# Kernel optimization log

Hardware: AMD Instinct MI355X
Metric: run time of the kernel (lower is better)

The kernel has to match this reference:

```python
"""One inference step of a 2-layer hybrid decoder. Every layer uses parallel head groups
(Mamba-2 SSD | mLSTM | RG-LRU) that read the same adaLN-modulated RMSNorm input and are merged
by one output projection, followed by an adaLN-modulated squared-ReLU MLP. The prompt group and
the sample group share the same weights.

Inputs:
  x_prompt (BATCH, SEQ, D_MODEL), x_sample (DEC_BATCH, DEC_SEQ, D_MODEL)
  c_prompt (BATCH, D_MODEL), c_sample (DEC_BATCH, D_MODEL)
  state_ssm      (DEPTH, DEC_BATCH, SSD_HEADS, SSD_HEAD_DIM, SSD_STATE)
  state_ssd_conv (DEPTH, DEC_BATCH, CONV_W-1, SSD_CONV_DIM)   last pre-conv x/B/C rows
  state_mlstm_c  (DEPTH, DEC_BATCH, ML_HEADS, ML_HEAD_DIM, ML_HEAD_DIM)  stabilised C (value x key)
  state_mlstm_n  (DEPTH, DEC_BATCH, ML_HEADS, ML_HEAD_DIM)   stabilised normaliser
  state_mlstm_m  (DEPTH, DEC_BATCH, ML_HEADS)                running-max stabiliser (log scale)
  state_lru_h    (DEPTH, DEC_BATCH, LRU_WIDTH)
  state_lru_conv (DEPTH, DEC_BATCH, CONV_W-1, LRU_WIDTH)      last pre-conv RG-LRU input rows
  then per-layer weights (leading DEPTH axis) and final_norm_w (D_MODEL,).
Output tuple (16 arrays):
  y_prompt (BATCH, SEQ, D_MODEL), y_sample (DEC_BATCH, DEC_SEQ, D_MODEL),
  prompt states ssm, ssd_conv, mlstm_c, mlstm_n, mlstm_m, lru_h, lru_conv (shapes as above with BATCH),
  sample states ssm, ssd_conv, mlstm_c, mlstm_n, mlstm_m, lru_h, lru_conv (shapes as above, DEC_BATCH).
"""
import math
import jax, jax.numpy as jnp
from jax import lax

D_MODEL = 1024
BATCH = 8
SEQ = 2048
DEPTH = 2
DEC_BATCH = 128
DEC_SEQ = 8
PAST_LEN = 16384

MIX_WIDTH = 2 * D_MODEL
SSD_WIDTH = MIX_WIDTH // 2
SSD_HEAD_DIM = 64
SSD_HEADS = SSD_WIDTH // SSD_HEAD_DIM
SSD_GROUPS = 2
SSD_HPG = SSD_HEADS // SSD_GROUPS
SSD_STATE = 128
SSD_CONV_DIM = SSD_WIDTH + 2 * SSD_GROUPS * SSD_STATE
ML_WIDTH = MIX_WIDTH // 4
ML_HEADS = 4
ML_HEAD_DIM = ML_WIDTH // ML_HEADS
LRU_WIDTH = MIX_WIDTH // 4
LRU_BLOCKS = 4
LRU_BLOCK_DIM = LRU_WIDTH // LRU_BLOCKS
LRU_C = 8.0
CONV_W = 4
CHUNK = 128
D_FF = 4 * D_MODEL
EPS = 1e-6
IN_SEGMENTS = (SSD_WIDTH, SSD_CONV_DIM, SSD_HEADS, ML_WIDTH, ML_WIDTH, ML_WIDTH, ML_WIDTH, ML_HEADS, ML_HEADS, LRU_WIDTH, LRU_WIDTH)
IN_DIM = sum(IN_SEGMENTS)


def _split_points():
    pts, acc = [], 0
    for s in IN_SEGMENTS[:-1]:
        acc += s
        pts.append(acc)
    return pts


def rmsnorm(x, w):
    xf = x.astype(jnp.float32)
    return xf * lax.rsqrt(jnp.mean(xf * xf, axis=-1, keepdims=True) + EPS) * w.astype(jnp.float32)


def causal_conv(x, buf, w, b):
    T = x.shape[1]
    xpad = jnp.concatenate([buf.astype(jnp.float32), x], axis=1)
    w = w.astype(jnp.float32)
    out = b.astype(jnp.float32) + xpad[:, 0:T] * w[0]
    for j in range(1, CONV_W):
        out = out + xpad[:, j:j + T] * w[j]
    return out, xpad[:, xpad.shape[1] - (CONV_W - 1):]


def causal_mask(L):
    i = jnp.arange(L)
    return i[:, None] >= i[None, :]


def to_chunks(a, L):
    return a.reshape((a.shape[0], a.shape[1] // L, L) + a.shape[2:]).swapaxes(0, 1)


def from_chunks(a):
    a = a.swapaxes(0, 1)
    return a.reshape((a.shape[0], a.shape[1] * a.shape[2]) + a.shape[3:])


def ssd_chunked(x, dt, a, bm, cm, s0):
    L = math.gcd(x.shape[1], CHUNK)
    mask = causal_mask(L)[None, :, :, None, None]

    def step(s, inp):
        xc, dtc, bc, cc = inp
        cum = jnp.cumsum(dtc * a, axis=1)
        decay = jnp.exp(jnp.where(mask, cum[:, :, None] - cum[:, None, :], -jnp.inf))
        att = jnp.einsum('btgn,bsgn->btsg', cc, bc)[..., None] * decay
        xdt = xc * dtc[..., None]
        y = (jnp.einsum('btsge,bsgep->btgep', att, xdt)
             + jnp.einsum('btgn,bgepn->btgep', cc, s) * jnp.exp(cum)[..., None])
        xend = xdt * jnp.exp(cum[:, -1:] - cum)[..., None]
        s = jnp.exp(cum[:, -1])[..., None, None] * s + jnp.einsum('bsgn,bsgep->bgepn', bc, xend)
        return s, y

    s, ys = lax.scan(step, s0, tuple(to_chunks(t, L) for t in (x, dt, bm, cm)))
    return from_chunks(ys), s


def mlstm_chunked(q, k, v, ig, lf, c0, n0, m0):
    L = math.gcd(q.shape[1], CHUNK)
    mask = causal_mask(L)[None, :, :, None]

    def step(carry, inp):
        c, n, m = carry
        qc, kc, vc, ic, fc = inp
        bc = jnp.cumsum(fc, axis=1)
        dmat = jnp.where(mask, bc[:, :, None] - bc[:, None, :] + ic[:, None, :], -jnp.inf)
        g = bc + m[:, None]
        mt = jnp.maximum(g, jnp.max(dmat, axis=2))
        w = jnp.exp(dmat - mt[:, :, None]) * jnp.einsum('bthd,bshd->btsh', qc, kc)
        inter = jnp.exp(g - mt)
        num = jnp.einsum('btsh,bshd->bthd', w, vc) + inter[..., None] * jnp.einsum('bhvd,bthd->bthv', c, qc)
        den = jnp.sum(w, axis=2) + inter * jnp.einsum('bhd,bthd->bth', n, qc)
        hout = num / jnp.maximum(jnp.abs(den), jnp.exp(-mt))[..., None]
        m_new = mt[:, -1]
        w_end = jnp.exp(bc[:, -1:] - bc + ic - m_new[:, None])
        dc = jnp.exp(bc[:, -1] + m - m_new)
        c = dc[..., None, None] * c + jnp.einsum('bshv,bshd->bhvd', vc * w_end[..., None], kc)
        n = dc[..., None] * n + jnp.einsum('bsh,bshd->bhd', w_end, kc)
        return (c, n, m_new), hout

    (c, n, m), hs = lax.scan(step, (c0, n0, m0), tuple(to_chunks(t, L) for t in (q, k, v, ig, lf)))
    return from_chunks(hs), c, n, m


def block_diag(x, w):
    b, T = x.shape[0], x.shape[1]
    xb = x.reshape(b, T, LRU_BLOCKS, LRU_BLOCK_DIM)
    return jnp.einsum('btkc,kcd->btkd', xb, w.astype(jnp.float32)).reshape(b, T, LRU_WIDTH)


def lru_scan(a, u, h0):
    u = u.at[:, 0].add(a[:, 0] * h0)

    def combine(left, right):
        return left[0] * right[0], right[0] * left[1] + right[1]

    _, hs = lax.associative_scan(combine, (a, u), axis=1)
    return hs, hs[:, -1]


def mixer(h, l, P, st, start_pos):
    f32 = jnp.float32
    b, T = h.shape[0], h.shape[1]
    ssm0, sconv0, mc0, mn0, mm0, lh0, lconv0 = (s.astype(f32) for s in st)
    u = jnp.matmul(h, P['w_in'][l]).astype(f32)
    z, xbc, dt_raw, q, k, v, o, ig, fg, xr, gr = jnp.split(u, _split_points(), axis=-1)

    xbc, sconv = causal_conv(xbc, sconv0, P['ssd_conv_w'][l], P['ssd_conv_b'][l])
    xbc = jax.nn.silu(xbc)
    xs, bm, cm = jnp.split(xbc, [SSD_WIDTH, SSD_WIDTH + SSD_GROUPS * SSD_STATE], axis=-1)
    dt = jax.nn.softplus(dt_raw + P['ssd_dt_bias'][l].astype(f32))
    a = -jnp.exp(P['ssd_a_log'][l].astype(f32))
    y, ssm = ssd_chunked(
        xs.reshape(b, T, SSD_GROUPS, SSD_HPG, SSD_HEAD_DIM),
        dt.reshape(b, T, SSD_GROUPS, SSD_HPG),
        a.reshape(SSD_GROUPS, SSD_HPG),
        bm.reshape(b, T, SSD_GROUPS, SSD_STATE),
        cm.reshape(b, T, SSD_GROUPS, SSD_STATE),
        ssm0.reshape(b, SSD_GROUPS, SSD_HPG, SSD_HEAD_DIM, SSD_STATE))
    y = y.reshape(b, T, SSD_WIDTH) + xs * jnp.repeat(P['ssd_d'][l].astype(f32), SSD_HEAD_DIM)
    y_ssd = rmsnorm(y * jax.nn.silu(z), P['ssd_norm_w'][l])
    ssm = ssm.reshape(b, SSD_HEADS, SSD_HEAD_DIM, SSD_STATE)

    hd = (b, T, ML_HEADS, ML_HEAD_DIM)
    hm, mc, mn, mm = mlstm_chunked(
        q.reshape(hd), k.reshape(hd) * (ML_HEAD_DIM ** -0.5), v.reshape(hd),
        ig + P['ml_i_bias'][l].astype(f32),
        jax.nn.log_sigmoid(fg + P['ml_f_bias'][l].astype(f32)),
        mc0, mn0, mm0)
    y_ml = rmsnorm(hm, P['ml_norm_w'][l].reshape(ML_HEADS, ML_HEAD_DIM)).reshape(b, T, ML_WIDTH) * jax.nn.sigmoid(o)

    xr, lconv = causal_conv(xr, lconv0, P['lru_conv_w'][l], P['lru_conv_b'][l])
    r = jax.nn.sigmoid(block_diag(xr, P['lru_wa'][l]) + P['lru_ba'][l].astype(f32))
    i = jax.nn.sigmoid(block_diag(xr, P['lru_wx'][l]) + P['lru_bx'][l].astype(f32))
    log_a = -LRU_C * r * jax.nn.softplus(-P['lru_lambda'][l].astype(f32))
    pos = start_pos + jnp.arange(T)
    mult = jnp.where((pos == 0)[None, :, None], 1.0, jnp.sqrt(-jnp.expm1(2.0 * log_a)))
    hr, lh = lru_scan(jnp.exp(log_a), mult * i * xr, lh0)
    y_lru = hr * jax.nn.gelu(gr)

    ycat = jnp.concatenate([y_ssd, y_ml, y_lru], axis=-1).astype(h.dtype)
    out = jnp.matmul(ycat, P['w_out'][l])
    return out, (ssm, sconv, mc, mn, mm, lh, lconv)


def zero_states(b):
    z = lambda s: jnp.zeros(s, jnp.float32)
    return (z((DEPTH, b, SSD_HEADS, SSD_HEAD_DIM, SSD_STATE)),
            z((DEPTH, b, CONV_W - 1, SSD_CONV_DIM)),
            z((DEPTH, b, ML_HEADS, ML_HEAD_DIM, ML_HEAD_DIM)),
            z((DEPTH, b, ML_HEADS, ML_HEAD_DIM)),
            z((DEPTH, b, ML_HEADS)),
            z((DEPTH, b, LRU_WIDTH)),
            z((DEPTH, b, CONV_W - 1, LRU_WIDTH)))


def trunk(x, c, states, P, start_pos):
    f32 = jnp.float32
    new = [[] for _ in states]
    cs = jax.nn.silu(c.astype(f32))
    for l in range(DEPTH):
        mod = jnp.matmul(cs, P['ada_w'][l].astype(f32)) + P['ada_b'][l].astype(f32)
        sh1, sc1, g1, sh2, sc2, g2 = (m[:, None, :] for m in jnp.split(mod, 6, axis=-1))
        hn = (rmsnorm(x, P['norm1_w'][l]) * (1.0 + sc1) + sh1).astype(x.dtype)
        mix, st_new = mixer(hn, l, P, tuple(s[l] for s in states), start_pos)
        x = (x.astype(f32) + g1 * mix.astype(f32)).astype(x.dtype)
        hn = (rmsnorm(x, P['norm2_w'][l]) * (1.0 + sc2) + sh2).astype(x.dtype)
        ff = jnp.matmul(jnp.square(jax.nn.relu(jnp.matmul(hn, P['mlp_up'][l]))), P['mlp_down'][l])
        x = (x.astype(f32) + g2 * ff.astype(f32)).astype(x.dtype)
        for lst, s in zip(new, st_new):
            lst.append(s)
    y = rmsnorm(x, P['final_norm_w']).astype(x.dtype)
    return y, tuple(jnp.stack(lst) for lst in new)


def setup_inputs(seed: int = 0) -> dict:
    key = jax.random.key(seed)
    ks = iter(jax.random.split(key, 48))
    f32 = jnp.float32

    def nrm(shape, scale):
        return scale * jax.random.normal(next(ks), shape, f32)

    def unif(shape, lo, hi):
        return jax.random.uniform(next(ks), shape, f32, lo, hi)

    dt0 = jnp.exp(unif((DEPTH, SSD_HEADS), math.log(1e-3), math.log(1e-1)))
    lam_a = unif((DEPTH, LRU_WIDTH), 0.9, 0.999)
    return {
        'x_prompt': nrm((BATCH, SEQ, D_MODEL), 1.0),
        'x_sample': nrm((DEC_BATCH, DEC_SEQ, D_MODEL), 1.0),
        'c_prompt': nrm((BATCH, D_MODEL), 1.0),
        'c_sample': nrm((DEC_BATCH, D_MODEL), 1.0),
        'state_ssm': nrm((DEPTH, DEC_BATCH, SSD_HEADS, SSD_HEAD_DIM, SSD_STATE), 0.1),
        'state_ssd_conv': nrm((DEPTH, DEC_BATCH, CONV_W - 1, SSD_CONV_DIM), 1.0),
        'state_mlstm_c': nrm((DEPTH, DEC_BATCH, ML_HEADS, ML_HEAD_DIM, ML_HEAD_DIM), 0.1),
        'state_mlstm_n': nrm((DEPTH, DEC_BATCH, ML_HEADS, ML_HEAD_DIM), 0.1),
        'state_mlstm_m': nrm((DEPTH, DEC_BATCH, ML_HEADS), 1.0),
        'state_lru_h': nrm((DEPTH, DEC_BATCH, LRU_WIDTH), 0.5),
        'state_lru_conv': nrm((DEPTH, DEC_BATCH, CONV_W - 1, LRU_WIDTH), 1.0),
        'ada_w': nrm((DEPTH, D_MODEL, 6 * D_MODEL), D_MODEL ** -0.5),
        'ada_b': nrm((DEPTH, 6 * D_MODEL), 0.01),
        'norm1_w': 1.0 + nrm((DEPTH, D_MODEL), 0.01),
        'norm2_w': 1.0 + nrm((DEPTH, D_MODEL), 0.01),
        'w_in': nrm((DEPTH, D_MODEL, IN_DIM), D_MODEL ** -0.5),
        'ssd_conv_w': nrm((DEPTH, CONV_W, SSD_CONV_DIM), CONV_W ** -0.5),
        'ssd_conv_b': nrm((DEPTH, SSD_CONV_DIM), 0.01),
        'ssd_dt_bias': dt0 + jnp.log(-jnp.expm1(-dt0)),
        'ssd_a_log': jnp.log(unif((DEPTH, SSD_HEADS), 1.0, 16.0)),
        'ssd_d': 1.0 + nrm((DEPTH, SSD_HEADS), 0.1),
        'ssd_norm_w': 1.0 + nrm((DEPTH, SSD_WIDTH), 0.01),
        'ml_i_bias': nrm((DEPTH, ML_HEADS), 0.1),
        'ml_f_bias': jnp.linspace(3.0, 6.0, ML_HEADS, dtype=f32)[None, :] + nrm((DEPTH, ML_HEADS), 0.1),
        'ml_norm_w': 1.0 + nrm((DEPTH, ML_WIDTH), 0.01),
        'lru_conv_w': nrm((DEPTH, CONV_W, LRU_WIDTH), CONV_W ** -0.5),
        'lru_conv_b': nrm((DEPTH, LRU_WIDTH), 0.01),
        'lru_wa': nrm((DEPTH, LRU_BLOCKS, LRU_BLOCK_DIM, LRU_BLOCK_DIM), LRU_BLOCK_DIM ** -0.5),
        'lru_ba': nrm((DEPTH, LRU_WIDTH), 0.01),
        'lru_wx': nrm((DEPTH, LRU_BLOCKS, LRU_BLOCK_DIM, LRU_BLOCK_DIM), LRU_BLOCK_DIM ** -0.5),
        'lru_bx': nrm((DEPTH, LRU_WIDTH), 0.01),
        'lru_lambda': jnp.log(lam_a) - jnp.log1p(-lam_a),
        'w_out': nrm((DEPTH, MIX_WIDTH, D_MODEL), MIX_WIDTH ** -0.5),
        'mlp_up': nrm((DEPTH, D_MODEL, D_FF), D_MODEL ** -0.5),
        'mlp_down': nrm((DEPTH, D_FF, D_MODEL), D_FF ** -0.5),
        'final_norm_w': 1.0 + nrm((D_MODEL,), 0.01),
    }


def reference(x_prompt, x_sample, c_prompt, c_sample,
              state_ssm, state_ssd_conv, state_mlstm_c, state_mlstm_n, state_mlstm_m,
              state_lru_h, state_lru_conv,
              ada_w, ada_b, norm1_w, norm2_w, w_in,
              ssd_conv_w, ssd_conv_b, ssd_dt_bias, ssd_a_log, ssd_d, ssd_norm_w,
              ml_i_bias, ml_f_bias, ml_norm_w,
              lru_conv_w, lru_conv_b, lru_wa, lru_ba, lru_wx, lru_bx, lru_lambda,
              w_out, mlp_up, mlp_down, final_norm_w):
    P = dict(ada_w=ada_w, ada_b=ada_b, norm1_w=norm1_w, norm2_w=norm2_w, w_in=w_in,
             ssd_conv_w=ssd_conv_w, ssd_conv_b=ssd_conv_b, ssd_dt_bias=ssd_dt_bias,
             ssd_a_log=ssd_a_log, ssd_d=ssd_d, ssd_norm_w=ssd_norm_w,
             ml_i_bias=ml_i_bias, ml_f_bias=ml_f_bias, ml_norm_w=ml_norm_w,
             lru_conv_w=lru_conv_w, lru_conv_b=lru_conv_b, lru_wa=lru_wa, lru_ba=lru_ba,
             lru_wx=lru_wx, lru_bx=lru_bx, lru_lambda=lru_lambda,
             w_out=w_out, mlp_up=mlp_up, mlp_down=mlp_down, final_norm_w=final_norm_w)
    y_prompt, (p_ssm, p_sconv, p_mc, p_mn, p_mm, p_lh, p_lconv) = trunk(
        x_prompt, c_prompt, zero_states(x_prompt.shape[0]), P, 0)
    y_sample, (s_ssm, s_sconv, s_mc, s_mn, s_mm, s_lh, s_lconv) = trunk(
        x_sample, c_sample,
        (state_ssm, state_ssd_conv, state_mlstm_c, state_mlstm_n, state_mlstm_m, state_lru_h, state_lru_conv),
        P, PAST_LEN)
    return (y_prompt, y_sample,
            p_ssm, p_sconv, p_mc, p_mn, p_mm, p_lh, p_lconv,
            s_ssm, s_sconv, s_mc, s_mn, s_mm, s_lh, s_lconv)
```

## Files before the change

### kernel.hip

```cpp
#include <hip/hip_runtime.h>
#include <cstdio>
#include <cstdint>
namespace pg8 {
#define PG8_LAS __attribute__((address_space(3)))
typedef unsigned short bf16_t;
typedef short bf16x8 __attribute__((ext_vector_type(8)));
typedef float f32x4 __attribute__((ext_vector_type(4)));
typedef unsigned u32x4 __attribute__((ext_vector_type(4)));
constexpr int BM = 256, BK = 64, HALF = 128, HTB = HALF * BK * 2  , STAGE_BYTES = 8 * HTB, NXCD = 8, WGM = 8;

__host__ __device__ __forceinline__ int lds_byte(int r, int c) { const int st = (r >> 4) * 2 + (c >> 5), rr = r & 15, cc = c & 31, ob = rr * 64 + cc * 2; return st * 1024 + (ob ^ (((ob >> 9) & 1) << 5)); }
__host__ __device__ __forceinline__ void stage_rc(int b, int& R, int& C) { const int st = b / 1024, sb = b % 1024, swz = sb ^ (((sb >> 9) & 1) << 5); R = (st >> 1) * 16 + swz / 64; C = (st & 1) * 32 + (swz % 64) / 2; }
__host__ __device__ __forceinline__ int perm32(int rho) { const int n = rho >> 4, i = rho & 15; return 8 * (i >> 2) + 4 * n + (i & 3); }

struct Unit { int pm, pn, k0, nt, flags; };
struct Gemm { const bf16_t* A; const bf16_t* Bt; int M, N, K; };

struct StaticOrder {
    int nM, nN, nwg, G, c;
    __host__ __device__ void init(int M, int N, int G_, int c_) { nM = M / BM; nN = N / BM; nwg = nM * nN; G = G_; c = c_; }
    __host__ __device__ bool next(int i, Unit& u) const {
        const long L = (long)i * G + c; if (L >= nwg) return false;
        int wgid = (int)L; { const int q = nwg / NXCD, r = nwg % NXCD, xcd = wgid % NXCD, off = wgid / NXCD; wgid = (xcd < r ? xcd * (q + 1) : r * (q + 1) + (xcd - r) * q) + off; }
        const int nig = WGM * nN, gid = wgid / nig, fm = gid * WGM, gsz = (nM - fm) < WGM ? (nM - fm) : WGM;
        u.pm = fm + ((wgid % nig) % gsz); u.pn = (wgid % nig) / gsz; u.k0 = 0; u.nt = 0; u.flags = 0; return true;
    }
    __device__ __forceinline__ void a_ready(const Unit&) const {}
    __device__ __forceinline__ void done(const Unit&) const {}
};

__device__ __forceinline__ unsigned cvt_pk_bf16(float lo, float hi) { unsigned r; asm volatile("v_cvt_pk_bf16_f32 %0, %1, %2" : "=v"(r) : "v"(lo), "v"(hi)); return r; }

template <int ACT> struct EpiBf16 {
    static constexpr bool PERM = true, AFTER_DRAIN = false, MIDK = false;
    bf16_t* O; int ldc;
    __device__ __forceinline__ bool deferred(const Unit&) const { return false; }
    __device__ __forceinline__ void fused(const f32x4 (&)[2][2][4][2], const Unit&, int, int, int, int, PG8_LAS unsigned char*, int, int) const {}
    __device__ __forceinline__ void operator()(const f32x4 (&acc)[2][2][4][2], const Unit& u, int wr, int wc, int fr, int fq) const {
        const int row0 = u.pm * BM + wr * 64 + fr; const int col0 = u.pn * BM + wc * 32 + 8 * fq;
#pragma unroll
        for (int ai = 0; ai < 2; ++ai)
#pragma unroll
            for (int m = 0; m < 4; ++m) { bf16_t* rowp = O + (size_t)(row0 + ai * HALF + m * 16) * ldc + col0;
#pragma unroll
                for (int bj = 0; bj < 2; ++bj) { f32x4 v0 = acc[ai][bj][m][0], v1 = acc[ai][bj][m][1];
                    if (ACT == 1) {
#pragma unroll
                        for (int e = 0; e < 4; ++e) { const float a0 = fmaxf(v0[e], 0.f), a1 = fmaxf(v1[e], 0.f); v0[e] = a0 * a0; v1[e] = a1 * a1; } }
                    u32x4 w; w.x = cvt_pk_bf16(v0[0], v0[1]); w.y = cvt_pk_bf16(v0[2], v0[3]); w.z = cvt_pk_bf16(v1[0], v1[1]); w.w = cvt_pk_bf16(v1[2], v1[3]);
                    *(u32x4*)(rowp + bj * HALF) = w; } }
    }
};
template <bool MIDK_> struct EpiResid {
    static constexpr bool PERM = false, AFTER_DRAIN = false, MIDK = MIDK_;
    const float* xp; const float* xs; float* out; const float* gate; const float* ssq; int midk_kt; float inv_n, eps;
    __device__ __forceinline__ bool deferred(const Unit&) const { return false; }
    __device__ __forceinline__ void fused(const f32x4 (&)[2][2][4][2], const Unit&, int, int, int, int, PG8_LAS unsigned char*, int, int) const {}
    __device__ __forceinline__ void operator()(const f32x4 (&acc)[2][2][4][2], const Unit& u, int wr, int wc, int fr, int fq) const {
        const int col0 = u.pn * BM + wc * 32 + 4 * fq, row00 = u.pm * BM + wr * 64 + fr;
        const int mr = row00 < 16384 ? (row00 >> 11) : 8 + ((row00 - 16384) >> 3); const float* gp = gate + (size_t)mr * 6144;
        f32x4 g4[2][2], xa[2][2], xb[2][2];
#pragma unroll
        for (int bj = 0; bj < 2; ++bj)
#pragma unroll
            for (int n = 0; n < 2; ++n) g4[bj][n] = *(const f32x4*)(gp + col0 + bj * HALF + n * 16);
        auto ldx = [&](int k, f32x4 (&x)[2][2]) { const int row = row00 + (k >> 2) * HALF + (k & 3) * 16; const float* xin = row < 16384 ? xp + (size_t)row * 1024 : xs + (size_t)(row - 16384) * 1024;
#pragma unroll
            for (int bj = 0; bj < 2; ++bj)
#pragma unroll
                for (int n = 0; n < 2; ++n) x[bj][n] = *(const f32x4*)(xin + col0 + bj * HALF + n * 16); };
        auto stx = [&](int k, const f32x4 (&x)[2][2]) { const int ai = k >> 2, m = k & 3, row = row00 + ai * HALF + m * 16; float* op = out + (size_t)row * 1024;
#pragma unroll
            for (int bj = 0; bj < 2; ++bj)
#pragma unroll
                for (int n = 0; n < 2; ++n) *(f32x4*)(op + col0 + bj * HALF + n * 16) = x[bj][n] + g4[bj][n] * acc[ai][bj][m][n]; };
        ldx(0, xa);
#pragma unroll
        for (int k = 0; k < 8; k += 2) { ldx(k + 1, xb); stx(k, xa); asm volatile("" ::: "memory"); if (k + 2 < 8) ldx(k + 2, xa); stx(k + 1, xb); asm volatile("" ::: "memory"); }
    }
};
template <bool MIDK_> struct EpiAtomic {
    static constexpr bool PERM = false, AFTER_DRAIN = false, MIDK = MIDK_;
    float* out; const float* gate; const float* ssq; int midk_kt; float inv_n, eps;
    __device__ __forceinline__ bool deferred(const Unit&) const { return true; }
    __device__ __forceinline__ void operator()(const f32x4 (&)[2][2][4][2], const Unit&, int, int, int, int) const {}
    __device__ __forceinline__ void fused(const f32x4 (&acc)[2][2][4][2], const Unit& u, int wr, int wc, int fr, int fq, PG8_LAS unsigned char* lds, int wid, int lane) const {
#pragma unroll
        for (int ai = 0; ai < 2; ++ai) {
#pragma unroll
            for (int m = 0; m < 4; ++m) { const int row = wr * 64 + m * 16 + fr;
#pragma unroll
                for (int bj = 0; bj < 2; ++bj)
#pragma unroll
                    for (int n = 0; n < 2; ++n) { const int chunk = (bj * HALF + wc * 32 + n * 16 + 4 * fq) >> 2; *(PG8_LAS f32x4*)(lds + row * 1024 + ((chunk ^ (row & 15)) << 4)) = acc[ai][bj][m][n]; } }
            asm volatile("s_waitcnt lgkmcnt(0)" ::: "memory"); __builtin_amdgcn_s_barrier(); asm volatile("" ::: "memory");
#pragma unroll
            for (int hb = 0; hb < 2; ++hb) {
                const int grow0 = u.pm * BM + ai * HALF + wid * 16 + 8 * hb; const int mr = grow0 < 16384 ? (grow0 >> 11) : 8 + ((grow0 - 16384) >> 3);
                const float* gp = gate + (size_t)mr * 6144 + u.pn * BM; float gv[4];
#pragma unroll
                for (int j = 0; j < 4; ++j) gv[j] = gp[lane + 64 * j];
#pragma unroll
                for (int r8 = 0; r8 < 8; ++r8) { const int row = wid * 16 + 8 * hb + r8; float* op = out + (size_t)(grow0 + r8) * 1024 + u.pn * BM;
#pragma unroll
                    for (int j = 0; j < 4; ++j) { const int col = lane + 64 * j; const float v = *(const PG8_LAS float*)(lds + row * 1024 + (((col >> 2) ^ (row & 15)) << 4) + (col & 3) * 4);
                        __hip_atomic_fetch_add(op + col, gv[j] * v, __ATOMIC_RELAXED, __HIP_MEMORY_SCOPE_AGENT); } } }
            asm volatile("s_waitcnt lgkmcnt(0)" ::: "memory"); __builtin_amdgcn_s_barrier(); asm volatile("" ::: "memory");
        }
    }
};
struct SampleSplitOrder {
    int nN, c, ntk, SPLIT, midk_kt;
    __device__ void init(int N, int K, int c_, int split, int midk) { nN = N / BM; c = c_; ntk = K / BK; SPLIT = split; midk_kt = midk; }
    __device__ bool next(int i, Unit& u) const {
        if (i != 0 || c >= 4 * nN * SPLIT) return false;
        const int tile = c / SPLIT, sp = c % SPLIT; u.pm = 64 + tile / nN; u.pn = tile % nN; u.nt = ntk / SPLIT; u.k0 = sp * u.nt; u.flags = (u.k0 + u.nt <= midk_kt) ? 2 : 0; return true;
    }
    __device__ __forceinline__ void a_ready(const Unit&) const {}
    __device__ __forceinline__ void done(const Unit&) const {}
};
struct MidkOrder {
    StaticOrder P; int ntk, midk_kt;
    __device__ void init(int M, int N, int K, int G_, int c_, int midk) { P.init(M, N, G_, c_); ntk = K / BK; midk_kt = midk; }
    __device__ bool next(int i, Unit& u) const {
        if (!P.next(i >> 1, u)) return false;
        if (i & 1) { u.k0 = midk_kt; u.nt = ntk - midk_kt; u.flags = 0; } else { u.k0 = 0; u.nt = midk_kt; u.flags = 1; }
        return true;
    }
    __device__ __forceinline__ void a_ready(const Unit&) const {}
    __device__ __forceinline__ void done(const Unit&) const {}
};
template <class Epi, class Sched, bool ALIGN_EPI = false, bool SP2 = false>
__device__ __forceinline__ void gemm_phase(PG8_LAS unsigned char* lds, const Gemm g, const Sched& S, const Epi& E, int tid_in) {
    int tid_ = tid_in; asm volatile("" : "+v"(tid_));
    const int tid = tid_, wid = __builtin_amdgcn_readfirstlane(tid >> 6), lane = tid & 63, wr = wid >> 2, wc = wid & 3, fr = lane & 15, fq = lane >> 4;
    const int K = g.K; int nt = K / BK;
    unsigned voffA[2], voffB[2];
#pragma unroll
    for (int i = 0; i < 2; ++i) { int R, C; stage_rc(tid * 16 + i * 8192, R, C); const int Rb = Epi::PERM ? ((R & ~31) + perm32(R & 31)) : R;
        voffA[i] = (unsigned)(R * K + C) * 2u; voffB[i] = (unsigned)(Rb * K + C) * 2u; }
    const size_t kstep = (size_t)(BK * 2);
    const size_t hstep = (size_t)HALF * K * 2;
    const size_t tstep = 2 * hstep;
    const unsigned ldsw = (unsigned)wid * 1024u;
    const int aoff = lds_byte(wr * 64 + fr, fq * 8), boff = lds_byte(wc * 32 + fr, fq * 8);
#define PG8_SA(b, h) (((b) * 2 + (h)) * HTB)
#define PG8_SB(b, h) ((4 + (b) * 2 + (h)) * HTB)
#define PG8_STAGE(bufoff, gbase, voff) do { _Pragma("unroll") for (int _i = 0; _i < 2; ++_i) \
        __builtin_amdgcn_global_load_lds((const unsigned*)((const char*)(gbase) + (voff)[_i]), (PG8_LAS unsigned*)(lds + (bufoff) + ldsw + _i * 8192), 16, 0, 0); } while (0)
#define PG8_LDA(dst, b, h) do { _Pragma("unroll") for (int m = 0; m < 4; ++m) _Pragma("unroll") for (int k = 0; k < 2; ++k) dst[m][k] = *(const PG8_LAS bf16x8*)(lds + PG8_SA(b, h) + aoff + m * 2048 + k * 1024); } while (0)
#define PG8_LDB(dst, b, h) do { _Pragma("unroll") for (int n = 0; n < 2; ++n) _Pragma("unroll") for (int k = 0; k < 2; ++k) dst[n][k] = *(const PG8_LAS bf16x8*)(lds + PG8_SB(b, h) + boff + n * 2048 + k * 1024); } while (0)
#define PG8_MMA(ai, bj, At, Bt) do { __builtin_amdgcn_s_setprio(1); _Pragma("unroll") for (int m = 0; m < 4; ++m) _Pragma("unroll") for (int n = 0; n < 2; ++n) _Pragma("unroll") for (int k = 0; k < 2; ++k) \
        acc[ai][bj][m][n] = __builtin_amdgcn_mfma_f32_16x16x32_bf16(Bt[n][k], At[m][k], acc[ai][bj][m][n], 0, 0, 0); __builtin_amdgcn_s_setprio(0); } while (0)
#define PG8_WAIT_V(n) asm volatile("s_waitcnt vmcnt(" #n ")" ::: "memory")
#define PG8_WAIT_L(n) asm volatile("s_waitcnt lgkmcnt(" #n ")" ::: "memory")
#define PG8_BAR __builtin_amdgcn_s_barrier()
#define PG8_SCHED __builtin_amdgcn_sched_barrier(0)
    Unit cur, nxt; int ui = 0;
    if (!S.next(0, cur)) return;
    PG8_LAS float* rsb = (PG8_LAS float*)(lds + STAGE_BYTES + 1024);
#define PG8_RS_UNIT(u_) do { if constexpr (Epi::MIDK) { const int r_ = tid >> 1, hh_ = tid & 1; const float* sp_ = E.ssq + ((size_t)(u_).pm * BM + r_) * 16 + hh_ * 8; \
// ... 82 lines not shown
#pragma unroll
                    for (int n = 0; n < 2; ++n) acc[a][b][m][n] = (f32x4){0.f, 0.f, 0.f, 0.f};
        }
        cur = nxt; cA = nA; cB = nB; ++ui; nt = cur.nt ? cur.nt : K / BK;
        if (!partial) {
        if constexpr (Epi::MIDK) { PG8_RS_UNIT(cur); }
        if constexpr (ALIGN_EPI) { if (wr == 1) PG8_BAR; }
        }
    }
    PG8_WAIT_V(0);
    if constexpr (!ALIGN_EPI) { if (wr == 0) PG8_BAR; }
    PG8_BAR;
    if constexpr (Epi::AFTER_DRAIN) { E.fused(acc, cur, wr, wc, fr, fq, lds, wid, lane); S.done(cur); }
    else { if (E.deferred(cur)) E.fused(acc, cur, wr, wc, fr, fq, lds, wid, lane); }
#undef PG8_RS_UNIT
#undef PG8_RS_APPLY
#undef PG8_SA
#undef PG8_SB
#undef PG8_STAGE
#undef PG8_LDA
#undef PG8_LDB
#undef PG8_MMA
#undef PG8_WAIT_V
#undef PG8_WAIT_L
#undef PG8_BAR
#undef PG8_SCHED
}
}

#ifndef SSD2PASS
#define SSD2PASS 0
#endif
#ifndef SSD2F
#define SSD2F 0
#endif
#ifndef MERGEB
#define MERGEB 1
#endif
#ifndef MK_ONE
#define MK_ONE 1
#endif
constexpr int DM = 1024, NB_P = 8, SEQ_P = 2048, NB_S = 128, SEQ_S = 8, DEPTH = 2;
constexpr int MP = NB_P * SEQ_P, MS = NB_S * SEQ_S, MT = MP + MS;
constexpr int IN_DIM = 5656, NU = 5632, NG = 24, DFF = 4096, MIXW = 2048, CONVD = 1536, LRUW = 512;
constexpr int MODLD = 6144, MODROWS = 160;
constexpr float EPS = 1e-6f;
constexpr int UC_Z = 0, UC_XBC = 1024, UC_Q = 2560, UC_K = 3072, UC_V = 3584, UC_O = 4096, UC_XR = 4608, UC_GR = 5120;
constexpr size_t O_YP = 0, O_YS = O_YP + (size_t)MP * DM;
constexpr size_t O_P_SSM = O_YS + (size_t)MS * DM, O_P_SCONV = O_P_SSM + (size_t)DEPTH * NB_P * 16 * 64 * 128, O_P_MC = O_P_SCONV + (size_t)DEPTH * NB_P * 3 * CONVD,
                 O_P_MN = O_P_MC + (size_t)DEPTH * NB_P * 4 * 128 * 128, O_P_MM = O_P_MN + (size_t)DEPTH * NB_P * 4 * 128, O_P_LH = O_P_MM + (size_t)DEPTH * NB_P * 4,
                 O_P_LCONV = O_P_LH + (size_t)DEPTH * NB_P * LRUW;
constexpr size_t O_S_SSM = O_P_LCONV + (size_t)DEPTH * NB_P * 3 * LRUW, O_S_SCONV = O_S_SSM + (size_t)DEPTH * NB_S * 16 * 64 * 128, O_S_MC = O_S_SCONV + (size_t)DEPTH * NB_S * 3 * CONVD,
                 O_S_MN = O_S_MC + (size_t)DEPTH * NB_S * 4 * 128 * 128, O_S_MM = O_S_MN + (size_t)DEPTH * NB_S * 4 * 128, O_S_LH = O_S_MM + (size_t)DEPTH * NB_S * 4,
                 O_S_LCONV = O_S_LH + (size_t)DEPTH * NB_S * LRUW, O_END = O_S_LCONV + (size_t)DEPTH * NB_S * 3 * LRUW;
static_assert(O_END == 73253952, "output size");
constexpr size_t MiB = 1u << 20;
constexpr size_t WS_CTL = 0, CTL_ZERO_BYTES = 131072;
constexpr size_t WS_WG = 1 * MiB, WS_MOD = 2 * MiB, WS_WIN = 10 * MiB, WS_WOUT = 32 * MiB, WS_WUP = 40 * MiB, WS_WDN = 56 * MiB;
constexpr size_t WS_GATES = 72 * MiB, WS_SSQ = 74 * MiB, WS_HN = 76 * MiB, WS_XW = 110 * MiB, WS_YCAT = 178 * MiB, WS_YZ = 246 * MiB, WS_U = 315 * MiB, WS_END = 503 * MiB;
constexpr size_t WS_HID = WS_U;
static_assert(WS_U + (size_t)MT * NU * 2 <= WS_END && (size_t)MT * DFF * 2 <= (size_t)MT * NU * 2 && WS_MOD + (size_t)DEPTH * MODROWS * MODLD * 4 <= WS_WIN, "ws map");
static_assert((size_t)DEPTH * NU * DM * 2 == WS_WOUT - WS_WIN && (size_t)MT * DM * 2 == WS_XW - WS_HN && (size_t)MT * DM * 4 == WS_YCAT - WS_XW && (size_t)MT * MIXW * 2 == WS_YZ - WS_YCAT, "ws map 2");
constexpr int CW_Q = 64;
constexpr int CW_BAR = 4096;
constexpr int CW_FLAG2 = 16384;
constexpr int CW_FLAG = 8192;
static_assert((CW_FLAG + 64 * 128) <= CW_FLAG2 && (CW_FLAG2 + 16 * 512) * 4 <= (int)CTL_ZERO_BYTES, "flags inside the per-call memset");
constexpr int RING_BYTES = 131072, LDS_BYTES = 147456, MISC_OFF = LDS_BYTES - 128, LDSCTL_OFF = MISC_OFF;
constexpr int NWAVES = 8, NTHR = 512;

#define GAS __attribute__((address_space(1)))
#define LAS __attribute__((address_space(3)))
typedef unsigned short bf16;
typedef unsigned v4u __attribute__((ext_vector_type(4)));
typedef unsigned v2u __attribute__((ext_vector_type(2)));
typedef float f32x4 __attribute__((ext_vector_type(4)));
typedef float f32x16 __attribute__((ext_vector_type(16)));
#define LDS_WAIT() asm volatile("s_waitcnt lgkmcnt(0)" ::: "memory")
#define LBAR() do { asm volatile("s_waitcnt lgkmcnt(0)" ::: "memory"); __builtin_amdgcn_s_barrier(); asm volatile("" ::: "memory"); } while (0)
__device__ __forceinline__ float bf2f(bf16 h) { return __uint_as_float((unsigned)h << 16); }
typedef short bf16x8 __attribute__((ext_vector_type(8)));
__device__ __forceinline__ float lo_bf(unsigned u) { return __uint_as_float(u << 16); }
__device__ __forceinline__ float hi_bf(unsigned u) { return __uint_as_float(u & 0xffff0000u); }
__device__ __forceinline__ float wave_sum(float v) {
#pragma unroll
    for (int o = 1; o < 64; o <<= 1) v += __shfl_xor(v, o);
    return v;
}
__device__ __forceinline__ float fexp(float x) { return __builtin_amdgcn_exp2f(x * 1.4426950408889634f); }
__device__ __forceinline__ float frcp(float x) { return __builtin_amdgcn_rcpf(x); }
__device__ __forceinline__ float sigmoidf_(float x) { return frcp(1.f + fexp(-x)); }
__device__ __forceinline__ float siluf_(float x) { return x * frcp(1.f + fexp(-x)); }
__device__ __forceinline__ float softplusf_(float x) { return fmaxf(x, 0.f) + 0.6931471805599453f * __builtin_amdgcn_logf(1.f + fexp(-fabsf(x))); }
__device__ __forceinline__ float gelu_tanhf_(float x) { const float u = 0.7978845608028654f * (x + 0.044715f * x * x * x); return 0.5f * x * (2.f - 2.f * frcp(fexp(2.f * u) + 1.f)); }
typedef float f32x2_t __attribute__((ext_vector_type(2))); typedef __bf16 bf16x2_t __attribute__((ext_vector_type(2)));
__device__ __forceinline__ unsigned pk2(float lo, float hi) { f32x2_t v = {lo, hi}; bf16x2_t b = __builtin_convertvector(v, bf16x2_t); return __builtin_bit_cast(unsigned, b); }
__device__ __forceinline__ unsigned f2bf(float f) { return pk2(f, 0.f) & 0xffffu; }
__device__ __forceinline__ int modrow(int row) { return row < MP ? (row >> 11) : NB_P + ((row - MP) >> 3); }

#define XB_TMO      128
#define XB_XCNT(j)  (256  + 64 * (j))
#define XB_XSUB(j)  (1280 + 64 * (j))
#define XB_XGEN(j)  (2304 + 64 * (j))
#define XB_TOP      3328
#define XB_TOPGEN   3392
#define XCD_BAR_WORDS 3456
#define XB_SPIN_CAP (1u << 18)
__device__ __forceinline__ unsigned xb_ld(unsigned* p)              { return __hip_atomic_load(p, __ATOMIC_RELAXED, __HIP_MEMORY_SCOPE_AGENT); }
__device__ __forceinline__ unsigned xb_add(unsigned* p, unsigned v) { return __hip_atomic_fetch_add(p, v, __ATOMIC_RELAXED, __HIP_MEMORY_SCOPE_AGENT); }
__device__ __forceinline__ unsigned xb_xcc_id() { return (unsigned)__builtin_amdgcn_s_getreg((3 << 11) | 20) & 0xFu; }
#define XB_SPIN(cond, bar) do { unsigned _sp = 0; while (cond) { __builtin_amdgcn_s_sleep(1); \
    if ((++_sp & 255u) == 0u) { if (xb_ld(&(bar)[XB_TMO])) break; if (_sp > XB_SPIN_CAP) { atomicAdd(&(bar)[XB_TMO], 1u); break; } } } } while (0)
struct XcdBarrier { unsigned* bar; unsigned x; volatile LAS unsigned* st; };
__device__ __forceinline__ XcdBarrier xcd_barrier_post(unsigned* bar, volatile LAS unsigned* st, int tid) {
    XcdBarrier b; b.bar = bar; b.x = xb_xcc_id(); b.st = st;
    if (tid == 0) (void)xb_add(&bar[XB_XCNT(b.x)], 1u);
    return b;
}
__device__ __forceinline__ void xcd_barrier_complete(unsigned* bar, unsigned x, unsigned& nloc, unsigned& nx) {
    const unsigned G = gridDim.x * gridDim.y * gridDim.z;
    unsigned sum, cnt, mine, sp = 0u;
    for (;;) {
        sum = 0u; cnt = 0u; mine = 0u;
#pragma unroll
        for (unsigned j = 0; j < 16; ++j) { const unsigned c = xb_ld(&bar[XB_XCNT(j)]); sum += c; cnt += (c > 0u) ? 1u : 0u; mine = (j == x) ? c : mine; }
        if (sum == G) break;
        __builtin_amdgcn_s_sleep(1);
        if ((++sp & 255u) == 0u) { if (xb_ld(&bar[XB_TMO])) break; if (sp > XB_SPIN_CAP) { atomicAdd(&bar[XB_TMO], 1u); break; } }
    }
    nloc = mine > 0u ? mine : 1u; nx = cnt > 0u ? cnt : 1u;
}
__device__ __forceinline__ void xcd_barrier(const XcdBarrier& b, int tid) {
    asm volatile("s_waitcnt vmcnt(0)" ::: "memory");
    __syncthreads();
    if (tid == 0) {
        unsigned* bar = b.bar;
        __builtin_amdgcn_s_waitcnt(0);
        unsigned nloc = b.st[0], nx = b.st[1];
        if (nloc == 0u) { xcd_barrier_complete(bar, b.x, nloc, nx); b.st[0] = nloc; b.st[1] = nx; }
        const unsigned old = xb_add(&bar[XB_XSUB(b.x)], 1u);
        const unsigned gen = old / nloc;
        if (old + 1u == (gen + 1u) * nloc) {
            __builtin_amdgcn_fence(__ATOMIC_RELEASE, "agent");
            asm volatile("s_waitcnt vmcnt(0)" ::: "memory");
            const unsigned og = xb_add(&bar[XB_TOP], 1u);
            const unsigned tg = og / nx;
            if (og + 1u == (tg + 1u) * nx) xb_add(&bar[XB_TOPGEN], 1u);
            else XB_SPIN(xb_ld(&bar[XB_TOPGEN]) == tg, bar);
            __builtin_amdgcn_fence(__ATOMIC_ACQUIRE, "agent");
            xb_add(&bar[XB_XGEN(b.x)], 1u);
            asm volatile("s_waitcnt vmcnt(0)" ::: "memory");
        } else {
            XB_SPIN(xb_ld(&bar[XB_XGEN(b.x)]) == gen, bar);
            __builtin_amdgcn_fence(__ATOMIC_ACQUIRE, "agent");
            asm volatile("s_waitcnt vmcnt(0)" ::: "memory");
        }
    }
    __syncthreads();
}

struct Args { const float* in[36]; float* out; unsigned char* ws; int ph_lo, ph_hi; };
enum { I_XP = 0, I_XS, I_CP, I_CS, I_SSM, I_SCONV, I_MC, I_MN, I_MM, I_LH, I_LCONV, I_ADAW, I_ADAB, I_N1W, I_N2W, I_WIN, I_SCW, I_SCB, I_DTB, I_ALOG, I_SSD_D, I_SNW,
       I_MIB, I_MFB, I_MNW, I_LCW, I_LCB, I_LWA, I_LBA, I_LWX, I_LBX, I_LLAM, I_WOUT, I_WUP, I_WDN, I_FNW };
struct Frame { LAS unsigned char* lds; int tid, lane, wave, G; };
typedef const __attribute__((address_space(4))) unsigned char* kargp_t;
__device__ __forceinline__ const float* INP(int i) { asm volatile("" : "+s"(i)); return *(const float* const __attribute__((address_space(4)))*)((kargp_t)__builtin_amdgcn_kernarg_segment_ptr() + 8 * i); }
__device__ __forceinline__ float* OUTP() { int o = 288; asm volatile("" : "+s"(o)); return *(float* const __attribute__((address_space(4)))*)((kargp_t)__builtin_amdgcn_kernarg_segment_ptr() + o); }
__device__ __forceinline__ unsigned char* WSP(size_t off) { int o = 296; asm volatile("" : "+s"(o)); unsigned char* w = *(unsigned char* const __attribute__((address_space(4)))*)((kargp_t)__builtin_amdgcn_kernarg_segment_ptr() + o); return w + off; }
static_assert(offsetof(Args, out) == 288 && offsetof(Args, ws) == 296, "kernarg layout");
#define P_CTL   ((unsigned*)WSP(WS_CTL))
#define P_WG    ((float*)WSP(WS_WG))
#define P_MOD   ((float*)WSP(WS_MOD))
#define P_WINT  ((bf16*)WSP(WS_WIN))
#define P_WOUTT ((bf16*)WSP(WS_WOUT))
#define P_WUPT  ((bf16*)WSP(WS_WUP))
#define P_WDNT  ((bf16*)WSP(WS_WDN))
#define P_GATES ((float*)WSP(WS_GATES))
#define P_SSQ   ((float*)WSP(WS_SSQ))
#define P_HN    ((bf16*)WSP(WS_HN))
#define P_XW    ((float*)WSP(WS_XW))
#define P_YCAT  ((bf16*)WSP(WS_YCAT))
#define P_YZ    ((float*)WSP(WS_YZ))
#define P_CIN   ((bf16*)WSP(WS_YZ))
#define P_NIN   ((float*)WSP(WS_YZ + 32 * MiB))
#define P_MLG   ((float*)WSP(WS_YZ + 33 * MiB))
#define P_BCA   ((bf16*)WSP(WS_YZ + 34 * MiB))
#define P_U     ((bf16*)WSP(WS_U))
#define P_HID   ((bf16*)WSP(WS_HID))

__device__ __forceinline__ void transpose_item(const float* W, int ldw, int ncs, bf16* WT, int K, int n0, int k0, LAS float* scr, int lane) {
    f32x4 v[8];
#pragma unroll
    for (int i = 0; i < 8; ++i) v[i] = *(const f32x4*)(W + (size_t)(k0 + 8 * i + (lane >> 3)) * ldw + ncs + 4 * (lane & 7));
#pragma unroll
    for (int i = 0; i < 8; ++i) { LAS float* s = scr + (8 * i + (lane >> 3)) * 33 + 4 * (lane & 7); s[0] = v[i].x; s[1] = v[i].y; s[2] = v[i].z; s[3] = v[i].w; }
    LDS_WAIT(); asm volatile("" ::: "memory");
    const int c = lane & 7;
#pragma unroll
    for (int j = 0; j < 4; ++j) { const int n = (lane >> 3) + 8 * j; const LAS float* s = scr + (8 * c) * 33 + n;
        v4u o; o.x = pk2(s[0 * 33], s[1 * 33]); o.y = pk2(s[2 * 33], s[3 * 33]); o.z = pk2(s[4 * 33], s[5 * 33]); o.w = pk2(s[6 * 33], s[7 * 33]);
        *(GAS v4u*)(WT + (size_t)(n0 + n) * K + k0 + 8 * c) = o; }
    LDS_WAIT(); asm volatile("" ::: "memory");
}
constexpr int CI_IN = 16 * 176, CI_OUT = 32 * 32, CI_UP = 16 * 128, CI_DN = 64 * 32, CI_L = CI_IN + CI_OUT + CI_UP + CI_DN, CONV_EARLY = CI_IN, CONV_ALL = DEPTH * CI_L;
__device__ __forceinline__ void convert_item(Frame& F, int it) {
    LAS float* scr = (LAS float*)(F.lds + F.wave * 16384);
    const int l = it / CI_L; int r = it % CI_L;
    if (r < CI_IN) { const int kb = r / 176, nb = r % 176, n0 = nb * 32, ncs = n0 + (n0 >= 2560 ? 16 : 0) + (n0 >= 4608 ? 8 : 0);
        transpose_item(INP(I_WIN) + (size_t)l * 1024 * IN_DIM, IN_DIM, ncs, P_WINT + (size_t)l * NU * 1024, 1024, n0, kb * 64, scr, F.lane); return; } r -= CI_IN;
    if (r < CI_OUT) { const int kb = r / 32, nb = r % 32; transpose_item(INP(I_WOUT) + (size_t)l * MIXW * DM, DM, nb * 32, P_WOUTT + (size_t)l * DM * MIXW, MIXW, nb * 32, kb * 64, scr, F.lane); return; } r -= CI_OUT;
    if (r < CI_UP) { const int kb = r / 128, nb = r % 128; transpose_item(INP(I_WUP) + (size_t)l * DM * DFF, DFF, nb * 32, P_WUPT + (size_t)l * DFF * DM, DM, nb * 32, kb * 64, scr, F.lane); return; } r -= CI_UP;
    { const int kb = r / 32, nb = r % 32; transpose_item(INP(I_WDN) + (size_t)l * DFF * DM, DM, nb * 32, P_WDNT + (size_t)l * DM * DFF, DFF, nb * 32, kb * 64, scr, F.lane); }
}
__device__ __forceinline__ void p0_prologue(Frame& F) {
    const float* c_p = INP(I_CP); const float* c_s = INP(I_CS); const float* ada_w = INP(I_ADAW); const float* ada_b = INP(I_ADAB);
    constexpr int ASTR = 2064;
    static_assert(2 * 32 * ASTR <= MISC_OFF && RING_BYTES + 2048 <= MISC_OFF, "mod A images / GEMM rs table fit below MISC");
    LAS unsigned char* ahi = F.lds; LAS unsigned char* alo = F.lds + 32 * ASTR;
    for (int it = blockIdx.x; it < DEPTH * 5 * 24; it += F.G) {
        const int rb = it % 5, cg = (it / 5) % 24, l = it / 120;
        for (int idx = F.tid; idx < 32 * 512; idx += NTHR) { const int rr = idx >> 9, k = 2 * (idx & 511), r = rb * 32 + rr;
            const float* cp = r < NB_P ? c_p + r * 1024 + k : c_s + (r - NB_P) * 1024 + k; float v0 = 0.f, v1 = 0.f;
            if (r < NB_P + NB_S) { v0 = siluf_(cp[0]); v1 = siluf_(cp[1]); }
            const unsigned h2 = pk2(v0, v1); *(LAS unsigned*)(ahi + rr * ASTR + k * 2) = h2; *(LAS unsigned*)(alo + rr * ASTR + k * 2) = pk2(v0 - lo_bf(h2), v1 - hi_bf(h2)); }
        __syncthreads();
        const int j0 = cg * 256 + F.wave * 32; const float* wl = ada_w + (size_t)l * 1024 * MODLD + j0 + (F.lane & 31) + (size_t)(8 * (F.lane >> 5)) * MODLD;
        f32x16 acc; for (int r = 0; r < 16; ++r) acc[r] = 0.f;
        const int aoff = (F.lane & 31) * ASTR + (F.lane >> 5) * 16;
#pragma unroll 4
        for (int ks = 0; ks < 64; ++ks) {
            float wv[8];
#pragma unroll
            for (int jj = 0; jj < 8; ++jj) wv[jj] = wl[(size_t)(ks * 16 + jj) * MODLD];
            const bf16x8 ah = *(const LAS bf16x8*)(ahi + aoff + ks * 32), al = *(const LAS bf16x8*)(alo + aoff + ks * 32);
            v4u bh, bl;
#pragma unroll
            for (int e = 0; e < 4; ++e) { const unsigned h2 = pk2(wv[2 * e], wv[2 * e + 1]); bh[e] = h2; bl[e] = pk2(wv[2 * e] - lo_bf(h2), wv[2 * e + 1] - hi_bf(h2)); }
            const bf16x8 bhf = __builtin_bit_cast(bf16x8, bh), blf = __builtin_bit_cast(bf16x8, bl);
            acc = __builtin_amdgcn_mfma_f32_32x32x16_bf16(ah, bhf, acc, 0, 0, 0); acc = __builtin_amdgcn_mfma_f32_32x32x16_bf16(al, bhf, acc, 0, 0, 0); acc = __builtin_amdgcn_mfma_f32_32x32x16_bf16(ah, blf, acc, 0, 0, 0); }
        const int col = j0 + (F.lane & 31); const float bb = ada_b[l * MODLD + col];
#pragma unroll
        for (int r = 0; r < 16; ++r) { const int row = rb * 32 + (r & 3) + 8 * (r >> 2) + 4 * (F.lane >> 5); P_MOD[((size_t)l * MODROWS + row) * MODLD + col] = acc[r] + bb; }
        __syncthreads();
    }
    { const float* w_in = INP(I_WIN);
      for (int idx = blockIdx.x * NTHR + F.tid; idx < DEPTH * NG * 1024; idx += F.G * NTHR) { const int k = idx & 1023, j = (idx >> 10) % NG, l = idx / (NG * 1024);
          const int col = j < 16 ? 2560 + j : 4624 + (j - 16); P_WG[idx] = w_in[((size_t)l * 1024 + k) * IN_DIM + col]; } }
    for (int it = blockIdx.x * NWAVES + F.wave; it < CONV_EARLY; it += F.G * NWAVES) convert_item(F, it);
}

template <bool GATESP>
__device__ __forceinline__ void norm_phase(Frame& F, int l, int which) {
    LAS float* wg = (LAS float*)F.lds;
    if (GATESP) { for (int i = F.tid; i < NG * 1024 / 4; i += NTHR) ((LAS f32x4*)wg)[i] = ((const f32x4*)(P_WG + (size_t)l * NG * 1024))[i]; __syncthreads(); }
    const int gw = blockIdx.x * NWAVES + F.wave, NGW = F.G * NWAVES;
    const float* nwp = (which == 1 ? INP(I_N1W) : INP(I_N2W)) + l * DM;
    f32x4 nw4[4];
#pragma unroll
    for (int j = 0; j < 4; ++j) nw4[j] = *(const f32x4*)(nwp + 4 * F.lane + 256 * j);
    constexpr int RPW = GATESP ? 2 : 1;
    const bool first = (which == 1 && l == 0);
    constexpr bool PFMOD = !GATESP;
    f32x4 xn[RPW][4], shn[RPW][4], scn[RPW][4];
    auto load_mod = [&](int row0) {
#pragma unroll
        for (int rr = 0; rr < RPW; ++rr) { const float* mrow = P_MOD + ((size_t)l * MODROWS + modrow(row0 + rr)) * MODLD + (which == 1 ? 0 : 3072);
#pragma unroll
            for (int j = 0; j < 4; ++j) { shn[rr][j] = *(const f32x4*)(mrow + 4 * F.lane + 256 * j); scn[rr][j] = *(const f32x4*)(mrow + 1024 + 4 * F.lane + 256 * j); } }
    };
    auto load_rows = [&](int row0) {
#pragma unroll
        for (int rr = 0; rr < RPW; ++rr) { const int row = row0 + rr;
            const float* xrow = first ? (row < MP ? INP(I_XP) + (size_t)row * DM : INP(I_XS) + (size_t)(row - MP) * DM) : P_XW + (size_t)row * DM;
#pragma unroll
            for (int j = 0; j < 4; ++j) xn[rr][j] = *((const f32x4*)xrow + F.lane + 64 * j); }
        if (PFMOD) load_mod(row0);
    };
    if (gw * RPW < MT) load_rows(gw * RPW);
    for (int row0 = gw * RPW; row0 < MT; row0 += NGW * RPW) {
        f32x4 va[4], vb[4];
        f32x4 xv[RPW][4], shv[RPW][4], scv[RPW][4];
        if (!PFMOD) load_mod(row0);
#pragma unroll
        for (int rr = 0; rr < RPW; ++rr)
#pragma unroll
            for (int j = 0; j < 4; ++j) { xv[rr][j] = xn[rr][j]; shv[rr][j] = shn[rr][j]; scv[rr][j] = scn[rr][j]; }
        if (row0 + NGW * RPW < MT) load_rows(row0 + NGW * RPW);
#pragma unroll
        for (int rr = 0; rr < RPW; ++rr) { const int row = row0 + rr; f32x4 v[4]; float s = 0.f;
#pragma unroll
            for (int j = 0; j < 4; ++j) { v[j] = xv[rr][j]; s += (v[j].x * v[j].x + v[j].y * v[j].y) + (v[j].z * v[j].z + v[j].w * v[j].w); }
            const float rstd = rsqrtf(wave_sum(s) * (1.f / DM) + EPS);
            if (first && row >= MP) { f32x4* xo = (f32x4*)(P_XW + (size_t)row * DM) + F.lane;
#pragma unroll
                for (int j = 0; j < 4; ++j) xo[64 * j] = v[j]; }
            unsigned long long* o8 = (unsigned long long*)(P_HN + (size_t)row * DM) + F.lane;
#pragma unroll
            for (int j = 0; j < 4; ++j) { v[j] = v[j] * rstd * nw4[j] * (scv[rr][j] + 1.f) + shv[rr][j];
                o8[64 * j] = (unsigned long long)pk2(v[j].x, v[j].y) | ((unsigned long long)pk2(v[j].z, v[j].w) << 32);
                if (rr == 0) va[j] = v[j]; else vb[j] = v[j]; } }
        if (GATESP) {
            const bool b5 = F.lane & 32, b4 = F.lane & 16, b3 = F.lane & 8, b2 = F.lane & 4;
            float p[NG];
#pragma unroll
            for (int g = 0; g < NG; ++g) { float a0 = 0.f, a1 = 0.f;
#pragma unroll
                for (int j = 0; j < 4; ++j) { const f32x4 w4 = *(const LAS f32x4*)(wg + g * 1024 + 4 * F.lane + 256 * j);
                    a0 += (va[j].x * w4.x + va[j].y * w4.y) + (va[j].z * w4.z + va[j].w * w4.w); a1 += (vb[j].x * w4.x + vb[j].y * w4.y) + (vb[j].z * w4.z + vb[j].w * w4.w); }
                const float send = b5 ? a0 : a1, keep = b5 ? a1 : a0; p[g] = keep + __shfl_xor(send, 32); }
            float q[12], r6[6], s3[3];
#pragma unroll
            for (int g = 0; g < 12; ++g) { const float send = b4 ? p[g] : p[g + 12], keep = b4 ? p[g + 12] : p[g]; q[g] = keep + __shfl_xor(send, 16); }
#pragma unroll
            for (int g = 0; g < 6; ++g) { const float send = b3 ? q[g] : q[g + 6], keep = b3 ? q[g + 6] : q[g]; r6[g] = keep + __shfl_xor(send, 8); }
#pragma unroll
            for (int g = 0; g < 3; ++g) { const float send = b2 ? r6[g] : r6[g + 3], keep = b2 ? r6[g + 3] : r6[g]; float s = keep + __shfl_xor(send, 4);
                s += __shfl_xor(s, 2); s += __shfl_xor(s, 1); s3[g] = s; }
            if ((F.lane & 3) == 0) { float* go = P_GATES + (size_t)(row0 + (b5 ? 1 : 0)) * NG + (b4 ? 12 : 0) + (b3 ? 6 : 0) + (b2 ? 3 : 0); go[0] = s3[0]; go[1] = s3[1]; go[2] = s3[2]; }
        }
    }
}
__device__ __forceinline__ void final_norm_phase(Frame& F) {
    const int gw = blockIdx.x * NWAVES + F.wave, NGW = F.G * NWAVES; const float* nw = INP(I_FNW);
    f32x4 nw4[4], xn[4];
#pragma unroll
    for (int j = 0; j < 4; ++j) nw4[j] = *(const f32x4*)(nw + 4 * F.lane + 256 * j);
    if (gw < MT) {
#pragma unroll
        for (int j = 0; j < 4; ++j) xn[j] = *((const f32x4*)(P_XW + (size_t)gw * DM) + F.lane + 64 * j); }
    for (int row = gw; row < MT; row += NGW) {
        f32x4* o = (f32x4*)(OUTP() + (size_t)row * DM) + F.lane;
        f32x4 v[4]; float s = 0.f;
#pragma unroll
        for (int j = 0; j < 4; ++j) { v[j] = xn[j]; s += (v[j].x * v[j].x + v[j].y * v[j].y) + (v[j].z * v[j].z + v[j].w * v[j].w); }
        if (row + NGW < MT) {
#pragma unroll
            for (int j = 0; j < 4; ++j) xn[j] = *((const f32x4*)(P_XW + (size_t)(row + NGW) * DM) + F.lane + 64 * j); }
        const float rstd = rsqrtf(wave_sum(s) * (1.f / DM) + EPS);
#pragma unroll
        for (int j = 0; j < 4; ++j) o[64 * j] = v[j] * rstd * nw4[j];
    }
}
__device__ __forceinline__ void yscale_phase(Frame& F, int l) {
    const int gw = blockIdx.x * NWAVES + F.wave, NGW = F.G * NWAVES; const float* nw = INP(I_SNW) + l * 1024;
    for (int row = gw; row < MT; row += NGW) {
        float s = P_SSQ[(size_t)row * 16 + (F.lane & 15)];
        s += __shfl_xor(s, 1); s += __shfl_xor(s, 2); s += __shfl_xor(s, 4); s += __shfl_xor(s, 8);
        const float rs = rsqrtf(s * (1.f / 1024.f) + EPS);
        const f32x4* yr = (const f32x4*)(P_YZ + (size_t)row * 1024) + F.lane; unsigned long long* o8 = (unsigned long long*)(P_YCAT + (size_t)row * MIXW) + F.lane;
#pragma unroll
        for (int j = 0; j < 4; ++j) { const f32x4 w4 = *(const f32x4*)(nw + 4 * F.lane + 256 * j); const f32x4 y = yr[64 * j] * rs * w4;
            o8[64 * j] = (unsigned long long)pk2(y.x, y.y) | ((unsigned long long)pk2(y.z, y.w) << 32); }
    }
}

__device__ __forceinline__ void ssd_item(Frame& F, int l, int grp, int b, int h) {
    const int T = grp ? SEQ_S : SEQ_P, rowbase = grp ? MP + b * SEQ_S : b * SEQ_P, Bn = grp ? NB_S : NB_P, g = h >> 3;
    const int tid = F.tid, p = tid >> 3, nq = tid & 7, n0 = nq * 16;
    LAS float* xs = (LAS float*)F.lds; LAS float* Bm = xs + 512; LAS float* Cm = Bm + 1024; LAS float* dts = Cm + 1024; LAS float* dAs = dts + 8; LAS float* ybuf = dAs + 8;
    float S[16];
    if (grp) { const float* sp = INP(I_SSM) + ((((size_t)l * NB_S + b) * 16 + h) * 64 + p) * 128 + n0;
#pragma unroll
        for (int j = 0; j < 16; ++j) S[j] = sp[j]; }
    else {
#pragma unroll
        for (int j = 0; j < 16; ++j) S[j] = 0.f; }
    const float a = -fexp(INP(I_ALOG)[l * 16 + h]), dtb = INP(I_DTB)[l * 16 + h], Dh = INP(I_SSD_D)[l * 16 + h];
    const float* cw = INP(I_SCW) + (size_t)l * 4 * CONVD; const float* cb = INP(I_SCB) + (size_t)l * CONVD;
    const float* hist = INP(I_SCONV) + ((size_t)l * NB_S + b) * 3 * CONVD;
    for (int t0 = 0; t0 < T; t0 += 8) {
#pragma unroll
        for (int j5 = 0; j5 < 5; ++j5) { const int idx = tid + NTHR * j5, ci = idx % 320, tt = idx / 320, t = t0 + tt;
            const int c = ci < 64 ? h * 64 + ci : (ci < 192 ? 1024 + g * 128 + (ci - 64) : 1280 + g * 128 + (ci - 192));
            float acc = cb[c];
#pragma unroll
            for (int j = 0; j < 4; ++j) { const int tp = t - 3 + j; float val;
                if (tp >= 0) val = bf2f(P_U[(size_t)(rowbase + tp) * NU + UC_XBC + c]); else val = grp ? hist[(tp + 3) * CONVD + c] : 0.f;
                acc += cw[j * CONVD + c] * val; }
            const float act = siluf_(acc);
            if (ci < 64) xs[tt * 64 + ci] = act; else if (ci < 192) Bm[tt * 128 + ci - 64] = act; else Cm[tt * 128 + ci - 192] = act; }
        if (tid < 8) { const float dt = softplusf_(P_GATES[(size_t)(rowbase + t0 + tid) * NG + h] + dtb); dts[tid] = dt; dAs[tid] = fexp(dt * a); }
        __syncthreads();
        for (int tt = 0; tt < 8; ++tt) {
            const float dt = dts[tt], dA = dAs[tt], xv = xs[tt * 64 + p], dx = dt * xv; float part = 0.f;
#pragma unroll
            for (int j = 0; j < 16; ++j) { S[j] = dA * S[j] + dx * Bm[tt * 128 + n0 + j]; part += Cm[tt * 128 + n0 + j] * S[j]; }
            part += __shfl_xor(part, 1); part += __shfl_xor(part, 2); part += __shfl_xor(part, 4);
            if (nq == 0) { const size_t row = (size_t)(rowbase + t0 + tt); const float y = part + Dh * xv, z = bf2f(P_U[row * NU + UC_Z + h * 64 + p]), yz = y * siluf_(z);
                P_YZ[row * 1024 + h * 64 + p] = yz; ybuf[tt * 64 + p] = yz; }
        }
        __syncthreads();
        if (tid < 8) { float s = 0.f; for (int q = 0; q < 64; ++q) { const float y = ybuf[tid * 64 + q]; s += y * y; } P_SSQ[(size_t)(rowbase + t0 + tid) * 16 + h] = s; }
    }
    { float* so = OUTP() + (grp ? O_S_SSM : O_P_SSM) + ((((size_t)l * Bn + b) * 16 + h) * 64 + p) * 128 + n0;
#pragma unroll
      for (int j = 0; j < 16; ++j) so[j] = S[j]; }
    if (h == 0) { float* co = OUTP() + (grp ? O_S_SCONV : O_P_SCONV) + ((size_t)l * Bn + b) * 3 * CONVD;
        for (int idx = tid; idx < 3 * CONVD; idx += NTHR) { const int j = idx / CONVD, c = idx % CONVD; co[idx] = bf2f(P_U[(size_t)(rowbase + T - 3 + j) * NU + UC_XBC + c]); } }
    __syncthreads();
}
__device__ __forceinline__ void mlstm_item(Frame& F, int l, int grp, int b, int h) {
    const int T = grp ? SEQ_S : SEQ_P, rowbase = grp ? MP + b * SEQ_S : b * SEQ_P, Bn = grp ? NB_S : NB_P;
    const int tid = F.tid, v = tid >> 2, dq = tid & 3, d0 = dq * 32;
    LAS float* q = (LAS float*)F.lds; LAS float* k = q + 1024; LAS float* vv = k + 1024; LAS float* oo = vv + 1024; LAS float* igs = oo + 1024; LAS float* lfs = igs + 8; LAS float* hbuf = lfs + 8;
    float c[32], nn[32], m;
    if (grp) { const float* cp = INP(I_MC) + ((((size_t)l * NB_S + b) * 4 + h) * 128 + v) * 128 + d0; const float* np = INP(I_MN) + (((size_t)l * NB_S + b) * 4 + h) * 128 + d0;
#pragma unroll
        for (int j = 0; j < 32; ++j) { c[j] = cp[j]; nn[j] = np[j]; }
        m = INP(I_MM)[((size_t)l * NB_S + b) * 4 + h]; }
    else {
#pragma unroll
        for (int j = 0; j < 32; ++j) { c[j] = 0.f; nn[j] = 0.f; }
        m = 0.f; }
    const float ib = INP(I_MIB)[l * 4 + h], fb = INP(I_MFB)[l * 4 + h];
    const float* nw = INP(I_MNW) + l * 512 + h * 128;
    for (int t0 = 0; t0 < T; t0 += 8) {
#pragma unroll
        for (int j8 = 0; j8 < 8; ++j8) { const int idx = tid + NTHR * j8, arr = idx >> 10, tt = (idx >> 7) & 7, d = idx & 127;
            float val = bf2f(P_U[(size_t)(rowbase + t0 + tt) * NU + UC_Q + arr * 512 + h * 128 + d]); if (arr == 1) val *= 0.08838834764831845f;
            q[idx] = val; }
// ... 88 lines not shown
          for (int e = 0; e < 2; ++e) cwx[j][e] = cw[j * CONVD + colx - UC_XBC + e];
#pragma unroll
      for (int e = 0; e < 2; ++e) cbx[e] = cb[colx - UC_XBC + e]; }
    struct Pre { unsigned rx[7], rb[8], rc[8]; v4u rz; };
    Pre PA, PB;
    const rsrc_t ru = U_RSRC(); const rsrc_t ryz = mk_rsrc(P_YCAT, (unsigned)((size_t)MT * MIXW * 2)); const rsrc_t rbca = mk_rsrc(P_BCA, (unsigned)((size_t)MP * 512 * 2));
    const int voffbc = (8 * gb * 512 + g * 128 + 2 * pb) * 2;
    const int voffx = (4 * gx * NU + colx) * 2, voffzt = (((tid >> 3) + 3) * NU + UC_Z + h * 64 + 8 * (tid & 7)) * 2;
    auto prefetch = [&](int c, Pre& P) {
        const int sb = (rowbase + c * L) * ROWB;
#pragma unroll
        for (int i = 0; i < 7; ++i) { P.rx[i] = __builtin_amdgcn_raw_buffer_load_b32(ru, voffx, sb + i * ROWB, 0); if (c == 0 && 4 * gx + i < 3) P.rx[i] = 0u; }
#pragma unroll
        for (int i = 0; i < 8; ++i) { P.rb[i] = __builtin_amdgcn_raw_buffer_load_b32(rbca, voffbc, (rowbase + c * L + i) * 1024, 0); P.rc[i] = __builtin_amdgcn_raw_buffer_load_b32(rbca, voffbc + 512, (rowbase + c * L + i) * 1024, 0); }
        P.rz = __builtin_amdgcn_raw_buffer_load_b128(ru, voffzt, sb, 0);
    };
    for (int c = w; c < NCH; c += NWAVES) {
        LAS float* gtw = (LAS float*)(lds + GT) + c * 256;
        const float dt = softplusf_(gates[(size_t)(rowbase + c * L + lane) * NG + h] + dtb); float x = dt * a;
#pragma unroll
        for (int o = 1; o < 64; o <<= 1) { const float y = __shfl_up(x, o); if (lane >= o) x += y; }
        const float cl = __shfl(x, 63);
        gtw[lane] = x; gtw[64 + lane] = dt; gtw[128 + lane] = fexp(cl - x) * dt; gtw[192 + lane] = fexp(x);
    }
    f32x16 S; for (int r = 0; r < 16; ++r) S[r] = 0.f;
    for (int i = tid; i < 17408 / 4; i += NTHR) ((LAS unsigned*)(lds + SBF))[i] = 0u;
    prefetch(0, PA); prefetch(1, PB);
    LBAR();
    const int ti = w >> 1, pj0 = 2 * (w & 1), pi = w >> 2, ni = w & 3, q4 = lane >> 4, c16 = lane & 15;
    const int voffz = ((ti * 16 + 4 * q4 + 3) * NU + UC_Z + h * 64 + pj0 * 16 + c16) * 2, voffy = ((ti * 16 + 4 * q4) * MIXW + h * 64 + pj0 * 16 + c16) * 2;
    const float nw0 = INP(I_SNW)[l * 1024 + h * 64 + pj0 * 16 + c16], nw1 = INP(I_SNW)[l * 1024 + h * 64 + (pj0 + 1) * 16 + c16];
    auto step = [&](int c, Pre& P) {
        const int t0 = c * L; const LAS float* gt = (const LAS float*)(lds + GT) + c * 256;
        { float o0[4], o1[4];
#pragma unroll
          for (int i = 0; i < 4; ++i) { float a0 = cbx[0], a1 = cbx[1];
#pragma unroll
              for (int j = 0; j < 4; ++j) { a0 += cwx[j][0] * lo_bf(P.rx[i + j]); a1 += cwx[j][1] * hi_bf(P.rx[i + j]); }
              o0[i] = siluf_(a0); o1[i] = siluf_(a1); }
          *(LAS v2u*)(lds + XST + (2 * px) * 144 + 8 * gx) = (v2u){pk2(o0[0], o0[1]), pk2(o0[2], o0[3])};
          *(LAS v2u*)(lds + XST + (2 * px + 1) * 144 + 8 * gx) = (v2u){pk2(o1[0], o1[1]), pk2(o1[2], o1[3])}; }
        { float o0[8], o1[8];
#pragma unroll
          for (int i = 0; i < 8; ++i) { *(LAS unsigned*)(lds + BS + (8 * gb + i) * 272 + 4 * pb) = P.rb[i]; *(LAS unsigned*)(lds + CS + (8 * gb + i) * 272 + 4 * pb) = P.rc[i];
              const float ws = gt[128 + 8 * gb + i]; o0[i] = lo_bf(P.rb[i]) * ws; o1[i] = hi_bf(P.rb[i]) * ws; }
          *(LAS v4u*)(lds + BST + (2 * pb) * 144 + 16 * gb) = (v4u){pk2(o0[0], o0[1]), pk2(o0[2], o0[3]), pk2(o0[4], o0[5]), pk2(o0[6], o0[7])};
          *(LAS v4u*)(lds + BST + (2 * pb + 1) * 144 + 16 * gb) = (v4u){pk2(o1[0], o1[1]), pk2(o1[2], o1[3]), pk2(o1[4], o1[5]), pk2(o1[6], o1[7])}; }
        *(LAS v4u*)(lds + ZS + (tid >> 3) * 144 + (tid & 7) * 16) = P.rz;
        if (c + 2 < NCH) prefetch(c + 2, P);
        LBAR();
        { f32x4 ga[2] = {{0.f, 0.f, 0.f, 0.f}, {0.f, 0.f, 0.f, 0.f}};
#pragma unroll
          for (int kk = 0; kk < 4; ++kk) { const bf16x8 af = frag16(lds + CS, 272, ti * 16, kk, lane);
#pragma unroll
              for (int jj = 0; jj < 2; ++jj) { const bf16x8 bfr = frag16(lds + BS, 272, (pj0 + jj) * 16, kk, lane); ga[jj] = __builtin_amdgcn_mfma_f32_16x16x32_bf16(af, bfr, ga[jj], 0, 0, 0); } }
          float ct[4];
#pragma unroll
          for (int r = 0; r < 4; ++r) ct[r] = gt[ti * 16 + 4 * q4 + r];
#pragma unroll
          for (int jj = 0; jj < 2; ++jj) { const int s = (pj0 + jj) * 16 + c16; const float cs = gt[s], ds = gt[64 + s];
#pragma unroll
              for (int r = 0; r < 4; ++r) { const int t = ti * 16 + 4 * q4 + r; const float v = s <= t ? ga[jj][r] * fexp(ct[r] - cs) * ds : 0.f;
                  *(LAS bf16*)(lds + MS + t * 144 + s * 2) = (bf16)f2bf(v); } } }
        LBAR();
        { f32x4 ya[2] = {{0.f, 0.f, 0.f, 0.f}, {0.f, 0.f, 0.f, 0.f}};
#pragma unroll
          for (int kk = 0; kk < 4; ++kk) { const bf16x8 af = frag16(lds + CS, 272, ti * 16, kk, lane);
#pragma unroll
              for (int jj = 0; jj < 2; ++jj) { const bf16x8 bfr = frag16(lds + SBF, 272, (pj0 + jj) * 16, kk, lane); ya[jj] = __builtin_amdgcn_mfma_f32_16x16x32_bf16(af, bfr, ya[jj], 0, 0, 0); } }
#pragma unroll
          for (int r = 0; r < 4; ++r) { const float e = gt[192 + ti * 16 + 4 * q4 + r]; ya[0][r] *= e; ya[1][r] *= e; }
#pragma unroll
          for (int kk = 0; kk < 2; ++kk) { const bf16x8 af = frag16(lds + MS, 144, ti * 16, kk, lane);
#pragma unroll
              for (int jj = 0; jj < 2; ++jj) { const bf16x8 bfr = frag16(lds + XST, 144, (pj0 + jj) * 16, kk, lane); ya[jj] = __builtin_amdgcn_mfma_f32_16x16x32_bf16(af, bfr, ya[jj], 0, 0, 0); } }
          float sq[4] = {0.f, 0.f, 0.f, 0.f};
#pragma unroll
          for (int jj = 0; jj < 2; ++jj) { const int p = (pj0 + jj) * 16 + c16; const v2u xv = *(const LAS v2u*)(lds + XST + p * 144 + (ti * 16 + 4 * q4) * 2);
              const float xs4[4] = {lo_bf(xv.x), hi_bf(xv.x), lo_bf(xv.y), hi_bf(xv.y)};
#pragma unroll
              for (int r = 0; r < 4; ++r) { const float y = ya[jj][r] + Dh * xs4[r], yz = y * siluf_(bf2f(*(const LAS bf16*)(lds + ZS + (ti * 16 + 4 * q4 + r) * 144 + p * 2)));
                  __builtin_amdgcn_raw_buffer_store_b16((bf16)f2bf(yz * (jj ? nw1 : nw0)), ryz, voffy + jj * 32, (rowbase + t0 + r) * (MIXW * 2), 0); sq[r] += yz * yz; } }
#pragma unroll
          for (int r = 0; r < 4; ++r) { float v = sq[r]; v += __shfl_xor(v, 1); v += __shfl_xor(v, 2); v += __shfl_xor(v, 4); v += __shfl_xor(v, 8);
              if (c16 == 0) ((LAS float*)(lds + SSQP))[(w & 1) * 64 + ti * 16 + 4 * q4 + r] = v; } }
        { const float dal = gt[192 + 63];
#pragma unroll
          for (int r = 0; r < 16; ++r) S[r] *= dal;
#pragma unroll
          for (int kk = 0; kk < 4; ++kk) { const bf16x8 af = frag32(lds + XST, 144, pi * 32, kk, lane); const bf16x8 bfr = frag32(lds + BST, 144, ni * 32, kk, lane);
              S = __builtin_amdgcn_mfma_f32_32x32x16_bf16(af, bfr, S, 0, 0, 0); } }
        LBAR();
#pragma unroll
        for (int r = 0; r < 16; ++r) *(LAS bf16*)(lds + SBF + (pi * 32 + crow32(r, lane >> 5)) * 272 + (ni * 32 + (lane & 31)) * 2) = (bf16)f2bf(S[r]);
        if (tid < 64) SSQ[(size_t)(rowbase + t0 + tid) * 16 + h] = ((LAS float*)(lds + SSQP))[tid] + ((LAS float*)(lds + SSQP))[64 + tid];
        };
    for (int c2 = 0; c2 < NCH; c2 += 2) { step(c2, PA); step(c2 + 1, PB); }
    { float* so = OUTP() + O_P_SSM + (((size_t)l * NB_P + b) * 16 + h) * 8192;
#pragma unroll
      for (int r = 0; r < 16; ++r) so[(pi * 32 + crow32(r, lane >> 5)) * 128 + ni * 32 + (lane & 31)] = S[r]; }
    if (h == 0) { float* co = OUTP() + O_P_SCONV + ((size_t)l * NB_P + b) * 3 * CONVD;
        for (int idx = tid; idx < 3 * CONVD; idx += NTHR) { const int j = idx / CONVD, cc = idx % CONVD; co[idx] = bf2f(U[(size_t)(rowbase + SEQ_P - 3 + j) * NU + UC_XBC + cc]); } }
    LBAR();
}

__device__ __forceinline__ void bca_prepass(Frame& F, int l) {
    const rsrc_t ru = U_RSRC(); v4u* bca = (v4u*)P_BCA;
    const float* cw = INP(I_SCW) + (size_t)l * 4 * CONVD + 1024; const float* cb = INP(I_SCB) + (size_t)l * CONVD + 1024;
    for (int unit = blockIdx.x * NTHR + F.tid; unit < (MP / 8) * 64; unit += F.G * NTHR) {
        const int rg = unit >> 6, ch = unit & 63, row0 = rg * 8; const bool head = (row0 & (SEQ_P - 1)) == 0;
        v4u r[11];
#pragma unroll
        for (int i = 0; i < 11; ++i) { r[i] = __builtin_amdgcn_raw_buffer_load_b128(ru, (UC_XBC + 1024 + 8 * ch) * 2, (row0 + i) * ROWB, 0); if (head && i < 3) r[i] = (v4u){0u, 0u, 0u, 0u}; }
        v4u o[8];
#pragma unroll
        for (int e2 = 0; e2 < 4; ++e2) { float w0[4], w1[4];
#pragma unroll
            for (int j = 0; j < 4; ++j) { w0[j] = cw[j * CONVD + 8 * ch + 2 * e2]; w1[j] = cw[j * CONVD + 8 * ch + 2 * e2 + 1]; }
            const float b0 = cb[8 * ch + 2 * e2], b1 = cb[8 * ch + 2 * e2 + 1];
#pragma unroll
            for (int i = 0; i < 8; ++i) { float a0 = b0, a1 = b1;
#pragma unroll
                for (int j = 0; j < 4; ++j) { const unsigned u = r[i + j][e2]; a0 += w0[j] * lo_bf(u); a1 += w1[j] * hi_bf(u); }
                o[i][e2] = pk2(siluf_(a0), siluf_(a1)); } }
#pragma unroll
        for (int i = 0; i < 8; ++i) bca[(size_t)(row0 + i) * 64 + ch] = o[i];
    }
}

__device__ __forceinline__ bf16* ssd_sin_ptr(int b, int h, int c) { bf16* base = b < 4 ? (bf16*)WSP(WS_YZ + 34 * MiB) : (bf16*)WSP(WS_HN); return base + ((size_t)((b & 3) * 16 + h) * 32 + c) * 8192; }
__device__ __forceinline__ void ssd_passA(Frame& F, int l, int b, int h) {
    constexpr int L = 64, NCH = SEQ_P / L;
    constexpr int BST = 0, XST = 18432, GT = 27648;
    const int tid = F.tid, lane = F.lane, w = F.wave, g = h >> 3, rowbase = b * SEQ_P;
    LAS unsigned char* lds = F.lds;
    const bf16* U = P_U; const float* gates = P_GATES;
    const float a = -fexp(INP(I_ALOG)[l * 16 + h]), dtb = INP(I_DTB)[l * 16 + h];
    const int px = tid & 31, gx = tid >> 5, pb = tid & 63, gb = tid >> 6;
    const int colx = UC_XBC + h * 64 + 2 * px, colb = UC_XBC + 1024 + g * 128 + 2 * pb;
    float cwx[4][2], cwb[4][2], cbx[2], cbb[2];
    { const float* cw = INP(I_SCW) + (size_t)l * 4 * CONVD; const float* cb = INP(I_SCB) + (size_t)l * CONVD;
#pragma unroll
      for (int j = 0; j < 4; ++j)
#pragma unroll
          for (int e = 0; e < 2; ++e) { cwx[j][e] = cw[j * CONVD + colx - UC_XBC + e]; cwb[j][e] = cw[j * CONVD + colb - UC_XBC + e]; }
#pragma unroll
      for (int e = 0; e < 2; ++e) { cbx[e] = cb[colx - UC_XBC + e]; cbb[e] = cb[colb - UC_XBC + e]; } }
    unsigned rx[7], rb[11];
    const rsrc_t ru = U_RSRC();
    const int voffx = (4 * gx * NU + colx) * 2, voffb = (8 * gb * NU + colb) * 2;
    auto prefetch = [&](int c) {
        const int sb = (rowbase + c * L) * ROWB;
#pragma unroll
        for (int i = 0; i < 7; ++i) { rx[i] = __builtin_amdgcn_raw_buffer_load_b32(ru, voffx, sb + i * ROWB, 0); if (c == 0 && 4 * gx + i < 3) rx[i] = 0u; }
#pragma unroll
        for (int i = 0; i < 11; ++i) { rb[i] = __builtin_amdgcn_raw_buffer_load_b32(ru, voffb, sb + i * ROWB, 0); if (c == 0 && 8 * gb + i < 3) rb[i] = 0u; }
    };
    for (int c = w; c < NCH; c += NWAVES) {
        LAS float* gtw = (LAS float*)(lds + GT) + c * 128;
        const float dt = softplusf_(gates[(size_t)(rowbase + c * L + lane) * NG + h] + dtb); float x = dt * a;
#pragma unroll
        for (int o = 1; o < 64; o <<= 1) { const float y = __shfl_up(x, o); if (lane >= o) x += y; }
        const float cl = __shfl(x, 63);
        gtw[lane] = fexp(cl - x) * dt; if (lane == 63) gtw[64] = fexp(x);
    }
    f32x16 S; for (int r = 0; r < 16; ++r) S[r] = 0.f;
    prefetch(0);
// ... 499 lines not shown
#pragma unroll
            for (int vj = 0; vj < 4; ++vj)
#pragma unroll
                for (int r = 0; r < 4; ++r) orr[vj][r] = __builtin_amdgcn_raw_buffer_load_b16(ru, voffo + vj * 32, (rowbase + t0 + L + r) * ROWB, 0); }
#pragma unroll
        for (int r = 0; r < 16; ++r) { const int v = vi * 32 + crow32(r, lane >> 5);
            *(LAS bf16*)(lds + CBF + v * 272 + (di0 * 32 + (lane & 31)) * 2) = (bf16)f2bf(c0[r]); *(LAS bf16*)(lds + CBF + v * 272 + ((di0 + 1) * 32 + (lane & 31)) * 2) = (bf16)f2bf(c1[r]); }
    }
    { float* co = OUTP() + O_P_MC + (((size_t)l * NB_P + b) * 4 + h) * 16384;
#pragma unroll
      for (int r = 0; r < 16; ++r) { const int v = vi * 32 + crow32(r, lane >> 5); co[v * 128 + di0 * 32 + (lane & 31)] = c0[r]; co[v * 128 + (di0 + 1) * 32 + (lane & 31)] = c1[r]; }
      if (tid < 128) OUTP()[O_P_MN + (((size_t)l * NB_P + b) * 4 + h) * 128 + tid] = ((LAS float*)(lds + NN))[(NCH & 1) * 128 + tid];
      if (tid == 0) OUTP()[O_P_MM + ((size_t)l * NB_P + b) * 4 + h] = ((const LAS float*)(lds + GSUM))[64 + NCH]; }
    __syncthreads();
}

__device__ __forceinline__ void mlstm_passA(Frame& F, int l, int b, int h, int flagset) {
    constexpr int L = 64, NCH = SEQ_P / L;
    constexpr int KST = 0, VST = 18432, GT = 36864, GSUM = GT + NCH * 768, NN = GSUM + 512;
    constexpr float KSCALE = 0.08838834764831845f;
    const int tid = F.tid, lane = F.lane, w = F.wave, rowbase = b * SEQ_P;
    LAS unsigned char* lds = F.lds;
    const float* gates = P_GATES;
    const float ib = INP(I_MIB)[l * 4 + h], fb = INP(I_MFB)[l * 4 + h];
    const int dp = tid & 63, sg = tid >> 6;
    unsigned rkt[8], rvt[8];
    const rsrc_t ru = U_RSRC();
    const int voffk = ((8 * sg + 3) * NU + UC_K + h * 128 + 2 * dp) * 2;
    auto prefetch = [&](int c) {
        const int sb = (rowbase + c * L) * ROWB;
#pragma unroll
        for (int i = 0; i < 8; ++i) { rkt[i] = __builtin_amdgcn_raw_buffer_load_b32(ru, voffk, sb + i * ROWB, 0); rvt[i] = __builtin_amdgcn_raw_buffer_load_b32(ru, voffk + 1024, sb + i * ROWB, 0); }
    };
    for (int c = w; c < NCH; c += NWAVES) {
        LAS float* gtw = (LAS float*)(lds + GT) + c * 192; LAS float* gs = (LAS float*)(lds + GSUM);
        const size_t row = (size_t)(rowbase + c * L + lane);
        const float ig = gates[row * NG + 16 + h] + ib, lf = -softplusf_(-(gates[row * NG + 20 + h] + fb));
        float bc = lf;
#pragma unroll
        for (int o = 1; o < 64; o <<= 1) { const float y = __shfl_up(bc, o); if (lane >= o) bc += y; }
        const float e = ig - bc; float pm = e;
#pragma unroll
        for (int o = 1; o < 64; o <<= 1) { const float y = __shfl_up(pm, o); if (lane >= o) pm = fmaxf(pm, y); }
        gtw[lane] = e; gtw[64 + lane] = bc; gtw[128 + lane] = pm;
        if (lane == 63) { gs[c] = bc; gs[32 + c] = pm; }
    }
    LBAR();
    if (tid == 0) { LAS float* gs = (LAS float*)(lds + GSUM); float* mg = P_MLG + (size_t)(b * 4 + h) * 40; float mp = 0.f;
        for (int c = 0; c < NCH; ++c) { gs[64 + c] = mp; mg[c] = mp; mp = gs[c] + fmaxf(mp, gs[32 + c]); } gs[64 + NCH] = mp; }
    f32x16 c0, c1; for (int r = 0; r < 16; ++r) { c0[r] = 0.f; c1[r] = 0.f; }
    if (tid < 256) ((LAS float*)(lds + NN))[tid] = 0.f;
    prefetch(0);
    LBAR();
    const int vi = w >> 1, di0 = 2 * (w & 1);
    bf16* cin = P_CIN + (size_t)(b * 4 + h) * NCH * 16384; float* nin = P_NIN + (size_t)(b * 4 + h) * NCH * 128;
    for (int c = 0; c < NCH; ++c) {
        const LAS float* gt = (const LAS float*)(lds + GT) + c * 192;
        const float mpv = ((const LAS float*)(lds + GSUM))[64 + c], pml = fmaxf(mpv, ((const LAS float*)(lds + GSUM))[32 + c]);
        const LAS float* nn = (const LAS float*)(lds + NN) + (c & 1) * 128; LAS float* nn_next = (LAS float*)(lds + NN) + ((c + 1) & 1) * 128;
#pragma unroll
        for (int r = 0; r < 16; ++r) { bf16* cp = cin + (size_t)c * 16384 + (vi * 32 + crow32(r, lane >> 5)) * 128 + di0 * 32 + (lane & 31); cp[0] = (bf16)f2bf(c0[r]); cp[32] = (bf16)f2bf(c1[r]); }
        if (tid < 128) nin[c * 128 + tid] = nn[tid];
        { float k0[8], k1[8];
#pragma unroll
          for (int i = 0; i < 8; ++i) { const float ws = fexp(gt[8 * sg + i] - pml) * KSCALE; k0[i] = lo_bf(rkt[i]) * ws; k1[i] = hi_bf(rkt[i]) * ws; }
          *(LAS v4u*)(lds + KST + (2 * dp) * 144 + 16 * sg) = (v4u){pk2(k0[0], k0[1]), pk2(k0[2], k0[3]), pk2(k0[4], k0[5]), pk2(k0[6], k0[7])};
          *(LAS v4u*)(lds + KST + (2 * dp + 1) * 144 + 16 * sg) = (v4u){pk2(k1[0], k1[1]), pk2(k1[2], k1[3]), pk2(k1[4], k1[5]), pk2(k1[6], k1[7])};
          *(LAS v4u*)(lds + VST + (2 * dp) * 144 + 16 * sg) = (v4u){(rvt[0] & 0xffffu) | (rvt[1] << 16), (rvt[2] & 0xffffu) | (rvt[3] << 16), (rvt[4] & 0xffffu) | (rvt[5] << 16), (rvt[6] & 0xffffu) | (rvt[7] << 16)};
          *(LAS v4u*)(lds + VST + (2 * dp + 1) * 144 + 16 * sg) = (v4u){(rvt[0] >> 16) | (rvt[1] & 0xffff0000u), (rvt[2] >> 16) | (rvt[3] & 0xffff0000u), (rvt[4] >> 16) | (rvt[5] & 0xffff0000u), (rvt[6] >> 16) | (rvt[7] & 0xffff0000u)}; }
        if (c + 1 < NCH) prefetch(c + 1);
        LBAR();
        { const float dc = fexp(mpv - pml);
#pragma unroll
          for (int r = 0; r < 16; ++r) { c0[r] *= dc; c1[r] *= dc; }
#pragma unroll
          for (int kk = 0; kk < 4; ++kk) { const bf16x8 af = frag32(lds + VST, 144, vi * 32, kk, lane);
              const bf16x8 b0 = frag32(lds + KST, 144, di0 * 32, kk, lane), b1 = frag32(lds + KST, 144, (di0 + 1) * 32, kk, lane);
              c0 = __builtin_amdgcn_mfma_f32_32x32x16_bf16(af, b0, c0, 0, 0, 0); c1 = __builtin_amdgcn_mfma_f32_32x32x16_bf16(af, b1, c1, 0, 0, 0); }
          const int d = tid >> 2, part = tid & 3; const LAS bf16x8* kp = (const LAS bf16x8*)(lds + KST + d * 144 + part * 32); float ks = 0.f;
#pragma unroll
          for (int i = 0; i < 2; ++i) { const bf16x8 v8 = kp[i];
#pragma unroll
              for (int e = 0; e < 8; ++e) ks += bf2f((bf16)v8[e]); }
          ks += __shfl_xor(ks, 1); ks += __shfl_xor(ks, 2);
          if (part == 0) nn_next[d] = dc * nn[d] + ks; }
        LBAR();
    }
    { float* co = OUTP() + O_P_MC + (((size_t)l * NB_P + b) * 4 + h) * 16384;
#pragma unroll
      for (int r = 0; r < 16; ++r) { const int v = vi * 32 + crow32(r, lane >> 5); co[v * 128 + di0 * 32 + (lane & 31)] = c0[r]; co[v * 128 + (di0 + 1) * 32 + (lane & 31)] = c1[r]; }
      if (tid < 128) OUTP()[O_P_MN + (((size_t)l * NB_P + b) * 4 + h) * 128 + tid] = ((LAS float*)(lds + NN))[(NCH & 1) * 128 + tid];
      if (tid == 0) OUTP()[O_P_MM + ((size_t)l * NB_P + b) * 4 + h] = ((const LAS float*)(lds + GSUM))[64 + NCH]; }
    asm volatile("s_waitcnt vmcnt(0)" ::: "memory");
    LBAR();
    if (tid == 0) { __builtin_amdgcn_fence(__ATOMIC_RELEASE, "agent"); asm volatile("s_waitcnt vmcnt(0)" ::: "memory");
        __hip_atomic_store(P_CTL + CW_FLAG + 64 * ((flagset * 2 + l) * 32 + b * 4 + h), 1u, __ATOMIC_RELAXED, __HIP_MEMORY_SCOPE_AGENT); }
    LBAR();
}
__device__ __forceinline__ void mlstm_passB(Frame& F, int l, int b, int h, int c, int flagset) {
    constexpr int L = 64, NCH = SEQ_P / L;
    constexpr int QS = 0, KS = 17408, VST = 34816, WS = 53248, CBF = 62464, GT = 97280, NN = 98304, SSQP = 98816;
    constexpr float KSCALE = 0.08838834764831845f;
    const int tid = F.tid, lane = F.lane, w = F.wave, rowbase = b * SEQ_P, t0 = c * L;
    LAS unsigned char* lds = F.lds;
    const float* gates = P_GATES; bf16* YC = P_YCAT;
    const float ib = INP(I_MIB)[l * 4 + h], fb = INP(I_MFB)[l * 4 + h];
    const int dp = tid & 63, sg = tid >> 6;
    const rsrc_t ru = U_RSRC(); const rsrc_t ryc = mk_rsrc(YC, (unsigned)((size_t)MT * MIXW * 2));
    const int voffq = (((tid >> 4) + 3) * NU + UC_Q + h * 128 + (tid & 15) * 8) * 2, voffk = ((8 * sg + 3) * NU + UC_K + h * 128 + 2 * dp) * 2;
    const int ti = w >> 1, sj0 = 2 * (w & 1), vbase = (w & 1) * 64, q4 = lane >> 4, c16 = lane & 15;
    const float* nw = INP(I_MNW) + l * 512 + h * 128;
    const int voffo = ((ti * 16 + 4 * q4 + 3) * NU + UC_O + h * 128 + vbase + c16) * 2, voffyc = ((ti * 16 + 4 * q4) * MIXW + 1024 + h * 128 + vbase + c16) * 2;
    const int sb = (rowbase + t0) * ROWB;
    float nwv[4];
#pragma unroll
    for (int vj = 0; vj < 4; ++vj) nwv[vj] = nw[vbase + vj * 16 + c16];
    if (flagset >= 0) {
        if (tid == 0) { unsigned* fl = P_CTL + CW_FLAG + 64 * ((flagset * 2 + l) * 32 + b * 4 + h); unsigned spins = 0;
            while (__hip_atomic_load(fl, __ATOMIC_RELAXED, __HIP_MEMORY_SCOPE_AGENT) == 0u) { __builtin_amdgcn_s_sleep(8); if (++spins > (1u << 22)) break; }
            __builtin_amdgcn_fence(__ATOMIC_ACQUIRE, "agent"); asm volatile("s_waitcnt vmcnt(0)" ::: "memory"); }
        LBAR(); }
    v4u rq[2], rk4[2], rc[4]; unsigned rvt[8], orr[4][4];
#pragma unroll
    for (int i = 0; i < 2; ++i) { rq[i] = __builtin_amdgcn_raw_buffer_load_b128(ru, voffq, sb + 32 * i * ROWB, 0); rk4[i] = __builtin_amdgcn_raw_buffer_load_b128(ru, voffq + 1024, sb + 32 * i * ROWB, 0); }
#pragma unroll
    for (int i = 0; i < 8; ++i) rvt[i] = __builtin_amdgcn_raw_buffer_load_b32(ru, voffk + 1024, sb + i * ROWB, 0);
    { const v4u* cin = (const v4u*)(P_CIN + ((size_t)(b * 4 + h) * NCH + c) * 16384);
#pragma unroll
      for (int i = 0; i < 4; ++i) rc[i] = cin[tid + NTHR * i]; }
    const float mpv = P_MLG[(size_t)(b * 4 + h) * 40 + c];
    if (w == 0) { LAS float* gtw = (LAS float*)(lds + GT);
        const size_t row = (size_t)(rowbase + t0 + lane);
        const float ig = gates[row * NG + 16 + h] + ib, lf = -softplusf_(-(gates[row * NG + 20 + h] + fb));
        float bc = lf;
#pragma unroll
        for (int o = 1; o < 64; o <<= 1) { const float y = __shfl_up(bc, o); if (lane >= o) bc += y; }
        const float e = ig - bc; float pm = e;
#pragma unroll
        for (int o = 1; o < 64; o <<= 1) { const float y = __shfl_up(pm, o); if (lane >= o) pm = fmaxf(pm, y); }
        gtw[lane] = e; gtw[64 + lane] = bc; gtw[128 + lane] = pm; }
    if (tid < 128) ((LAS float*)(lds + NN))[tid] = P_NIN[((size_t)(b * 4 + h) * NCH + c) * 128 + tid];
#pragma unroll
    for (int vj = 0; vj < 4; ++vj)
#pragma unroll
        for (int r = 0; r < 4; ++r) orr[vj][r] = __builtin_amdgcn_raw_buffer_load_b16(ru, voffo + vj * 32, (rowbase + t0 + r) * ROWB, 0);
#pragma unroll
    for (int i = 0; i < 2; ++i) { const int id = tid + NTHR * i, row = id >> 4, ch = id & 15; *(LAS v4u*)(lds + QS + row * 272 + ch * 16) = rq[i]; *(LAS v4u*)(lds + KS + row * 272 + ch * 16) = rk4[i]; }
    *(LAS v4u*)(lds + VST + (2 * dp) * 144 + 16 * sg) = (v4u){(rvt[0] & 0xffffu) | (rvt[1] << 16), (rvt[2] & 0xffffu) | (rvt[3] << 16), (rvt[4] & 0xffffu) | (rvt[5] << 16), (rvt[6] & 0xffffu) | (rvt[7] << 16)};
    *(LAS v4u*)(lds + VST + (2 * dp + 1) * 144 + 16 * sg) = (v4u){(rvt[0] >> 16) | (rvt[1] & 0xffff0000u), (rvt[2] >> 16) | (rvt[3] & 0xffff0000u), (rvt[4] >> 16) | (rvt[5] & 0xffff0000u), (rvt[6] >> 16) | (rvt[7] & 0xffff0000u)};
#pragma unroll
    for (int i = 0; i < 4; ++i) { const int id = tid + NTHR * i, row = id >> 4, ch = id & 15; *(LAS v4u*)(lds + CBF + row * 272 + ch * 16) = rc[i]; }
    LBAR();
    const LAS float* gt = (const LAS float*)(lds + GT); const LAS float* nn = (const LAS float*)(lds + NN);
    {
        { f32x4 sa[2] = {{0.f, 0.f, 0.f, 0.f}, {0.f, 0.f, 0.f, 0.f}};
#pragma unroll
          for (int kk = 0; kk < 4; ++kk) { const bf16x8 af = frag16(lds + QS, 272, ti * 16, kk, lane);
#pragma unroll
              for (int jj = 0; jj < 2; ++jj) { const bf16x8 bfr = frag16(lds + KS, 272, (sj0 + jj) * 16, kk, lane); sa[jj] = __builtin_amdgcn_mfma_f32_16x16x32_bf16(af, bfr, sa[jj], 0, 0, 0); } }
          float pt[4];
#pragma unroll
          for (int r = 0; r < 4; ++r) pt[r] = fmaxf(mpv, gt[128 + ti * 16 + 4 * q4 + r]);
#pragma unroll
          for (int jj = 0; jj < 2; ++jj) { const int s = (sj0 + jj) * 16 + c16; const float es = gt[s];
#pragma unroll
              for (int r = 0; r < 4; ++r) { const int t = ti * 16 + 4 * q4 + r; const float v = s <= t ? sa[jj][r] * KSCALE * fexp(es - pt[r]) : 0.f;
                  *(LAS bf16*)(lds + WS + t * 144 + s * 2) = (bf16)f2bf(v); } } }
    }
    LBAR();
    f32x4 ha[4];
    {
        { const int trow = ti * 16 + c16;
          float dsum = 0.f, qn = 0.f;
          { const LAS bf16x8* wp = (const LAS bf16x8*)(lds + WS + trow * 144 + q4 * 32);
#pragma unroll
            for (int i = 0; i < 2; ++i) { const bf16x8 v8 = wp[i];
#pragma unroll
                for (int e = 0; e < 8; ++e) dsum += bf2f((bf16)v8[e]); }
            const LAS bf16x8* qp = (const LAS bf16x8*)(lds + QS + trow * 272 + q4 * 64); const LAS f32x4* np = (const LAS f32x4*)(nn + q4 * 32);
#pragma unroll
            for (int i = 0; i < 4; ++i) { const bf16x8 v8 = qp[i]; const f32x4 n0 = np[2 * i], n1 = np[2 * i + 1];
                qn += bf2f((bf16)v8[0]) * n0.x + bf2f((bf16)v8[1]) * n0.y + bf2f((bf16)v8[2]) * n0.z + bf2f((bf16)v8[3]) * n0.w
                    + bf2f((bf16)v8[4]) * n1.x + bf2f((bf16)v8[5]) * n1.y + bf2f((bf16)v8[6]) * n1.z + bf2f((bf16)v8[7]) * n1.w; } }
          dsum += __shfl_xor(dsum, 16); dsum += __shfl_xor(dsum, 32); qn += __shfl_xor(qn, 16); qn += __shfl_xor(qn, 32);
          const float pmt = fmaxf(mpv, gt[128 + trow]); const float dfull = dsum + fexp(mpv - pmt) * qn, dent = fmaxf(fabsf(dfull), fexp(-(gt[64 + trow] + pmt)));
          float dr[4], it4[4];
#pragma unroll
          for (int r = 0; r < 4; ++r) { dr[r] = frcp(__shfl(dent, 4 * q4 + r)); it4[r] = fexp(mpv - fmaxf(mpv, gt[128 + ti * 16 + 4 * q4 + r])); }
#pragma unroll
          for (int vj = 0; vj < 4; ++vj) ha[vj] = (f32x4){0.f, 0.f, 0.f, 0.f};
#pragma unroll
          for (int kk = 0; kk < 4; ++kk) { const bf16x8 af = frag16(lds + QS, 272, ti * 16, kk, lane);
#pragma unroll
              for (int vj = 0; vj < 4; ++vj) { const bf16x8 bfr = frag16(lds + CBF, 272, vbase + vj * 16, kk, lane); ha[vj] = __builtin_amdgcn_mfma_f32_16x16x32_bf16(af, bfr, ha[vj], 0, 0, 0); } }
#pragma unroll
          for (int vj = 0; vj < 4; ++vj)
#pragma unroll
              for (int r = 0; r < 4; ++r) ha[vj][r] *= it4[r];
#pragma unroll
          for (int kk = 0; kk < 2; ++kk) { const bf16x8 af = frag16(lds + WS, 144, ti * 16, kk, lane);
#pragma unroll
              for (int vj = 0; vj < 4; ++vj) { const bf16x8 bfr = frag16(lds + VST, 144, vbase + vj * 16, kk, lane); ha[vj] = __builtin_amdgcn_mfma_f32_16x16x32_bf16(af, bfr, ha[vj], 0, 0, 0); } }
          float sq[4] = {0.f, 0.f, 0.f, 0.f};
#pragma unroll
          for (int vj = 0; vj < 4; ++vj)
#pragma unroll
              for (int r = 0; r < 4; ++r) { ha[vj][r] = ha[vj][r] * dr[r]; sq[r] += ha[vj][r] * ha[vj][r]; }
#pragma unroll
          for (int r = 0; r < 4; ++r) { float v = sq[r]; v += __shfl_xor(v, 1); v += __shfl_xor(v, 2); v += __shfl_xor(v, 4); v += __shfl_xor(v, 8);
              if (c16 == 0) ((LAS float*)(lds + SSQP))[(w & 1) * 64 + ti * 16 + 4 * q4 + r] = v; } }
    }
    LBAR();
    {
#pragma unroll
        for (int vj = 0; vj < 4; ++vj)
#pragma unroll
            for (int r = 0; r < 4; ++r) asm volatile("" : "+v"(orr[vj][r]));
#pragma unroll
        for (int r = 0; r < 4; ++r) { const int t = ti * 16 + 4 * q4 + r; const float rstd = __builtin_amdgcn_rsqf((((LAS float*)(lds + SSQP))[t] + ((LAS float*)(lds + SSQP))[64 + t]) * (1.f / 128.f) + EPS);
#pragma unroll
            for (int vj = 0; vj < 4; ++vj) { const int v = vbase + vj * 16 + c16;
                __builtin_amdgcn_raw_buffer_store_b16((bf16)f2bf(ha[vj][r] * rstd * nwv[vj] * sigmoidf_(bf2f((bf16)orr[vj][r]))), ryc, voffyc + vj * 32, (rowbase + t0 + r) * (MIXW * 2), 0); } }
    }
    LBAR();
}

__device__ __forceinline__ void lru_prompt_item(Frame& F, int l, int b, int kb, int dh) {
    constexpr int L = 128, NCH = SEQ_P / L;
    constexpr int WAT = 0, WXT = 17408, XC = 34816, COMP = 69632;
    const int tid = F.tid, lane = F.lane, w = F.wave, rowbase = b * SEQ_P;
    LAS unsigned char* lds = F.lds;
    const int di = w & 1, tq = w >> 1, hi = lane >> 5, dloc = di * 32 + (lane & 31), ch = kb * 128 + dh * 64 + dloc;
    const rsrc_t ru = U_RSRC(); const rsrc_t ryc = mk_rsrc(P_YCAT, (unsigned)((size_t)MT * MIXW * 2));
    { const int d = tid & 63, cg = tid >> 6; const float* wa = INP(I_LWA) + (((size_t)l * 4 + kb) * 128 + cg * 16) * 128 + dh * 64 + d; const float* wx = INP(I_LWX) + (((size_t)l * 4 + kb) * 128 + cg * 16) * 128 + dh * 64 + d;
      float va[16], vx[16];
#pragma unroll
      for (int i = 0; i < 16; ++i) { va[i] = wa[i * 128]; vx[i] = wx[i * 128]; }
      *(LAS v4u*)(lds + WAT + d * 272 + cg * 32) = (v4u){pk2(va[0], va[1]), pk2(va[2], va[3]), pk2(va[4], va[5]), pk2(va[6], va[7])};
      *(LAS v4u*)(lds + WAT + d * 272 + cg * 32 + 16) = (v4u){pk2(va[8], va[9]), pk2(va[10], va[11]), pk2(va[12], va[13]), pk2(va[14], va[15])};
      *(LAS v4u*)(lds + WXT + d * 272 + cg * 32) = (v4u){pk2(vx[0], vx[1]), pk2(vx[2], vx[3]), pk2(vx[4], vx[5]), pk2(vx[6], vx[7])};
      *(LAS v4u*)(lds + WXT + d * 272 + cg * 32 + 16) = (v4u){pk2(vx[8], vx[9]), pk2(vx[10], vx[11]), pk2(vx[12], vx[13]), pk2(vx[14], vx[15])}; }
    const int pc = tid & 63, gq = tid >> 6;
    float cw[4][2], cb[2];
#pragma unroll
    for (int e = 0; e < 2; ++e) { cb[e] = INP(I_LCB)[l * LRUW + kb * 128 + 2 * pc + e];
#pragma unroll
        for (int j = 0; j < 4; ++j) cw[j][e] = INP(I_LCW)[((size_t)l * 4 + j) * LRUW + kb * 128 + 2 * pc + e]; }
    const float ba = INP(I_LBA)[l * LRUW + ch], bx = INP(I_LBX)[l * LRUW + ch], spl8 = 8.f * softplusf_(-INP(I_LLAM)[l * LRUW + ch]);
    const int voffs = (16 * gq * NU + UC_XR + kb * 128 + 2 * pc) * 2;
    const int voffg = ((tq * 32 + 4 * hi + 3) * NU + UC_GR + ch) * 2, voffy = ((tq * 32 + 4 * hi) * MIXW + 1536 + ch) * 2;
    unsigned rs[19];
    auto prefetch = [&](int c) {
        const int sb = (rowbase + c * L) * ROWB;
#pragma unroll
        for (int i = 0; i < 19; ++i) { rs[i] = __builtin_amdgcn_raw_buffer_load_b32(ru, voffs, sb + i * ROWB, 0); if (c == 0 && 16 * gq + i < 3) rs[i] = 0u; }
    };
    float hcar = 0.f;
    prefetch(0);
    unsigned gr[16];
#pragma unroll
    for (int r = 0; r < 16; ++r) gr[r] = __builtin_amdgcn_raw_buffer_load_b16(ru, voffg, (rowbase + (r & 3) + 8 * (r >> 2)) * ROWB, 0);
    for (int c = 0; c < NCH; ++c) {
        const int t0 = c * L;
#pragma unroll
        for (int i = 0; i < 16; ++i) { float a0 = cb[0], a1 = cb[1];
#pragma unroll
            for (int j = 0; j < 4; ++j) { a0 += cw[j][0] * lo_bf(rs[i + j]); a1 += cw[j][1] * hi_bf(rs[i + j]); }
            *(LAS unsigned*)(lds + XC + (16 * gq + i) * 272 + 4 * pc) = pk2(a0, a1); }
        if (c + 1 < NCH) prefetch(c + 1);
        LBAR();
        f32x16 ra, ri; for (int r = 0; r < 16; ++r) { ra[r] = 0.f; ri[r] = 0.f; }
#pragma unroll
        for (int kk = 0; kk < 8; ++kk) { const bf16x8 af = frag32(lds + XC, 272, tq * 32, kk, lane);
            const bf16x8 b0 = frag32(lds + WAT, 272, di * 32, kk, lane), b1 = frag32(lds + WXT, 272, di * 32, kk, lane);
            ra = __builtin_amdgcn_mfma_f32_32x32x16_bf16(af, b0, ra, 0, 0, 0); ri = __builtin_amdgcn_mfma_f32_32x32x16_bf16(af, b1, ri, 0, 0, 0); }
#pragma unroll
        for (int r = 0; r < 16; ++r) { const int t = tq * 32 + crow32(r, hi);
            const float rg = frcp(1.f + fexp(-(ra[r] + ba))), ig = frcp(1.f + fexp(-(ri[r] + bx))), la = -spl8 * rg, x2 = 2.f * la;
            const float av = fexp(la), om = x2 > -0.03f ? -x2 * (1.f + x2 * (0.5f + x2 * (0.16666667f + x2 * 0.041666668f))) : 1.f - av * av;
            float mult = __builtin_amdgcn_sqrtf(om); if (c == 0 && t == 0) mult = 1.f;
            const float xcv = bf2f(*(const LAS bf16*)(lds + XC + t * 272 + (dh * 64 + dloc) * 2));
            ra[r] = av; ri[r] = mult * ig * xcv; }
        float GA[4], GB[4], OA[4], OB[4], PA[4], PB[4];
#pragma unroll
        for (int g = 0; g < 4; ++g) { const float a0 = ra[4 * g], a1 = ra[4 * g + 1], a2 = ra[4 * g + 2], a3 = ra[4 * g + 3];
            GA[g] = (a0 * a1) * (a2 * a3); GB[g] = ((ri[4 * g] * a1 + ri[4 * g + 1]) * a2 + ri[4 * g + 2]) * a3 + ri[4 * g + 3];
            OA[g] = __shfl_xor(GA[g], 32); OB[g] = __shfl_xor(GB[g], 32); }
        float TA = 1.f, TB = 0.f;
#pragma unroll
        for (int g = 0; g < 4; ++g) {
            const float A0 = hi ? OA[g] : GA[g], B0 = hi ? OB[g] : GB[g], A1 = hi ? GA[g] : OA[g], B1 = hi ? GB[g] : OB[g];
            const float eA = TA, eB = TB; TB = A0 * TB + B0; TA = A0 * TA;
            const float oA = TA, oB = TB; TB = A1 * TB + B1; TA = A1 * TA;
            PA[g] = hi ? oA : eA; PB[g] = hi ? oB : eB; }
        if (hi == 0) { LAS float* cp = (LAS float*)(lds + COMP) + (tq * 64 + dloc) * 2; cp[0] = TA; cp[1] = TB; }
        LBAR();
        float hin = hcar, hall = hcar;
#pragma unroll
        for (int q = 0; q < 4; ++q) { const LAS float* cp = (const LAS float*)(lds + COMP) + (q * 64 + dloc) * 2; const float qa = cp[0], qb = cp[1];
            hall = qa * hall + qb; if (q < tq) hin = hall; }
        hcar = hall;
#pragma unroll
        for (int r = 0; r < 16; ++r) asm volatile("" : "+v"(gr[r]));
#pragma unroll
        for (int g = 0; g < 4; ++g) { float hv = PA[g] * hin + PB[g];
#pragma unroll
            for (int j = 0; j < 4; ++j) { const int r = 4 * g + j; hv = ra[r] * hv + ri[r];
                const float x = bf2f((bf16)gr[r]), u = 0.7978845608028654f * (x + 0.044715f * x * x * x), th = 1.f - 2.f * frcp(fexp(2.f * u) + 1.f);
                __builtin_amdgcn_raw_buffer_store_b16((bf16)f2bf(hv * 0.5f * x * (1.f + th)), ryc, voffy, (rowbase + t0 + (r & 3) + 8 * (r >> 2)) * (MIXW * 2), 0); } }
        if (c + 1 < NCH) {
#pragma unroll
            for (int r = 0; r < 16; ++r) gr[r] = __builtin_amdgcn_raw_buffer_load_b16(ru, voffg, (rowbase + t0 + L + (r & 3) + 8 * (r >> 2)) * ROWB, 0); }
    }
    if (tq == 0 && hi == 0) OUTP()[O_P_LH + ((size_t)l * NB_P + b) * LRUW + ch] = hcar;
    if (tid < 192) { const int j = tid >> 6, dd = tid & 63, cc = kb * 128 + dh * 64 + dd;
        OUTP()[O_P_LCONV + (((size_t)l * NB_P + b) * 3 + j) * LRUW + cc] = bf2f(P_U[(size_t)(rowbase + SEQ_P - 3 + j) * NU + UC_XR + cc]); }
    LBAR();
}

__device__ __forceinline__ void ssd_sample_item(Frame& F, int l, int b, int g) {
    const int tid = F.tid, rowbase = MP + b * SEQ_S, p = tid >> 3, nq = tid & 7, n0 = nq * 16;
    LAS float* xs = (LAS float*)F.lds; LAS float* Bm = xs + 8 * 512; LAS float* Cm = Bm + 1024; LAS float* dts = Cm + 1024; LAS float* dAs = dts + 64; LAS float* ybuf = dAs + 64;
    const bf16* U = P_U; const float* gates = P_GATES; bf16* YC = P_YCAT; const float* snw = INP(I_SNW) + l * 1024;
    { const float* cw = INP(I_SCW) + (size_t)l * 4 * CONVD; const float* cb = INP(I_SCB) + (size_t)l * CONVD; const float* hist = INP(I_SCONV) + ((size_t)l * NB_S + b) * 3 * CONVD;
#pragma unroll
      for (int k = 0; k < 2; ++k) { const int ci = tid + NTHR * k;
          if (ci < 768) { const int c = ci < 512 ? g * 512 + ci : (ci < 640 ? 1024 + g * 128 + (ci - 512) : 1280 + g * 128 + (ci - 640));
              float v[11];
#pragma unroll
              for (int j = 0; j < 3; ++j) v[j] = hist[j * CONVD + c];
#pragma unroll
              for (int t = 0; t < 8; ++t) v[3 + t] = bf2f(U[(size_t)(rowbase + t) * NU + UC_XBC + c]);
              const float w0 = cw[c], w1 = cw[CONVD + c], w2 = cw[2 * CONVD + c], w3 = cw[3 * CONVD + c], bb = cb[c];
#pragma unroll
              for (int t = 0; t < 8; ++t) { const float act = siluf_(bb + w0 * v[t] + w1 * v[t + 1] + w2 * v[t + 2] + w3 * v[t + 3]);
                  if (ci < 512) xs[t * 512 + ci] = act; else if (ci < 640) Bm[t * 128 + ci - 512] = act; else Cm[t * 128 + ci - 640] = act; } } } }
    if (tid < 64) { const int hh = tid >> 3, tt = tid & 7, h = g * 8 + hh; const float dt = softplusf_(gates[(size_t)(rowbase + tt) * NG + h] + INP(I_DTB)[l * 16 + h]);
        dts[tid] = dt; dAs[tid] = fexp(-dt * fexp(INP(I_ALOG)[l * 16 + h])); }
    const f32x4* sin = (const f32x4*)(INP(I_SSM) + ((((size_t)l * NB_S + b) * 16 + g * 8) * 64 + p) * 128) + nq;
    f32x4* sout = (f32x4*)(OUTP() + O_S_SSM + ((((size_t)l * NB_S + b) * 16 + g * 8) * 64 + p) * 128) + nq;
    LAS float* zbuf = ybuf + 4096; LAS float* nwbuf = zbuf + 8 * 512; LAS float* dbuf = nwbuf + 512;
#pragma unroll
    for (int hh = 0; hh < 8; ++hh) zbuf[hh * 512 + tid] = bf2f(U[(size_t)(rowbase + nq) * NU + UC_Z + (g * 8 + hh) * 64 + p]);
    nwbuf[tid] = snw[g * 512 + tid]; if (tid < 8) dbuf[tid] = INP(I_SSD_D)[l * 16 + g * 8 + tid];
    f32x4 Sn[4], Sm[4];
#pragma unroll
    for (int j = 0; j < 4; ++j) { Sn[j] = sin[8 * j]; Sm[j] = sin[2048 + 8 * j]; }
    LBAR();
#pragma unroll 2
    for (int hh = 0; hh < 8; ++hh) {
        const int h = g * 8 + hh;
        float S[16];
#pragma unroll
        for (int j = 0; j < 4; ++j) { S[4 * j] = Sn[j].x; S[4 * j + 1] = Sn[j].y; S[4 * j + 2] = Sn[j].z; S[4 * j + 3] = Sn[j].w; Sn[j] = Sm[j]; }
        if (hh < 6) {
#pragma unroll
            for (int j = 0; j < 4; ++j) Sm[j] = sin[(hh + 2) * 2048 + 8 * j]; }
        const float zv = zbuf[hh * 512 + tid];
        float ymine = 0.f;
#pragma unroll
        for (int tt = 0; tt < 8; ++tt) {
            const float dt = dts[hh * 8 + tt], dA = dAs[hh * 8 + tt], dx = dt * xs[tt * 512 + hh * 64 + p]; float part = 0.f;
#pragma unroll
            for (int j = 0; j < 16; ++j) { const int n = ((j >> 2) * 8 + nq) * 4 + (j & 3); S[j] = dA * S[j] + dx * Bm[tt * 128 + n]; part += Cm[tt * 128 + n] * S[j]; }
            part += __shfl_xor(part, 1); part += __shfl_xor(part, 2); part += __shfl_xor(part, 4);
            ymine = (nq == tt) ? part : ymine; }
        { const float y = ymine + dbuf[hh] * xs[nq * 512 + hh * 64 + p], yz = y * siluf_(zv);
          YC[(size_t)(rowbase + nq) * MIXW + h * 64 + p] = (bf16)f2bf(yz * nwbuf[hh * 64 + p]); ybuf[(hh * 8 + nq) * 64 + p] = yz; }
#pragma unroll
        for (int j = 0; j < 4; ++j) sout[hh * 2048 + 8 * j] = (f32x4){S[4 * j], S[4 * j + 1], S[4 * j + 2], S[4 * j + 3]};
    }
    LBAR();
    { const int pr = tid >> 3, part = tid & 7, hh = pr >> 3, tt = pr & 7; float s = 0.f;
#pragma unroll
      for (int j = 0; j < 8; ++j) { const float y = ybuf[pr * 64 + part * 8 + j]; s += y * y; }
      s += __shfl_xor(s, 1); s += __shfl_xor(s, 2); s += __shfl_xor(s, 4);
      if (part == 0) P_SSQ[(size_t)(rowbase + tt) * 16 + g * 8 + hh] = s; }
    if (g == 0) { float* co = OUTP() + O_S_SCONV + ((size_t)l * NB_S + b) * 3 * CONVD;
        for (int idx = tid; idx < 3 * CONVD; idx += NTHR) { const int j = idx / CONVD, c = idx % CONVD; co[idx] = bf2f(U[(size_t)(rowbase + SEQ_S - 3 + j) * NU + UC_XBC + c]); } }
    LBAR();
}

__device__ __forceinline__ void mlstm_sample_item(Frame& F, int l, int b, int h) {
    const int tid = F.tid, rowbase = MP + b * SEQ_S, v = tid >> 3, dq = tid & 7;
    LAS float* q = (LAS float*)F.lds; LAS float* k = q + 1024; LAS float* vv = k + 1024; LAS float* oo = vv + 1024; LAS float* igs = oo + 1024; LAS float* lfs = igs + 8; LAS float* hbuf = lfs + 8;
    const bf16* U = P_U; const float* gates = P_GATES;
    const f32x4* cpa = (const f32x4*)(INP(I_MC) + ((((size_t)l * NB_S + b) * 4 + h) * 128 + v) * 128) + dq; const f32x4* cpb = cpa + 64 * 32;
    const f32x4* np = (const f32x4*)(INP(I_MN) + (((size_t)l * NB_S + b) * 4 + h) * 128) + dq;
    f32x4 ca[4], cb[4], n4[4];
#pragma unroll
    for (int j = 0; j < 4; ++j) { ca[j] = cpa[8 * j]; cb[j] = cpb[8 * j]; n4[j] = np[8 * j]; }
    float m = INP(I_MM)[((size_t)l * NB_S + b) * 4 + h];
    { float vals[8];
#pragma unroll
      for (int j8 = 0; j8 < 8; ++j8) { const int idx = tid + NTHR * j8, arr = idx >> 10, tt = (idx >> 7) & 7, d = idx & 127; vals[j8] = bf2f(U[(size_t)(rowbase + tt) * NU + UC_Q + arr * 512 + h * 128 + d]); }
#pragma unroll
      for (int j8 = 0; j8 < 8; ++j8) { const int idx = tid + NTHR * j8; q[idx] = (idx >> 10) == 1 ? vals[j8] * 0.08838834764831845f : vals[j8]; } }
    if (tid < 8) { const size_t row = (size_t)(rowbase + tid); igs[tid] = gates[row * NG + 16 + h] + INP(I_MIB)[l * 4 + h]; lfs[tid] = -softplusf_(-(gates[row * NG + 20 + h] + INP(I_MFB)[l * 4 + h])); }
    LBAR();
#pragma unroll 2
    for (int tt = 0; tt < 8; ++tt) {
        const float igv = igs[tt], lfv = lfs[tt], mn = fmaxf(lfv + m, igv), al = fexp(lfv + m - mn), be = fexp(igv - mn); m = mn;
        const float bva = be * vv[tt * 128 + v], bvb = be * vv[tt * 128 + 64 + v]; f32x4 pa = {0.f, 0.f, 0.f, 0.f}, pb = pa, pd = pa;
#pragma unroll
        for (int j = 0; j < 4; ++j) { const f32x4 k4 = *(const LAS f32x4*)(k + tt * 128 + (dq + 8 * j) * 4), q4 = *(const LAS f32x4*)(q + tt * 128 + (dq + 8 * j) * 4);
            ca[j] = ca[j] * al + k4 * bva; cb[j] = cb[j] * al + k4 * bvb; n4[j] = n4[j] * al + k4 * be; pa += ca[j] * q4; pb += cb[j] * q4; pd += n4[j] * q4; }
        float sa = (pa.x + pa.y) + (pa.z + pa.w), sb = (pb.x + pb.y) + (pb.z + pb.w), sd = (pd.x + pd.y) + (pd.z + pd.w);
        sa += __shfl_xor(sa, 1); sa += __shfl_xor(sa, 2); sa += __shfl_xor(sa, 4); sb += __shfl_xor(sb, 1); sb += __shfl_xor(sb, 2); sb += __shfl_xor(sb, 4); sd += __shfl_xor(sd, 1); sd += __shfl_xor(sd, 2); sd += __shfl_xor(sd, 4);
        if (dq == 0) { const float rd = frcp(fmaxf(fabsf(sd), fexp(-m))); hbuf[tt * 128 + v] = sa * rd; hbuf[tt * 128 + 64 + v] = sb * rd; }
    }
    const float* nwp = INP(I_MNW) + l * 512 + h * 128; const float nwa = nwp[F.lane], nwb = nwp[64 + F.lane];
    { f32x4* coa = (f32x4*)(OUTP() + O_S_MC + ((((size_t)l * NB_S + b) * 4 + h) * 128 + v) * 128) + dq; f32x4* cob = coa + 64 * 32;
#pragma unroll
      for (int j = 0; j < 4; ++j) { coa[8 * j] = ca[j]; cob[8 * j] = cb[j]; }
      if (v == 0) { f32x4* no = (f32x4*)(OUTP() + O_S_MN + (((size_t)l * NB_S + b) * 4 + h) * 128) + dq;
#pragma unroll
          for (int j = 0; j < 4; ++j) no[8 * j] = n4[j]; }
      if (tid == 0) OUTP()[O_S_MM + ((size_t)l * NB_S + b) * 4 + h] = m; }
    LBAR();
    { const int tt = F.wave; const size_t row = (size_t)(rowbase + tt); const float h0 = hbuf[tt * 128 + F.lane], h1 = hbuf[tt * 128 + 64 + F.lane];
      const float rstd = __builtin_amdgcn_rsqf(wave_sum(h0 * h0 + h1 * h1) * (1.f / 128.f) + EPS);
      bf16* yo = P_YCAT + row * MIXW + 1024 + h * 128;
      yo[F.lane] = (bf16)f2bf(h0 * rstd * nwa * sigmoidf_(oo[tt * 128 + F.lane])); yo[64 + F.lane] = (bf16)f2bf(h1 * rstd * nwb * sigmoidf_(oo[tt * 128 + 64 + F.lane])); }
    LBAR();
}

__device__ __forceinline__ void lru_sample_item(Frame& F, int l, int kb, int dh, int bg) {
    constexpr int WAT = 0, WXT = 17408, XC = 34816;
    const int tid = F.tid, lane = F.lane, w = F.wave, rowbase = MP + bg * 128;
    LAS unsigned char* lds = F.lds;
    const int di = w & 1, tq = w >> 1, hi = lane >> 5, dloc = di * 32 + (lane & 31), ch = kb * 128 + dh * 64 + dloc;
    const bf16* U = P_U; bf16* YC = P_YCAT;
    { const int d = tid & 63, cg = tid >> 6; const float* wa = INP(I_LWA) + (((size_t)l * 4 + kb) * 128 + cg * 16) * 128 + dh * 64 + d; const float* wx = INP(I_LWX) + (((size_t)l * 4 + kb) * 128 + cg * 16) * 128 + dh * 64 + d;
      float va[16], vx[16];
#pragma unroll
      for (int i = 0; i < 16; ++i) { va[i] = wa[i * 128]; vx[i] = wx[i * 128]; }
      *(LAS v4u*)(lds + WAT + d * 272 + cg * 32) = (v4u){pk2(va[0], va[1]), pk2(va[2], va[3]), pk2(va[4], va[5]), pk2(va[6], va[7])};
      *(LAS v4u*)(lds + WAT + d * 272 + cg * 32 + 16) = (v4u){pk2(va[8], va[9]), pk2(va[10], va[11]), pk2(va[12], va[13]), pk2(va[14], va[15])};
      *(LAS v4u*)(lds + WXT + d * 272 + cg * 32) = (v4u){pk2(vx[0], vx[1]), pk2(vx[2], vx[3]), pk2(vx[4], vx[5]), pk2(vx[6], vx[7])};
      *(LAS v4u*)(lds + WXT + d * 272 + cg * 32 + 16) = (v4u){pk2(vx[8], vx[9]), pk2(vx[10], vx[11]), pk2(vx[12], vx[13]), pk2(vx[14], vx[15])}; }
    { const int pc = tid & 63, gq = tid >> 6, c0 = kb * 128 + 2 * pc;
      float cw[4][2], cb[2];
#pragma unroll
      for (int e = 0; e < 2; ++e) { cb[e] = INP(I_LCB)[l * LRUW + c0 + e];
#pragma unroll
          for (int j = 0; j < 4; ++j) cw[j][e] = INP(I_LCW)[((size_t)l * 4 + j) * LRUW + c0 + e]; }
#pragma unroll
      for (int bb = 0; bb < 2; ++bb) { const int batch = bg * 16 + 2 * gq + bb; const float* hist = INP(I_LCONV) + ((size_t)l * NB_S + batch) * 3 * LRUW + c0;
          float v0[11], v1[11];
#pragma unroll
          for (int j = 0; j < 3; ++j) { v0[j] = hist[j * LRUW]; v1[j] = hist[j * LRUW + 1]; }
#pragma unroll
          for (int t = 0; t < 8; ++t) { const unsigned u = *(const unsigned*)(U + (size_t)(MP + batch * 8 + t) * NU + UC_XR + c0); v0[3 + t] = lo_bf(u); v1[3 + t] = hi_bf(u); }
#pragma unroll
          for (int t = 0; t < 8; ++t) { const float a0 = cb[0] + cw[0][0] * v0[t] + cw[1][0] * v0[t + 1] + cw[2][0] * v0[t + 2] + cw[3][0] * v0[t + 3], a1 = cb[1] + cw[0][1] * v1[t] + cw[1][1] * v1[t + 1] + cw[2][1] * v1[t + 2] + cw[3][1] * v1[t + 3];
              *(LAS unsigned*)(lds + XC + (16 * gq + 8 * bb + t) * 272 + 4 * pc) = pk2(a0, a1); } } }
    const float ba = INP(I_LBA)[l * LRUW + ch], bx = INP(I_LBX)[l * LRUW + ch], spl8 = 8.f * softplusf_(-INP(I_LLAM)[l * LRUW + ch]);
    float gr[16], h0[4];
#pragma unroll
    for (int r = 0; r < 16; ++r) gr[r] = bf2f(U[(size_t)(rowbase + tq * 32 + crow32(r, hi)) * NU + UC_GR + ch]);
#pragma unroll
    for (int g = 0; g < 4; ++g) h0[g] = INP(I_LH)[((size_t)l * NB_S + bg * 16 + tq * 4 + g) * LRUW + ch];
    LBAR();
    f32x16 ra, ri; for (int r = 0; r < 16; ++r) { ra[r] = 0.f; ri[r] = 0.f; }
#pragma unroll
    for (int kk = 0; kk < 8; ++kk) { const bf16x8 af = frag32(lds + XC, 272, tq * 32, kk, lane);
        const bf16x8 b0 = frag32(lds + WAT, 272, di * 32, kk, lane), b1 = frag32(lds + WXT, 272, di * 32, kk, lane);
        ra = __builtin_amdgcn_mfma_f32_32x32x16_bf16(af, b0, ra, 0, 0, 0); ri = __builtin_amdgcn_mfma_f32_32x32x16_bf16(af, b1, ri, 0, 0, 0); }
#pragma unroll
    for (int r = 0; r < 16; ++r) { const int t = tq * 32 + crow32(r, hi);
        const float rg = frcp(1.f + fexp(-(ra[r] + ba))), ig = frcp(1.f + fexp(-(ri[r] + bx))), la = -spl8 * rg, x2 = 2.f * la;
        const float av = fexp(la), om = x2 > -0.03f ? -x2 * (1.f + x2 * (0.5f + x2 * (0.16666667f + x2 * 0.041666668f))) : 1.f - av * av;
        const float xcv = bf2f(*(const LAS bf16*)(lds + XC + t * 272 + (dh * 64 + dloc) * 2));
        ra[r] = av; ri[r] = __builtin_amdgcn_sqrtf(om) * ig * xcv; }
#pragma unroll
    for (int g = 0; g < 4; ++g) {
        float hv = h0[g], lo4[4], hi4[4];
#pragma unroll
        for (int j = 0; j < 4; ++j) { hv = ra[4 * g + j] * hv + ri[4 * g + j]; lo4[j] = hv; }
        float hx = __shfl_xor(hv, 32);
#pragma unroll
        for (int j = 0; j < 4; ++j) { hx = ra[4 * g + j] * hx + ri[4 * g + j]; hi4[j] = hx; }
#pragma unroll
        for (int j = 0; j < 4; ++j) { const float hh = hi ? hi4[j] : lo4[j], x = gr[4 * g + j], u = 0.7978845608028654f * (x + 0.044715f * x * x * x), th = 1.f - 2.f * frcp(fexp(2.f * u) + 1.f);
            YC[(size_t)(rowbase + tq * 32 + 8 * g + 4 * hi + j) * MIXW + 1536 + ch] = (bf16)f2bf(hh * 0.5f * x * (1.f + th)); }
        if (hi) OUTP()[O_S_LH + ((size_t)l * NB_S + bg * 16 + tq * 4 + g) * LRUW + ch] = hx;
    }
    for (int idx = tid; idx < 16 * 3 * 64; idx += NTHR) { const int bb = idx / 192, j = (idx >> 6) % 3, dd = idx & 63, batch = bg * 16 + bb, cc = kb * 128 + dh * 64 + dd;
        OUTP()[O_S_LCONV + (((size_t)l * NB_S + batch) * 3 + j) * LRUW + cc] = bf2f(U[(size_t)(MP + batch * 8 + 5 + j) * NU + UC_XR + cc]); }
    LBAR();
}

__device__ __forceinline__ void mixer_phase(Frame& F, int l, int rep) {
    constexpr int NCV = (CONV_ALL - CONV_EARLY) / NWAVES;
    static_assert((CONV_ALL - CONV_EARLY) % NWAVES == 0, "conversion items per block");
    const int ncv = l == 0 ? NCV : 0;
    constexpr int N0 = 32, N1 = N0 + 128, N2 = N1 + 64, N3 = N2 + 256, N4 = N3 + 512, N5 = N4 + 64;
    volatile LAS int* slot = (volatile LAS int*)(F.lds + 65536);
    for (;;) {
        if (F.tid == 0) *slot = (int)atomicAdd(P_CTL + CW_Q + 64 * l + 128 * rep, 1u);
        LBAR();
        const int q = __builtin_amdgcn_readfirstlane(*slot);
        LBAR();
#ifndef DUPMIX
#define DUPMIX 0
#endif
        constexpr int DUP_LO = DUPMIX == 5 ? 0 : DUPMIX == 6 ? N0 : DUPMIX == 7 ? N1 : DUPMIX == 2 ? N2 : DUPMIX == 3 ? N2 : DUPMIX == 4 ? N3 : DUPMIX == 8 ? N4 : 0, DUP_N = DUPMIX == 5 ? N0 : DUPMIX == 6 ? N1 - N0 : DUPMIX == 7 ? N2 - N1 : DUPMIX == 2 ? N5 - N2 : DUPMIX == 3 ? N3 - N2 : DUPMIX == 4 ? N4 - N3 : DUPMIX == 8 ? N5 - N4 : 0;
        constexpr int NSB2 = SSD2F ? NB_P * 32 * 2 : 0, NPB = (MERGEB && !SSD2PASS) ? NSB2 + NB_P * 4 * 32 : 0;
        if (q >= N5 + ncv + NPB + DUP_N) break;
#ifndef QORDER
#define QORDER 0
#endif
        constexpr int NS = N5 - N2;
        const bool conv = QORDER == 1 ? (q >= N5 && q < N5 + ncv) : (q >= N2 && q < N2 + ncv);
        const bool passb = q >= N5 + ncv && q < N5 + ncv + NPB;
        const int it = q >= N5 + ncv + NPB ? q - (N5 + ncv + NPB) + DUP_LO : QORDER == 1 ? (q < NS ? N2 + q : q - NS) : (q < N2 ? q : q - ncv);
        { int wv_ = F.wave; asm volatile("" : "+s"(wv_)); int t_ = wv_ * 64 + (int)__builtin_amdgcn_mbcnt_hi(~0u, __builtin_amdgcn_mbcnt_lo(~0u, 0u)); asm volatile("" : "+v"(t_)); F.tid = t_; F.lane = t_ & 63; F.wave = __builtin_amdgcn_readfirstlane(t_ >> 6); }
#ifndef ITEMMASK
#define ITEMMASK 63
#endif
        if (passb) { const int j0 = q - (N5 + ncv); if (j0 < NSB2) ssd_passB2(F, l, j0 >> 6, (j0 >> 1) & 31, j0 & 1, rep); else { const int j = j0 - NSB2; mlstm_passB(F, l, j >> 7, (j >> 5) & 3, j & 31, rep); } }
        else if (conv) { convert_item(F, CONV_EARLY + (q - N2) * NWAVES + F.wave); LBAR(); }
        else if (it < N0) { if (ITEMMASK & 1) mlstm_passA(F, l, it >> 2, it & 3, rep); }
        else if (it < N1) { if (ITEMMASK & 2) { if (SSD2F) ssd_passA2(F, l, (it - N0) >> 4, (it - N0) & 15, rep); else if (SSD2PASS) ssd_passA(F, l, (it - N0) >> 4, (it - N0) & 15); else ssd_prompt_item(F, l, (it - N0) >> 4, (it - N0) & 15); } }
        else if (it < N2) { if (ITEMMASK & 4) lru_prompt_item(F, l, (it - N1) >> 3, ((it - N1) >> 1) & 3, (it - N1) & 1); }
        else if (it < N3) { if (ITEMMASK & 8) ssd_sample_item(F, l, (it - N2) >> 1, (it - N2) & 1); }
        else if (it < N4) { if (ITEMMASK & 16) mlstm_sample_item(F, l, (it - N3) >> 2, (it - N3) & 3); }
        else { if (ITEMMASK & 32) lru_sample_item(F, l, (it - N4) >> 4, ((it - N4) >> 3) & 1, (it - N4) & 7); }
    }
}

__device__ __forceinline__ void mixerB_phase(Frame& F, int l, int rep) {
    constexpr int NSB = SSD2PASS ? NB_P * 32 * 2 : 0, NSM = NSB, NB = NSM + NB_P * 4 * 32;
    volatile LAS int* slot = (volatile LAS int*)(F.lds + MISC_OFF + 64);
    for (;;) {
        if (F.tid == 0) *slot = (int)atomicAdd(P_CTL + CW_Q + 64 * l + 256 + 128 * rep, 1u);
        __syncthreads();
        int it = __builtin_amdgcn_readfirstlane(*slot);
        __syncthreads();
#ifndef DUPB
#define DUPB 0
#endif
        if (it >= NB + (DUPB == 1 ? NSB : DUPB == 2 ? NB - NSM : 0)) break;
        if (it >= NB) it = DUPB == 1 ? it - NB : it - NB + NSM;
        { int wv_ = F.wave; asm volatile("" : "+s"(wv_)); int t_ = wv_ * 64 + (int)__builtin_amdgcn_mbcnt_hi(~0u, __builtin_amdgcn_mbcnt_lo(~0u, 0u)); asm volatile("" : "+v"(t_)); F.tid = t_; F.lane = t_ & 63; F.wave = __builtin_amdgcn_readfirstlane(t_ >> 6); }
        if (it < NSB) ssd_passB(F, l, it >> 6, (it >> 1) & 31, it & 1);
        else if (it < NSM) mlstm_sample_item(F, l, (it - NSB) >> 2, (it - NSB) & 3);
        else { const int j = it - NSM; mlstm_passB(F, l, j >> 7, (j >> 5) & 3, j & 31, -1); }
    }
}

#ifndef PHMASK
#define PHMASK 1023
#endif
constexpr int NPH = 18;
__global__ void __launch_bounds__(NTHR, 2) mega(Args args) {
    extern __shared__ __attribute__((aligned(16))) unsigned char lds_raw[];
    Frame F;
    F.lds = (LAS unsigned char*)lds_raw;
    const int wave_s = __builtin_amdgcn_readfirstlane((int)threadIdx.x >> 6);
    F.wave = wave_s; F.lane = (int)__builtin_amdgcn_mbcnt_hi(~0u, __builtin_amdgcn_mbcnt_lo(~0u, 0u)); F.tid = wave_s * 64 + F.lane; F.G = gridDim.x;
    volatile LAS unsigned* MISC = (volatile LAS unsigned*)(F.lds + MISC_OFF);
    for (int u = F.tid; u < (LDS_BYTES - LDSCTL_OFF) / 4; u += NTHR) ((LAS unsigned*)(F.lds + LDSCTL_OFF))[u] = 0u;
    __syncthreads();
    XcdBarrier bar; bar.bar = nullptr; bar.x = 0; bar.st = nullptr;
    const bool multi = (args.ph_hi - args.ph_lo) > 1;
    if (multi) bar = xcd_barrier_post(P_CTL + CW_BAR, MISC + 8, F.tid);
#ifndef DUPPH
#define DUPPH -1
#endif
    int rep = 0;
    for (int ph = args.ph_lo; ph < args.ph_hi; ++ph) {
        { int wv_ = wave_s; asm volatile("" : "+s"(wv_)); int t_ = wv_ * 64 + (int)__builtin_amdgcn_mbcnt_hi(~0u, __builtin_amdgcn_mbcnt_lo(~0u, 0u)); asm volatile("" : "+v"(t_)); F.tid = t_; F.lane = t_ & 63; F.wave = __builtin_amdgcn_readfirstlane(t_ >> 6); }
        if (ph == 0) { if (PHMASK & 256) p0_prologue(F); }
        else if (ph == NPH - 1) { if (PHMASK & 512) final_norm_phase(F); }
        else {
            constexpr bool PREP = !SSD2PASS && MERGEB;
            const int l = (ph - 1) >> 3, sub_ = (ph - 1) & 7, sub = PREP ? (sub_ < 2 ? sub_ : sub_ - 1) : (sub_ < 3 ? sub_ : sub_ - 1);
            if (PREP && sub_ == 2) { if (PHMASK & 4) bca_prepass(F, l); }
            else if (!PREP && sub_ == 3) { if (PHMASK & 4) mixerB_phase(F, l, rep); } else
            if (sub == 0) { if (PHMASK & 1) norm_phase<true>(F, l, 1); }
            else if (sub == 1) { if (PHMASK & 2) { pg8::Gemm g{P_HN, P_WINT + (size_t)l * NU * DM, MT, NU, DM}; pg8::StaticOrder S; S.init(MT, NU, F.G, (int)blockIdx.x);
                pg8::EpiBf16<0> E{P_U, NU}; pg8::gemm_phase<pg8::EpiBf16<0>, pg8::StaticOrder, true, true>(F.lds, g, S, E, F.tid); } }
            else if (sub == 2) { if (PHMASK & 4) mixer_phase(F, l, rep); }
            else if (sub == 3) { if (PHMASK & 16) { pg8::Gemm g{P_YCAT, P_WOUTT + (size_t)l * DM * MIXW, MT, DM, MIXW}; pg8::MidkOrder S; S.init(MP, DM, MIXW, F.G, (int)blockIdx.x, 16);
                const float* xp = l == 0 ? INP(I_XP) : P_XW; const float* xs = l == 0 ? INP(I_XS) : P_XW + (size_t)MP * DM; const float* gate = P_MOD + (size_t)l * MODROWS * MODLD + 2048;
                pg8::EpiResid<true> E{xp, xs, P_XW, gate, P_SSQ, 16, 1.f / 1024.f, EPS}; pg8::gemm_phase<pg8::EpiResid<true>, pg8::MidkOrder, true, true>(F.lds, g, S, E, F.tid);
                { pg8::SampleSplitOrder S2; S2.init(DM, MIXW, (int)blockIdx.x, 4, 16); pg8::EpiAtomic<true> E2{P_XW, gate, P_SSQ, 16, 1.f / 1024.f, EPS}; pg8::gemm_phase<pg8::EpiAtomic<true>, pg8::SampleSplitOrder, true, true>(F.lds, g, S2, E2, F.tid); } } }
            else if (sub == 4) { if (PHMASK & 32) norm_phase<false>(F, l, 2); }
            else if (sub == 5) { if (PHMASK & 64) { pg8::Gemm g{P_HN, P_WUPT + (size_t)l * DFF * DM, MT, DFF, DM}; pg8::StaticOrder S; S.init(MT, DFF, F.G, (int)blockIdx.x);
                pg8::EpiBf16<1> E{P_HID, DFF}; pg8::gemm_phase<pg8::EpiBf16<1>, pg8::StaticOrder, true, true>(F.lds, g, S, E, F.tid); } }
            else { if (PHMASK & 128) { pg8::Gemm g{P_HID, P_WDNT + (size_t)l * DM * DFF, MT, DM, DFF}; pg8::StaticOrder S; S.init(MP, DM, F.G, (int)blockIdx.x); const float* gate = P_MOD + (size_t)l * MODROWS * MODLD + 5120;
                pg8::EpiResid<false> E{P_XW, P_XW + (size_t)MP * DM, P_XW, gate, nullptr, 0, 0.f, 0.f}; pg8::gemm_phase<pg8::EpiResid<false>, pg8::StaticOrder, true, true>(F.lds, g, S, E, F.tid);
                { pg8::SampleSplitOrder S2; S2.init(DM, DFF, (int)blockIdx.x, 4, 0); pg8::EpiAtomic<false> E2{P_XW, gate, nullptr, 0, 0.f, 0.f}; pg8::gemm_phase<pg8::EpiAtomic<false>, pg8::SampleSplitOrder, true, true>(F.lds, g, S2, E2, F.tid); } } }
        }
        if (ph + 1 < args.ph_hi) xcd_barrier(bar, F.tid);
        if (ph == DUPPH && rep == 0) { rep = 1; --ph; }
    }
}

extern "C" void kernel_launch(void* const* d_in, const int* in_sizes, int n_in, void* d_out, int out_size, void* d_ws, size_t ws_size, hipStream_t stream) {
    static int grid = 0;
    if (grid == 0) {
        if (n_in != 36 || out_size != (int)O_END || ws_size < WS_END) { fprintf(stderr, "kernel_launch: unexpected shapes: n_in %d out %d ws %zu; nothing launched\n", n_in, out_size, ws_size); grid = -1; return; }
        int dev = 0, cus = 0, per_cu = 0;
        if (hipGetDevice(&dev) != hipSuccess || hipDeviceGetAttribute(&cus, hipDeviceAttributeMultiprocessorCount, dev) != hipSuccess) { grid = -1; return; }
        if (hipFuncSetAttribute((const void*)mega, hipFuncAttributeMaxDynamicSharedMemorySize, LDS_BYTES) != hipSuccess) { fprintf(stderr, "kernel_launch: hipFuncSetAttribute failed\n"); grid = -1; return; }
        if (hipOccupancyMaxActiveBlocksPerMultiprocessor(&per_cu, (const void*)mega, NTHR, LDS_BYTES) != hipSuccess || per_cu < 1) { fprintf(stderr, "kernel_launch: occupancy query says %d\n", per_cu); per_cu = 1; }
        (void)hipGetLastError();
        grid = cus;
    }
    if (grid < 0) return;
    if (hipMemsetAsync((char*)d_ws + WS_CTL, 0, CTL_ZERO_BYTES, stream) != hipSuccess) { fprintf(stderr, "kernel_launch: memset failed\n"); return; }
    Args a{};
    for (int i = 0; i < 36; ++i) a.in[i] = (const float*)d_in[i];
    a.out = (float*)d_out; a.ws = (unsigned char*)d_ws;
#if MK_ONE
    a.ph_lo = 0; a.ph_hi = NPH;
    { void* kargs[] = {&a}; hipError_t e = hipLaunchCooperativeKernel((const void*)mega, dim3(grid), dim3(NTHR), kargs, LDS_BYTES, stream);
      if (e != hipSuccess) fprintf(stderr, "kernel_launch: cooperative launch failed: %s (grid %d)\n", hipGetErrorString(e), grid); }
#else
    for (int ph = 0; ph < NPH; ++ph) { a.ph_lo = ph; a.ph_hi = ph + 1; hipLaunchKernelGGL(mega, dim3(grid), dim3(NTHR), LDS_BYTES, stream, a); }
#endif
}
```

Before: 1.828 ms.

## Store prompt residual in bf16, add DPP reductions, pipeline adaLN weight loads

The prompt-group residual stream is now kept in bf16 instead of fp32, and the GEMM residual epilogues and norm phases read and write it in that form. The aim is to halve residual traffic, at the cost of accumulating rounding error across layers. The same change adds DPP and permlane cross-lane reductions in place of shuffles and double-buffers the adaLN weight loads with an XCD-aware item order. It also adds a new norm1 phase for 256-block grids, nontemporal loads in the weight transpose, a new WGM grouping value and an extra pass-B duplication mode.

New measurement: 1.653 ms. 1.11x faster.

```diff
diff --git a/kernel.hip b/kernel.hip
--- a/kernel.hip
+++ b/kernel.hip
@@ -7,7 +7,7 @@
 typedef short bf16x8 __attribute__((ext_vector_type(8)));
 typedef float f32x4 __attribute__((ext_vector_type(4)));
 typedef unsigned u32x4 __attribute__((ext_vector_type(4)));
-constexpr int BM = 256, BK = 64, HALF = 128, HTB = HALF * BK * 2  , STAGE_BYTES = 8 * HTB, NXCD = 8, WGM = 8;
+constexpr int BM = 256, BK = 64, HALF = 128, HTB = HALF * BK * 2  , STAGE_BYTES = 8 * HTB, NXCD = 8, WGM = 6;
 
 __host__ __device__ __forceinline__ int lds_byte(int r, int c) { const int st = (r >> 4) * 2 + (c >> 5), rr = r & 15, cc = c & 31, ob = rr * 64 + cc * 2; return st * 1024 + (ob ^ (((ob >> 9) & 1) << 5)); }
 __host__ __device__ __forceinline__ void stage_rc(int b, int& R, int& C) { const int st = b / 1024, sb = b % 1024, swz = sb ^ (((sb >> 9) & 1) << 5); R = (st >> 1) * 16 + swz / 64; C = (st & 1) * 32 + (swz % 64) / 2; }
@@ -52,31 +52,32 @@
     }
 };
 template <bool MIDK_> struct EpiResid {
-    static constexpr bool PERM = false, AFTER_DRAIN = false, MIDK = MIDK_;
-    const float* xp; const float* xs; float* out; const float* gate; const float* ssq; int midk_kt; float inv_n, eps;
+    static constexpr bool PERM = true, AFTER_DRAIN = false, MIDK = MIDK_;
+    const bf16_t* xb; bf16_t* outb; const float* gate; const float* ssq; int midk_kt; float inv_n, eps;
     __device__ __forceinline__ bool deferred(const Unit&) const { return false; }
     __device__ __forceinline__ void fused(const f32x4 (&)[2][2][4][2], const Unit&, int, int, int, int, PG8_LAS unsigned char*, int, int) const {}
     __device__ __forceinline__ void operator()(const f32x4 (&acc)[2][2][4][2], const Unit& u, int wr, int wc, int fr, int fq) const {
-        const int col0 = u.pn * BM + wc * 32 + 4 * fq, row00 = u.pm * BM + wr * 64 + fr;
-        const int mr = row00 < 16384 ? (row00 >> 11) : 8 + ((row00 - 16384) >> 3); const float* gp = gate + (size_t)mr * 6144;
-        f32x4 g4[2][2], xa[2][2], xb[2][2];
+        const int col0 = u.pn * BM + wc * 32 + 8 * fq, row00 = u.pm * BM + wr * 64 + fr;
+        const int mr = row00 >> 11; const float* gp = gate + (size_t)mr * 6144;
+        f32x4 g4[2][2]; u32x4 xa[2], xb2[2];
 #pragma unroll
         for (int bj = 0; bj < 2; ++bj)
 #pragma unroll
-            for (int n = 0; n < 2; ++n) g4[bj][n] = *(const f32x4*)(gp + col0 + bj * HALF + n * 16);
-        auto ldx = [&](int k, f32x4 (&x)[2][2]) { const int row = row00 + (k >> 2) * HALF + (k & 3) * 16; const float* xin = row < 16384 ? xp + (size_t)row * 1024 : xs + (size_t)(row - 16384) * 1024;
-#pragma unroll
-            for (int bj = 0; bj < 2; ++bj)
-#pragma unroll
-                for (int n = 0; n < 2; ++n) x[bj][n] = *(const f32x4*)(xin + col0 + bj * HALF + n * 16); };
-        auto stx = [&](int k, const f32x4 (&x)[2][2]) { const int ai = k >> 2, m = k & 3, row = row00 + ai * HALF + m * 16; float* op = out + (size_t)row * 1024;
-#pragma unroll
-            for (int bj = 0; bj < 2; ++bj)
-#pragma unroll
-                for (int n = 0; n < 2; ++n) *(f32x4*)(op + col0 + bj * HALF + n * 16) = x[bj][n] + g4[bj][n] * acc[ai][bj][m][n]; };
+            for (int n = 0; n < 2; ++n) g4[bj][n] = *(const f32x4*)(gp + col0 + bj * HALF + n * 4);
+        auto ldx = [&](int k, u32x4 (&x)[2]) { const int row = row00 + (k >> 2) * HALF + (k & 3) * 16; const bf16_t* xin = xb + (size_t)row * 1024;
+#pragma unroll
+            for (int bj = 0; bj < 2; ++bj) x[bj] = *(const u32x4*)(xin + col0 + bj * HALF); };
+        auto stx = [&](int k, const u32x4 (&x)[2]) { const int ai = k >> 2, m = k & 3, row = row00 + ai * HALF + m * 16; bf16_t* op = outb + (size_t)row * 1024;
+#pragma unroll
+            for (int bj = 0; bj < 2; ++bj) { u32x4 w;
+#pragma unroll
+                for (int n = 0; n < 2; ++n) { const unsigned lo = x[bj][2 * n], hi = x[bj][2 * n + 1];
+                    const f32x4 xv = {__uint_as_float(lo << 16), __uint_as_float(lo & 0xffff0000u), __uint_as_float(hi << 16), __uint_as_float(hi & 0xffff0000u)};
+                    const f32x4 v = xv + g4[bj][n] * acc[ai][bj][m][n]; w[2 * n] = cvt_pk_bf16(v[0], v[1]); w[2 * n + 1] = cvt_pk_bf16(v[2], v[3]); }
+                *(u32x4*)(op + col0 + bj * HALF) = w; } };
         ldx(0, xa);
 #pragma unroll
-        for (int k = 0; k < 8; k += 2) { ldx(k + 1, xb); stx(k, xa); asm volatile("" ::: "memory"); if (k + 2 < 8) ldx(k + 2, xa); stx(k + 1, xb); asm volatile("" ::: "memory"); }
+        for (int k = 0; k < 8; k += 2) { ldx(k + 1, xb2); stx(k, xa); asm volatile("" ::: "memory"); if (k + 2 < 8) ldx(k + 2, xa); stx(k + 1, xb2); asm volatile("" ::: "memory"); }
     }
 };
 template <bool MIDK_> struct EpiAtomic {
@@ -325,11 +326,14 @@
 typedef short bf16x8 __attribute__((ext_vector_type(8)));
 __device__ __forceinline__ float lo_bf(unsigned u) { return __uint_as_float(u << 16); }
 __device__ __forceinline__ float hi_bf(unsigned u) { return __uint_as_float(u & 0xffff0000u); }
-__device__ __forceinline__ float wave_sum(float v) {
-#pragma unroll
-    for (int o = 1; o < 64; o <<= 1) v += __shfl_xor(v, o);
-    return v;
-}
+template <int CTRL> __device__ __forceinline__ float dppf(float v) { return __builtin_bit_cast(float, __builtin_amdgcn_update_dpp(0, __builtin_bit_cast(int, v), CTRL, 0xF, 0xF, false)); }
+__device__ __forceinline__ float row16_sum(float v) { v += dppf<0xB1>(v); v += dppf<0x4E>(v); v += dppf<0x141>(v); v += dppf<0x140>(v); return v; }
+__device__ __forceinline__ float row8_sum(float v) { v += dppf<0xB1>(v); v += dppf<0x4E>(v); v += dppf<0x141>(v); return v; }
+__device__ __forceinline__ float xchg16(float v, int lane) { const auto r = __builtin_amdgcn_permlane16_swap(__float_as_uint(v), __float_as_uint(v), false, false); return __uint_as_float((lane & 16) ? r[0] : r[1]); }
+__device__ __forceinline__ float xchg32(float v, int lane) { const auto r = __builtin_amdgcn_permlane32_swap(__float_as_uint(v), __float_as_uint(v), false, false); return __uint_as_float((lane & 32) ? r[0] : r[1]); }
+__device__ __forceinline__ float xsum16(float v) { const auto r = __builtin_amdgcn_permlane16_swap(__float_as_uint(v), __float_as_uint(v), false, false); return __uint_as_float(r[0]) + __uint_as_float(r[1]); }
+__device__ __forceinline__ float xsum32(float v) { const auto r = __builtin_amdgcn_permlane32_swap(__float_as_uint(v), __float_as_uint(v), false, false); return __uint_as_float(r[0]) + __uint_as_float(r[1]); }
+__device__ __forceinline__ float wave_sum(float v) { v = row16_sum(v); v += __shfl_xor(v, 16); v += __shfl_xor(v, 32); return v; }
 __device__ __forceinline__ float fexp(float x) { return __builtin_amdgcn_exp2f(x * 1.4426950408889634f); }
 __device__ __forceinline__ float frcp(float x) { return __builtin_amdgcn_rcpf(x); }
 __device__ __forceinline__ float sigmoidf_(float x) { return frcp(1.f + fexp(-x)); }
@@ -422,6 +426,7 @@
 #define P_SSQ   ((float*)WSP(WS_SSQ))
 #define P_HN    ((bf16*)WSP(WS_HN))
 #define P_XW    ((float*)WSP(WS_XW))
+#define P_XWB   ((bf16*)WSP(WS_XW))
 #define P_YCAT  ((bf16*)WSP(WS_YCAT))
 #define P_YZ    ((float*)WSP(WS_YZ))
 #define P_CIN   ((bf16*)WSP(WS_YZ))
@@ -434,7 +439,7 @@
 __device__ __forceinline__ void transpose_item(const float* W, int ldw, int ncs, bf16* WT, int K, int n0, int k0, LAS float* scr, int lane) {
     f32x4 v[8];
 #pragma unroll
-    for (int i = 0; i < 8; ++i) v[i] = *(const f32x4*)(W + (size_t)(k0 + 8 * i + (lane >> 3)) * ldw + ncs + 4 * (lane & 7));
+    for (int i = 0; i < 8; ++i) v[i] = __builtin_nontemporal_load((const f32x4*)(W + (size_t)(k0 + 8 * i + (lane >> 3)) * ldw + ncs + 4 * (lane & 7)));
 #pragma unroll
     for (int i = 0; i < 8; ++i) { LAS float* s = scr + (8 * i + (lane >> 3)) * 33 + 4 * (lane & 7); s[0] = v[i].x; s[1] = v[i].y; s[2] = v[i].z; s[3] = v[i].w; }
     LDS_WAIT(); asm volatile("" ::: "memory");
@@ -460,27 +465,58 @@
     constexpr int ASTR = 2064;
     static_assert(2 * 32 * ASTR <= MISC_OFF && RING_BYTES + 2048 <= MISC_OFF, "mod A images / GEMM rs table fit below MISC");
     LAS unsigned char* ahi = F.lds; LAS unsigned char* alo = F.lds + 32 * ASTR;
-    for (int it = blockIdx.x; it < DEPTH * 5 * 24; it += F.G) {
+    const bool sw = F.G == 256;
+    for (int it0 = blockIdx.x; it0 < (sw ? 256 : DEPTH * 5 * 24); it0 += F.G) {
+        int it = it0;
+        if (sw) { const int xcd = it0 & 7, s = it0 >> 3; if (s >= 30) break; it = (xcd * 6 + s / 5) * 5 + s % 5; }
         const int rb = it % 5, cg = (it / 5) % 24, l = it / 120;
-        for (int idx = F.tid; idx < 32 * 512; idx += NTHR) { const int rr = idx >> 9, k = 2 * (idx & 511), r = rb * 32 + rr;
-            const float* cp = r < NB_P ? c_p + r * 1024 + k : c_s + (r - NB_P) * 1024 + k; float v0 = 0.f, v1 = 0.f;
-            if (r < NB_P + NB_S) { v0 = siluf_(cp[0]); v1 = siluf_(cp[1]); }
-            const unsigned h2 = pk2(v0, v1); *(LAS unsigned*)(ahi + rr * ASTR + k * 2) = h2; *(LAS unsigned*)(alo + rr * ASTR + k * 2) = pk2(v0 - lo_bf(h2), v1 - hi_bf(h2)); }
-        __syncthreads();
         const int j0 = cg * 256 + F.wave * 32; const float* wl = ada_w + (size_t)l * 1024 * MODLD + j0 + (F.lane & 31) + (size_t)(8 * (F.lane >> 5)) * MODLD;
+        float wA[4][8], wB[4][8];
+        auto ldw = [&](int ks, float (&w)[8]) {
+#pragma unroll
+            for (int jj = 0; jj < 8; ++jj) w[jj] = wl[(size_t)(ks * 16 + jj) * MODLD]; };
+#pragma unroll
+        for (int j = 0; j < 4; ++j) ldw(j, wA[j]);
+        asm volatile("" ::: "memory");
+        { f32x4 cv[16];
+#pragma unroll
+          for (int i = 0; i < 16; ++i) { const int idx = F.tid + NTHR * i, rr = idx >> 8, k = 4 * (idx & 255), r = rb * 32 + rr, rc = r < NB_P + NB_S ? r : NB_P + NB_S - 1;
+              const float* cp = rc < NB_P ? c_p + rc * 1024 + k : c_s + (rc - NB_P) * 1024 + k; cv[i] = *(const f32x4*)cp; }
+#pragma unroll
+          for (int i = 0; i < 16; ++i) { const int idx = F.tid + NTHR * i, rr = idx >> 8, k = 4 * (idx & 255), r = rb * 32 + rr; const bool ok = r < NB_P + NB_S;
+              const float v0 = ok ? siluf_(cv[i].x) : 0.f, v1 = ok ? siluf_(cv[i].y) : 0.f, v2 = ok ? siluf_(cv[i].z) : 0.f, v3 = ok ? siluf_(cv[i].w) : 0.f;
+              v2u h, lo; h.x = pk2(v0, v1); h.y = pk2(v2, v3); lo.x = pk2(v0 - lo_bf(h.x), v1 - hi_bf(h.x)); lo.y = pk2(v2 - lo_bf(h.y), v3 - hi_bf(h.y));
+              *(LAS v2u*)(ahi + rr * ASTR + k * 2) = h; *(LAS v2u*)(alo + rr * ASTR + k * 2) = lo; } }
+        LBAR();
         f32x16 acc; for (int r = 0; r < 16; ++r) acc[r] = 0.f;
         const int aoff = (F.lane & 31) * ASTR + (F.lane >> 5) * 16;
-#pragma unroll 4
-        for (int ks = 0; ks < 64; ++ks) {
-            float wv[8];
-#pragma unroll
-            for (int jj = 0; jj < 8; ++jj) wv[jj] = wl[(size_t)(ks * 16 + jj) * MODLD];
+        auto cmp = [&](int ks, const float (&wv)[8]) {
             const bf16x8 ah = *(const LAS bf16x8*)(ahi + aoff + ks * 32), al = *(const LAS bf16x8*)(alo + aoff + ks * 32);
             v4u bh, bl;
 #pragma unroll
             for (int e = 0; e < 4; ++e) { const unsigned h2 = pk2(wv[2 * e], wv[2 * e + 1]); bh[e] = h2; bl[e] = pk2(wv[2 * e] - lo_bf(h2), wv[2 * e + 1] - hi_bf(h2)); }
             const bf16x8 bhf = __builtin_bit_cast(bf16x8, bh), blf = __builtin_bit_cast(bf16x8, bl);
-            acc = __builtin_amdgcn_mfma_f32_32x32x16_bf16(ah, bhf, acc, 0, 0, 0); acc = __builtin_amdgcn_mfma_f32_32x32x16_bf16(al, bhf, acc, 0, 0, 0); acc = __builtin_amdgcn_mfma_f32_32x32x16_bf16(ah, blf, acc, 0, 0, 0); }
+            acc = __builtin_amdgcn_mfma_f32_32x32x16_bf16(ah, bhf, acc, 0, 0, 0); acc = __builtin_amdgcn_mfma_f32_32x32x16_bf16(al, bhf, acc, 0, 0, 0); acc = __builtin_amdgcn_mfma_f32_32x32x16_bf16(ah, blf, acc, 0, 0, 0); };
+#pragma unroll 1
+        for (int ks = 0; ks < 56; ks += 8) {
+#pragma unroll
+            for (int j = 0; j < 4; ++j) ldw(ks + 4 + j, wB[j]);
+            asm volatile("" ::: "memory");
+#pragma unroll
+            for (int j = 0; j < 4; ++j) cmp(ks + j, wA[j]);
+#pragma unroll
+            for (int j = 0; j < 4; ++j) ldw(ks + 8 + j, wA[j]);
+            asm volatile("" ::: "memory");
+#pragma unroll
+            for (int j = 0; j < 4; ++j) cmp(ks + 4 + j, wB[j]);
+        }
+#pragma unroll
+        for (int j = 0; j < 4; ++j) ldw(60 + j, wB[j]);
+        asm volatile("" ::: "memory");
+#pragma unroll
+        for (int j = 0; j < 4; ++j) cmp(56 + j, wA[j]);
+#pragma unroll
+        for (int j = 0; j < 4; ++j) cmp(60 + j, wB[j]);
         const int col = j0 + (F.lane & 31); const float bb = ada_b[l * MODLD + col];
 #pragma unroll
         for (int r = 0; r < 16; ++r) { const int row = rb * 32 + (r & 3) + 8 * (r >> 2) + 4 * (F.lane >> 5); P_MOD[((size_t)l * MODROWS + row) * MODLD + col] = acc[r] + bb; }
@@ -514,9 +550,12 @@
     auto load_rows = [&](int row0) {
 #pragma unroll
         for (int rr = 0; rr < RPW; ++rr) { const int row = row0 + rr;
-            const float* xrow = first ? (row < MP ? INP(I_XP) + (size_t)row * DM : INP(I_XS) + (size_t)(row - MP) * DM) : P_XW + (size_t)row * DM;
-#pragma unroll
-            for (int j = 0; j < 4; ++j) xn[rr][j] = *((const f32x4*)xrow + F.lane + 64 * j); }
+            if (!first && row < MP) { const unsigned long long* xr = (const unsigned long long*)(P_XWB + (size_t)row * DM) + F.lane;
+#pragma unroll
+                for (int j = 0; j < 4; ++j) { const unsigned long long t = xr[64 * j]; xn[rr][j].x = __uint_as_float((unsigned)t); xn[rr][j].y = __uint_as_float((unsigned)(t >> 32)); } }
+            else { const float* xrow = first ? (row < MP ? INP(I_XP) + (size_t)row * DM : INP(I_XS) + (size_t)(row - MP) * DM) : P_XW + (size_t)row * DM;
+#pragma unroll
+                for (int j = 0; j < 4; ++j) xn[rr][j] = *((const f32x4*)xrow + F.lane + 64 * j); } }
         if (PFMOD) load_mod(row0);
     };
     if (gw * RPW < MT) load_rows(gw * RPW);
@@ -532,11 +571,16 @@
 #pragma unroll
         for (int rr = 0; rr < RPW; ++rr) { const int row = row0 + rr; f32x4 v[4]; float s = 0.f;
 #pragma unroll
-            for (int j = 0; j < 4; ++j) { v[j] = xv[rr][j]; s += (v[j].x * v[j].x + v[j].y * v[j].y) + (v[j].z * v[j].z + v[j].w * v[j].w); }
+            for (int j = 0; j < 4; ++j) { v[j] = xv[rr][j];
+                if (!first && row < MP) { const unsigned lo = __float_as_uint(v[j].x), hi = __float_as_uint(v[j].y); v[j] = (f32x4){lo_bf(lo), hi_bf(lo), lo_bf(hi), hi_bf(hi)}; }
+                s += (v[j].x * v[j].x + v[j].y * v[j].y) + (v[j].z * v[j].z + v[j].w * v[j].w); }
             const float rstd = rsqrtf(wave_sum(s) * (1.f / DM) + EPS);
             if (first && row >= MP) { f32x4* xo = (f32x4*)(P_XW + (size_t)row * DM) + F.lane;
 #pragma unroll
                 for (int j = 0; j < 4; ++j) xo[64 * j] = v[j]; }
+            if (first && row < MP) { unsigned long long* xo = (unsigned long long*)(P_XWB + (size_t)row * DM) + F.lane;
+#pragma unroll
+                for (int j = 0; j < 4; ++j) xo[64 * j] = (unsigned long long)pk2(v[j].x, v[j].y) | ((unsigned long long)pk2(v[j].z, v[j].w) << 32); }
             unsigned long long* o8 = (unsigned long long*)(P_HN + (size_t)row * DM) + F.lane;
 #pragma unroll
             for (int j = 0; j < 4; ++j) { v[j] = v[j] * rstd * nw4[j] * (scv[rr][j] + 1.f) + shv[rr][j];
@@ -545,11 +589,24 @@
         if (GATESP) {
             const bool b5 = F.lane & 32, b4 = F.lane & 16, b3 = F.lane & 8, b2 = F.lane & 4;
             float p[NG];
-#pragma unroll
-            for (int g = 0; g < NG; ++g) { float a0 = 0.f, a1 = 0.f;
-#pragma unroll
-                for (int j = 0; j < 4; ++j) { const f32x4 w4 = *(const LAS f32x4*)(wg + g * 1024 + 4 * F.lane + 256 * j);
-                    a0 += (va[j].x * w4.x + va[j].y * w4.y) + (va[j].z * w4.z + va[j].w * w4.w); a1 += (vb[j].x * w4.x + vb[j].y * w4.y) + (vb[j].z * w4.z + vb[j].w * w4.w); }
+            f32x4 wq[4];
+#pragma unroll
+            for (int j = 0; j < 4; ++j) wq[j] = *(const LAS f32x4*)(wg + 4 * F.lane + 256 * j);
+#pragma unroll
+            for (int g = 0; g < NG; ++g) { f32x2_t c0 = {0.f, 0.f}, c1 = {0.f, 0.f};
+                f32x4 wc[4];
+#pragma unroll
+                for (int j = 0; j < 4; ++j) wc[j] = wq[j];
+                if (g + 1 < NG) {
+#pragma unroll
+                    for (int j = 0; j < 4; ++j) wq[j] = *(const LAS f32x4*)(wg + (g + 1) * 1024 + 4 * F.lane + 256 * j); }
+                asm volatile("" : "+v"(wc[0]), "+v"(wc[1]), "+v"(wc[2]), "+v"(wc[3]) :: "memory");
+#pragma unroll
+                for (int j = 0; j < 4; ++j) { const f32x4 w4 = wc[j];
+                    const f32x2_t wl = __builtin_shufflevector(w4, w4, 0, 1), wh = __builtin_shufflevector(w4, w4, 2, 3);
+                    c0 = __builtin_elementwise_fma(__builtin_shufflevector(va[j], va[j], 0, 1), wl, c0); c0 = __builtin_elementwise_fma(__builtin_shufflevector(va[j], va[j], 2, 3), wh, c0);
+                    c1 = __builtin_elementwise_fma(__builtin_shufflevector(vb[j], vb[j], 0, 1), wl, c1); c1 = __builtin_elementwise_fma(__builtin_shufflevector(vb[j], vb[j], 2, 3), wh, c1); }
+                const float a0 = c0.x + c0.y, a1 = c1.x + c1.y;
                 const float send = b5 ? a0 : a1, keep = b5 ? a1 : a0; p[g] = keep + __shfl_xor(send, 32); }
             float q[12], r6[6], s3[3];
 #pragma unroll
@@ -563,22 +620,120 @@
         }
     }
 }
+typedef __bf16 bf2_t __attribute__((ext_vector_type(2)));
+__device__ __forceinline__ float dot2bf(unsigned a, unsigned b, float c) { return __builtin_amdgcn_fdot2_f32_bf16(__builtin_bit_cast(bf2_t, a), __builtin_bit_cast(bf2_t, b), c, false); }
+template <int NP>
+__device__ __forceinline__ void norm1g_block(Frame& F, int l, bool active, bool prompt, int blk, int part, int aoff, int shoff, int sxo, int dxo) {
+    constexpr int WSTR = 2064, WLO = NG * WSTR, NS = 32 / NP, CW = 1024 / NP;
+    LAS unsigned char* lds = F.lds; const bool first = l == 0;
+    const int lane = F.lane, r = lane & 15, kg = lane >> 4, row = blk * 16 + r, cb = CW * part;
+    LAS float* sx = (LAS float*)(lds + sxo); LAS f32x4* dx = (LAS f32x4*)(lds + dxo);
+    v4u xp[NS];
+    if (active) {
+        if (!first && prompt) { const v4u* src = (const v4u*)(P_XWB + (size_t)row * DM + cb) + kg;
+#pragma unroll
+            for (int j = 0; j < NS; ++j) xp[j] = src[4 * j]; }
+        else { const float* src = (first ? (prompt ? INP(I_XP) + (size_t)row * DM : INP(I_XS) + (size_t)(row - MP) * DM) : P_XW + (size_t)row * DM) + cb;
+            constexpr int QS = NS < 8 ? NS : 8;
+#pragma unroll
+            for (int q = 0; q < NS / QS; ++q) { f32x4 t[QS][2];
+#pragma unroll
+                for (int s8 = 0; s8 < QS; ++s8) { const int cc = 32 * (QS * q + s8) + 8 * kg;
+                    if (first) { t[s8][0] = __builtin_nontemporal_load((const f32x4*)(src + cc)); t[s8][1] = __builtin_nontemporal_load((const f32x4*)(src + cc + 4)); }
+                    else { t[s8][0] = *(const f32x4*)(src + cc); t[s8][1] = *(const f32x4*)(src + cc + 4); } }
+#pragma unroll
+                for (int s8 = 0; s8 < QS; ++s8) { const int j = QS * q + s8, cc = cb + 32 * j + 8 * kg;
+                    xp[j] = (v4u){pk2(t[s8][0].x, t[s8][0].y), pk2(t[s8][0].z, t[s8][0].w), pk2(t[s8][1].x, t[s8][1].y), pk2(t[s8][1].z, t[s8][1].w)};
+                    if (first && !prompt) { *(f32x4*)(P_XW + (size_t)row * DM + cc) = t[s8][0]; *(f32x4*)(P_XW + (size_t)row * DM + cc + 4) = t[s8][1]; } } }
+            if (first && prompt) {
+#pragma unroll
+                for (int j = 0; j < NS; ++j) *(v4u*)(P_XWB + (size_t)row * DM + cb + 32 * j + 8 * kg) = xp[j]; } }
+        float ss = 0.f;
+#pragma unroll
+        for (int j = 0; j < NS; ++j)
+#pragma unroll
+            for (int e = 0; e < 4; ++e) ss = dot2bf(xp[j][e], xp[j][e], ss);
+        ss += __shfl_xor(ss, 16); ss += __shfl_xor(ss, 32);
+        if (kg == 0) sx[part * 16 + r] = ss;
+    }
+    LBAR();
+    f32x4 d0 = {0.f, 0.f, 0.f, 0.f}, d1 = {0.f, 0.f, 0.f, 0.f};
+    if (active) {
+        float st = 0.f;
+#pragma unroll
+        for (int p = 0; p < NP; ++p) st += sx[p * 16 + r];
+        const float rstd = rsqrtf(st * (1.f / DM) + EPS);
+        const int g1 = 16 + (r < 8 ? r : 7);
+        bf16* hrow = P_HN + (size_t)row * DM;
+#pragma unroll
+        for (int j = 0; j < NS; ++j) { const int cc = cb + 32 * j + 8 * kg;
+            const f32x4 a0 = *(const LAS f32x4*)(lds + aoff + cc * 4), a1 = *(const LAS f32x4*)(lds + aoff + cc * 4 + 16), s0 = *(const LAS f32x4*)(lds + aoff + shoff + cc * 4), s1 = *(const LAS f32x4*)(lds + aoff + shoff + cc * 4 + 16);
+            const f32x4 x0 = {lo_bf(xp[j][0]), hi_bf(xp[j][0]), lo_bf(xp[j][1]), hi_bf(xp[j][1])}, x1 = {lo_bf(xp[j][2]), hi_bf(xp[j][2]), lo_bf(xp[j][3]), hi_bf(xp[j][3])};
+            const f32x4 h0 = x0 * rstd * a0 + s0, h1 = x1 * rstd * a1 + s1;
+            v4u H; H[0] = pk2(h0.x, h0.y); H[1] = pk2(h0.z, h0.w); H[2] = pk2(h1.x, h1.y); H[3] = pk2(h1.z, h1.w);
+            *(v4u*)(hrow + cc) = H;
+            v4u Lo; Lo[0] = pk2(h0.x - lo_bf(H[0]), h0.y - hi_bf(H[0])); Lo[1] = pk2(h0.z - lo_bf(H[1]), h0.w - hi_bf(H[1])); Lo[2] = pk2(h1.x - lo_bf(H[2]), h1.y - hi_bf(H[2])); Lo[3] = pk2(h1.z - lo_bf(H[3]), h1.w - hi_bf(H[3]));
+            const bf16x8 ah = __builtin_bit_cast(bf16x8, H), al = __builtin_bit_cast(bf16x8, Lo);
+            const bf16x8 bh0 = *(const LAS bf16x8*)(lds + r * WSTR + cc * 2), bl0 = *(const LAS bf16x8*)(lds + WLO + r * WSTR + cc * 2);
+            const bf16x8 bh1 = *(const LAS bf16x8*)(lds + g1 * WSTR + cc * 2), bl1 = *(const LAS bf16x8*)(lds + WLO + g1 * WSTR + cc * 2);
+            d0 = __builtin_amdgcn_mfma_f32_16x16x32_bf16(ah, bh0, d0, 0, 0, 0); d1 = __builtin_amdgcn_mfma_f32_16x16x32_bf16(ah, bh1, d1, 0, 0, 0);
+            d0 = __builtin_amdgcn_mfma_f32_16x16x32_bf16(al, bh0, d0, 0, 0, 0); d1 = __builtin_amdgcn_mfma_f32_16x16x32_bf16(al, bh1, d1, 0, 0, 0);
+            d0 = __builtin_amdgcn_mfma_f32_16x16x32_bf16(ah, bl0, d0, 0, 0, 0); d1 = __builtin_amdgcn_mfma_f32_16x16x32_bf16(ah, bl1, d1, 0, 0, 0); }
+        if (part > 0) { dx[((part - 1) * 64 + lane) * 2] = d0; dx[((part - 1) * 64 + lane) * 2 + 1] = d1; }
+    }
+    LBAR();
+    if (active && part == 0) {
+#pragma unroll
+        for (int p = 1; p < NP; ++p) { d0 += dx[((p - 1) * 64 + lane) * 2]; d1 += dx[((p - 1) * 64 + lane) * 2 + 1]; }
+#pragma unroll
+        for (int e = 0; e < 4; ++e) { float* go = P_GATES + (size_t)(blk * 16 + 4 * kg + e) * NG; go[r] = d0[e]; if (r < 8) go[16 + r] = d1[e]; } }
+}
+__device__ __forceinline__ void norm1g_phase(Frame& F, int l) {
+    constexpr int WSTR = 2064, WLO = NG * WSTR, AM = 2 * NG * WSTR, AMS = AM + 8192, SSQX = AMS + 16384, DX = SSQX + 1024;
+    static_assert(DX + 8192 + 7 * 64 * 32 <= MISC_OFF, "norm1g LDS map");
+    LAS unsigned char* lds = F.lds;
+    const int c = (int)blockIdx.x, w = F.wave;
+    const float* nwp = INP(I_N1W) + l * DM;
+    { const f32x2_t* wsrc = (const f32x2_t*)(P_WG + (size_t)l * NG * 1024);
+#pragma unroll
+      for (int h = 0; h < 2; ++h) { f32x2_t t[12];
+#pragma unroll
+          for (int i = 0; i < 12; ++i) t[i] = wsrc[F.tid + NTHR * (12 * h + i)];
+#pragma unroll
+          for (int i = 0; i < 12; ++i) { const int p = F.tid + NTHR * (12 * h + i), g = p >> 9, k2 = p & 511; const unsigned hi2 = pk2(t[i].x, t[i].y);
+              *(LAS unsigned*)(lds + g * WSTR + 4 * k2) = hi2; *(LAS unsigned*)(lds + WLO + g * WSTR + 4 * k2) = pk2(t[i].x - lo_bf(hi2), t[i].y - hi_bf(hi2)); } }
+      const float* mrow = P_MOD + ((size_t)l * MODROWS + (c >> 5)) * MODLD;
+#pragma unroll
+      for (int i = 0; i < 2; ++i) { const int k = F.tid + NTHR * i; ((LAS float*)(lds + AM))[k] = nwp[k] * (mrow[1024 + k] + 1.f); ((LAS float*)(lds + AM + 4096))[k] = mrow[k]; }
+      if (c < 64) {
+#pragma unroll
+          for (int i = 0; i < 4; ++i) { const int idx = F.tid + NTHR * i, hb = idx >> 10, k = idx & 1023; const float* ms = P_MOD + ((size_t)l * MODROWS + NB_P + 2 * c + hb) * MODLD;
+              ((LAS float*)(lds + AMS))[hb * 1024 + k] = nwp[k] * (ms[1024 + k] + 1.f); ((LAS float*)(lds + AMS + 8192))[hb * 1024 + k] = ms[k]; } } }
+    __syncthreads();
+    norm1g_block<2>(F, l, true, true, 4 * c + (w & 3), w >> 2, AM, 4096, SSQX + (w & 3) * 128, DX + (w & 3) * 2048);
+    if (c < 64) norm1g_block<8>(F, l, true, false, MP / 16 + c, w, AMS + ((F.lane & 15) >> 3) * 4096, 8192, SSQX + 512, DX + 8192);
+}
 __device__ __forceinline__ void final_norm_phase(Frame& F) {
     const int gw = blockIdx.x * NWAVES + F.wave, NGW = F.G * NWAVES; const float* nw = INP(I_FNW);
     f32x4 nw4[4], xn[4];
 #pragma unroll
     for (int j = 0; j < 4; ++j) nw4[j] = *(const f32x4*)(nw + 4 * F.lane + 256 * j);
-    if (gw < MT) {
-#pragma unroll
-        for (int j = 0; j < 4; ++j) xn[j] = *((const f32x4*)(P_XW + (size_t)gw * DM) + F.lane + 64 * j); }
+    auto ld = [&](int row) {
+        if (row < MP) { const unsigned long long* xr = (const unsigned long long*)(P_XWB + (size_t)row * DM) + F.lane;
+#pragma unroll
+            for (int j = 0; j < 4; ++j) { const unsigned long long t = xr[64 * j]; xn[j].x = __uint_as_float((unsigned)t); xn[j].y = __uint_as_float((unsigned)(t >> 32)); } }
+        else {
+#pragma unroll
+            for (int j = 0; j < 4; ++j) xn[j] = *((const f32x4*)(P_XW + (size_t)row * DM) + F.lane + 64 * j); } };
+    if (gw < MT) ld(gw);
     for (int row = gw; row < MT; row += NGW) {
         f32x4* o = (f32x4*)(OUTP() + (size_t)row * DM) + F.lane;
         f32x4 v[4]; float s = 0.f;
 #pragma unroll
-        for (int j = 0; j < 4; ++j) { v[j] = xn[j]; s += (v[j].x * v[j].x + v[j].y * v[j].y) + (v[j].z * v[j].z + v[j].w * v[j].w); }
-        if (row + NGW < MT) {
-#pragma unroll
-            for (int j = 0; j < 4; ++j) xn[j] = *((const f32x4*)(P_XW + (size_t)(row + NGW) * DM) + F.lane + 64 * j); }
+        for (int j = 0; j < 4; ++j) { v[j] = xn[j];
+            if (row < MP) { const unsigned lo = __float_as_uint(v[j].x), hi = __float_as_uint(v[j].y); v[j] = (f32x4){lo_bf(lo), hi_bf(lo), lo_bf(hi), hi_bf(hi)}; }
+            s += (v[j].x * v[j].x + v[j].y * v[j].y) + (v[j].z * v[j].z + v[j].w * v[j].w); }
+        if (row + NGW < MT) ld(row + NGW);
         const float rstd = rsqrtf(wave_sum(s) * (1.f / DM) + EPS);
 #pragma unroll
         for (int j = 0; j < 4; ++j) o[64 * j] = v[j] * rstd * nw4[j];
@@ -833,7 +988,7 @@
               for (int r = 0; r < 4; ++r) { const float y = ya[jj][r] + Dh * xs4[r], yz = y * siluf_(bf2f(*(const LAS bf16*)(lds + ZS + (ti * 16 + 4 * q4 + r) * 144 + p * 2)));
                   __builtin_amdgcn_raw_buffer_store_b16((bf16)f2bf(yz * (jj ? nw1 : nw0)), ryz, voffy + jj * 32, (rowbase + t0 + r) * (MIXW * 2), 0); sq[r] += yz * yz; } }
 #pragma unroll
-          for (int r = 0; r < 4; ++r) { float v = sq[r]; v += __shfl_xor(v, 1); v += __shfl_xor(v, 2); v += __shfl_xor(v, 4); v += __shfl_xor(v, 8);
+          for (int r = 0; r < 4; ++r) { float v = row16_sum(sq[r]);
               if (c16 == 0) ((LAS float*)(lds + SSQP))[(w & 1) * 64 + ti * 16 + 4 * q4 + r] = v; } }
         { const float dal = gt[192 + 63];
 #pragma unroll
@@ -1499,7 +1654,7 @@
           for (int i = 0; i < 2; ++i) { const bf16x8 v8 = kp[i];
 #pragma unroll
               for (int e = 0; e < 8; ++e) ks += bf2f((bf16)v8[e]); }
-          ks += __shfl_xor(ks, 1); ks += __shfl_xor(ks, 2);
+          ks += dppf<0xB1>(ks); ks += dppf<0x4E>(ks);
           if (part == 0) nn_next[d] = dc * nn[d] + ks; }
         LBAR();
     }
@@ -1599,7 +1754,7 @@
             for (int i = 0; i < 4; ++i) { const bf16x8 v8 = qp[i]; const f32x4 n0 = np[2 * i], n1 = np[2 * i + 1];
                 qn += bf2f((bf16)v8[0]) * n0.x + bf2f((bf16)v8[1]) * n0.y + bf2f((bf16)v8[2]) * n0.z + bf2f((bf16)v8[3]) * n0.w
                     + bf2f((bf16)v8[4]) * n1.x + bf2f((bf16)v8[5]) * n1.y + bf2f((bf16)v8[6]) * n1.z + bf2f((bf16)v8[7]) * n1.w; } }
-          dsum += __shfl_xor(dsum, 16); dsum += __shfl_xor(dsum, 32); qn += __shfl_xor(qn, 16); qn += __shfl_xor(qn, 32);
+          dsum = xsum32(xsum16(dsum)); qn = xsum32(xsum16(qn));
           const float pmt = fmaxf(mpv, gt[128 + trow]); const float dfull = dsum + fexp(mpv - pmt) * qn, dent = fmaxf(fabsf(dfull), fexp(-(gt[64 + trow] + pmt)));
           float dr[4], it4[4];
 #pragma unroll
@@ -1624,7 +1779,7 @@
 #pragma unroll
               for (int r = 0; r < 4; ++r) { ha[vj][r] = ha[vj][r] * dr[r]; sq[r] += ha[vj][r] * ha[vj][r]; }
 #pragma unroll
-          for (int r = 0; r < 4; ++r) { float v = sq[r]; v += __shfl_xor(v, 1); v += __shfl_xor(v, 2); v += __shfl_xor(v, 4); v += __shfl_xor(v, 8);
+          for (int r = 0; r < 4; ++r) { float v = row16_sum(sq[r]);
               if (c16 == 0) ((LAS float*)(lds + SSQP))[(w & 1) * 64 + ti * 16 + 4 * q4 + r] = v; } }
     }
     LBAR();
@@ -1702,7 +1857,7 @@
 #pragma unroll
         for (int g = 0; g < 4; ++g) { const float a0 = ra[4 * g], a1 = ra[4 * g + 1], a2 = ra[4 * g + 2], a3 = ra[4 * g + 3];
             GA[g] = (a0 * a1) * (a2 * a3); GB[g] = ((ri[4 * g] * a1 + ri[4 * g + 1]) * a2 + ri[4 * g + 2]) * a3 + ri[4 * g + 3];
-            OA[g] = __shfl_xor(GA[g], 32); OB[g] = __shfl_xor(GB[g], 32); }
+            OA[g] = xchg32(GA[g], lane); OB[g] = xchg32(GB[g], lane); }
         float TA = 1.f, TB = 0.f;
 #pragma unroll
         for (int g = 0; g < 4; ++g) {
@@ -1780,7 +1935,7 @@
             const float dt = dts[hh * 8 + tt], dA = dAs[hh * 8 + tt], dx = dt * xs[tt * 512 + hh * 64 + p]; float part = 0.f;
 #pragma unroll
             for (int j = 0; j < 16; ++j) { const int n = ((j >> 2) * 8 + nq) * 4 + (j & 3); S[j] = dA * S[j] + dx * Bm[tt * 128 + n]; part += Cm[tt * 128 + n] * S[j]; }
-            part += __shfl_xor(part, 1); part += __shfl_xor(part, 2); part += __shfl_xor(part, 4);
+            part = row8_sum(part);
             ymine = (nq == tt) ? part : ymine; }
         { const float y = ymine + dbuf[hh] * xs[nq * 512 + hh * 64 + p], yz = y * siluf_(zv);
           YC[(size_t)(rowbase + nq) * MIXW + h * 64 + p] = (bf16)f2bf(yz * nwbuf[hh * 64 + p]); ybuf[(hh * 8 + nq) * 64 + p] = yz; }
@@ -1791,7 +1946,7 @@
     { const int pr = tid >> 3, part = tid & 7, hh = pr >> 3, tt = pr & 7; float s = 0.f;
 #pragma unroll
       for (int j = 0; j < 8; ++j) { const float y = ybuf[pr * 64 + part * 8 + j]; s += y * y; }
-      s += __shfl_xor(s, 1); s += __shfl_xor(s, 2); s += __shfl_xor(s, 4);
+      s = row8_sum(s);
       if (part == 0) P_SSQ[(size_t)(rowbase + tt) * 16 + g * 8 + hh] = s; }
     if (g == 0) { float* co = OUTP() + O_S_SCONV + ((size_t)l * NB_S + b) * 3 * CONVD;
         for (int idx = tid; idx < 3 * CONVD; idx += NTHR) { const int j = idx / CONVD, c = idx % CONVD; co[idx] = bf2f(U[(size_t)(rowbase + SEQ_S - 3 + j) * NU + UC_XBC + c]); } }
@@ -1823,7 +1978,7 @@
         for (int j = 0; j < 4; ++j) { const f32x4 k4 = *(const LAS f32x4*)(k + tt * 128 + (dq + 8 * j) * 4), q4 = *(const LAS f32x4*)(q + tt * 128 + (dq + 8 * j) * 4);
             ca[j] = ca[j] * al + k4 * bva; cb[j] = cb[j] * al + k4 * bvb; n4[j] = n4[j] * al + k4 * be; pa += ca[j] * q4; pb += cb[j] * q4; pd += n4[j] * q4; }
         float sa = (pa.x + pa.y) + (pa.z + pa.w), sb = (pb.x + pb.y) + (pb.z + pb.w), sd = (pd.x + pd.y) + (pd.z + pd.w);
-        sa += __shfl_xor(sa, 1); sa += __shfl_xor(sa, 2); sa += __shfl_xor(sa, 4); sb += __shfl_xor(sb, 1); sb += __shfl_xor(sb, 2); sb += __shfl_xor(sb, 4); sd += __shfl_xor(sd, 1); sd += __shfl_xor(sd, 2); sd += __shfl_xor(sd, 4);
+        sa = row8_sum(sa); sb = row8_sum(sb); sd = row8_sum(sd);
         if (dq == 0) { const float rd = frcp(fmaxf(fabsf(sd), fexp(-m))); hbuf[tt * 128 + v] = sa * rd; hbuf[tt * 128 + 64 + v] = sb * rd; }
     }
     const float* nwp = INP(I_MNW) + l * 512 + h * 128; const float nwa = nwp[F.lane], nwb = nwp[64 + F.lane];
@@ -1895,7 +2050,7 @@
         float hv = h0[g], lo4[4], hi4[4];
 #pragma unroll
         for (int j = 0; j < 4; ++j) { hv = ra[4 * g + j] * hv + ri[4 * g + j]; lo4[j] = hv; }
-        float hx = __shfl_xor(hv, 32);
+        float hx = xchg32(hv, lane);
 #pragma unroll
         for (int j = 0; j < 4; ++j) { hx = ra[4 * g + j] * hx + ri[4 * g + j]; hi4[j] = hx; }
 #pragma unroll
@@ -1924,19 +2079,20 @@
 #endif
         constexpr int DUP_LO = DUPMIX == 5 ? 0 : DUPMIX == 6 ? N0 : DUPMIX == 7 ? N1 : DUPMIX == 2 ? N2 : DUPMIX == 3 ? N2 : DUPMIX == 4 ? N3 : DUPMIX == 8 ? N4 : 0, DUP_N = DUPMIX == 5 ? N0 : DUPMIX == 6 ? N1 - N0 : DUPMIX == 7 ? N2 - N1 : DUPMIX == 2 ? N5 - N2 : DUPMIX == 3 ? N3 - N2 : DUPMIX == 4 ? N4 - N3 : DUPMIX == 8 ? N5 - N4 : 0;
         constexpr int NSB2 = SSD2F ? NB_P * 32 * 2 : 0, NPB = (MERGEB && !SSD2PASS) ? NSB2 + NB_P * 4 * 32 : 0;
-        if (q >= N5 + ncv + NPB + DUP_N) break;
+        if (q >= N5 + ncv + NPB + DUP_N + (DUPMIX == 9 ? NPB : 0)) break;
 #ifndef QORDER
 #define QORDER 0
 #endif
         constexpr int NS = N5 - N2;
         const bool conv = QORDER == 1 ? (q >= N5 && q < N5 + ncv) : (q >= N2 && q < N2 + ncv);
-        const bool passb = q >= N5 + ncv && q < N5 + ncv + NPB;
+        const bool passb = (q >= N5 + ncv && q < N5 + ncv + NPB) || (DUPMIX == 9 && q >= N5 + ncv + NPB);
+        const int qb = (DUPMIX == 9 && q >= N5 + ncv + NPB) ? q - NPB : q;
         const int it = q >= N5 + ncv + NPB ? q - (N5 + ncv + NPB) + DUP_LO : QORDER == 1 ? (q < NS ? N2 + q : q - NS) : (q < N2 ? q : q - ncv);
         { int wv_ = F.wave; asm volatile("" : "+s"(wv_)); int t_ = wv_ * 64 + (int)__builtin_amdgcn_mbcnt_hi(~0u, __builtin_amdgcn_mbcnt_lo(~0u, 0u)); asm volatile("" : "+v"(t_)); F.tid = t_; F.lane = t_ & 63; F.wave = __builtin_amdgcn_readfirstlane(t_ >> 6); }
 #ifndef ITEMMASK
 #define ITEMMASK 63
 #endif
-        if (passb) { const int j0 = q - (N5 + ncv); if (j0 < NSB2) ssd_passB2(F, l, j0 >> 6, (j0 >> 1) & 31, j0 & 1, rep); else { const int j = j0 - NSB2; mlstm_passB(F, l, j >> 7, (j >> 5) & 3, j & 31, rep); } }
+        if (passb) { const int j0 = qb - (N5 + ncv); if (j0 < NSB2) ssd_passB2(F, l, j0 >> 6, (j0 >> 1) & 31, j0 & 1, rep); else { const int j = j0 - NSB2; mlstm_passB(F, l, j >> 7, (j >> 5) & 3, j & 31, rep); } }
         else if (conv) { convert_item(F, CONV_EARLY + (q - N2) * NWAVES + F.wave); LBAR(); }
         else if (it < N0) { if (ITEMMASK & 1) mlstm_passA(F, l, it >> 2, it & 3, rep); }
         else if (it < N1) { if (ITEMMASK & 2) { if (SSD2F) ssd_passA2(F, l, (it - N0) >> 4, (it - N0) & 15, rep); else if (SSD2PASS) ssd_passA(F, l, (it - N0) >> 4, (it - N0) & 15); else ssd_prompt_item(F, l, (it - N0) >> 4, (it - N0) & 15); } }
@@ -1996,19 +2152,19 @@
             const int l = (ph - 1) >> 3, sub_ = (ph - 1) & 7, sub = PREP ? (sub_ < 2 ? sub_ : sub_ - 1) : (sub_ < 3 ? sub_ : sub_ - 1);
             if (PREP && sub_ == 2) { if (PHMASK & 4) bca_prepass(F, l); }
             else if (!PREP && sub_ == 3) { if (PHMASK & 4) mixerB_phase(F, l, rep); } else
-            if (sub == 0) { if (PHMASK & 1) norm_phase<true>(F, l, 1); }
+            if (sub == 0) { if (PHMASK & 1) { if (F.G == 256) norm1g_phase(F, l); else norm_phase<true>(F, l, 1); } }
             else if (sub == 1) { if (PHMASK & 2) { pg8::Gemm g{P_HN, P_WINT + (size_t)l * NU * DM, MT, NU, DM}; pg8::StaticOrder S; S.init(MT, NU, F.G, (int)blockIdx.x);
                 pg8::EpiBf16<0> E{P_U, NU}; pg8::gemm_phase<pg8::EpiBf16<0>, pg8::StaticOrder, true, true>(F.lds, g, S, E, F.tid); } }
             else if (sub == 2) { if (PHMASK & 4) mixer_phase(F, l, rep); }
             else if (sub == 3) { if (PHMASK & 16) { pg8::Gemm g{P_YCAT, P_WOUTT + (size_t)l * DM * MIXW, MT, DM, MIXW}; pg8::MidkOrder S; S.init(MP, DM, MIXW, F.G, (int)blockIdx.x, 16);
-                const float* xp = l == 0 ? INP(I_XP) : P_XW; const float* xs = l == 0 ? INP(I_XS) : P_XW + (size_t)MP * DM; const float* gate = P_MOD + (size_t)l * MODROWS * MODLD + 2048;
-                pg8::EpiResid<true> E{xp, xs, P_XW, gate, P_SSQ, 16, 1.f / 1024.f, EPS}; pg8::gemm_phase<pg8::EpiResid<true>, pg8::MidkOrder, true, true>(F.lds, g, S, E, F.tid);
+                const float* gate = P_MOD + (size_t)l * MODROWS * MODLD + 2048;
+                pg8::EpiResid<true> E{(const pg8::bf16_t*)P_XWB, (pg8::bf16_t*)P_XWB, gate, P_SSQ, 16, 1.f / 1024.f, EPS};     pg8::gemm_phase<pg8::EpiResid<true>, pg8::MidkOrder, true, true>(F.lds, g, S, E, F.tid);
                 { pg8::SampleSplitOrder S2; S2.init(DM, MIXW, (int)blockIdx.x, 4, 16); pg8::EpiAtomic<true> E2{P_XW, gate, P_SSQ, 16, 1.f / 1024.f, EPS}; pg8::gemm_phase<pg8::EpiAtomic<true>, pg8::SampleSplitOrder, true, true>(F.lds, g, S2, E2, F.tid); } } }
             else if (sub == 4) { if (PHMASK & 32) norm_phase<false>(F, l, 2); }
             else if (sub == 5) { if (PHMASK & 64) { pg8::Gemm g{P_HN, P_WUPT + (size_t)l * DFF * DM, MT, DFF, DM}; pg8::StaticOrder S; S.init(MT, DFF, F.G, (int)blockIdx.x);
                 pg8::EpiBf16<1> E{P_HID, DFF}; pg8::gemm_phase<pg8::EpiBf16<1>, pg8::StaticOrder, true, true>(F.lds, g, S, E, F.tid); } }
             else { if (PHMASK & 128) { pg8::Gemm g{P_HID, P_WDNT + (size_t)l * DM * DFF, MT, DM, DFF}; pg8::StaticOrder S; S.init(MP, DM, F.G, (int)blockIdx.x); const float* gate = P_MOD + (size_t)l * MODROWS * MODLD + 5120;
-                pg8::EpiResid<false> E{P_XW, P_XW + (size_t)MP * DM, P_XW, gate, nullptr, 0, 0.f, 0.f}; pg8::gemm_phase<pg8::EpiResid<false>, pg8::StaticOrder, true, true>(F.lds, g, S, E, F.tid);
+                pg8::EpiResid<false> E{(const pg8::bf16_t*)P_XWB, (pg8::bf16_t*)P_XWB, gate, nullptr, 0, 0.f, 0.f}; pg8::gemm_phase<pg8::EpiResid<false>, pg8::StaticOrder, true, true>(F.lds, g, S, E, F.tid);
                 { pg8::SampleSplitOrder S2; S2.init(DM, DFF, (int)blockIdx.x, 4, 0); pg8::EpiAtomic<false> E2{P_XW, gate, nullptr, 0, 0.f, 0.f}; pg8::gemm_phase<pg8::EpiAtomic<false>, pg8::SampleSplitOrder, true, true>(F.lds, g, S2, E2, F.tid); } } }
         }
         if (ph + 1 < args.ph_hi) xcd_barrier(bar, F.tid);
```
